# Kernel tuning notes

Hardware: AMD Instinct MI355X
Metric: run time of the kernel (lower is better)

## Reference

```python
"""Hybrid bidirectional encoder layer stack (DEPTH layers, post-LN with DeepNorm residual scaling).

Per layer l:
  1. parallel head groups on the residual stream x (B,S,D): ONE combined input projection whose
     columns are partitioned into [GQA attention group | bidirectional mLSTM group];
     group outputs are concatenated and sent through ONE output projection;
     x = LN1(alpha*x + mix(x))
  2. 4-head cross-attention from x into the memory tokens mem (B,256,D);
     x = LN2(alpha*x + xattn(x, mem))
  3. PEER product-key retrieval over 128^2 single-neuron experts;
     x = LN3(alpha*x + peer(x))
Inputs: x (B,S,D) float32, mem (B,256,D) float32; per-layer weights stacked on a leading DEPTH axis.
Output: (B,S,D).
"""
import jax, jax.numpy as jnp
from jax import lax
import numpy as np

D_MODEL = 2048
BATCH = 4
SEQ = 4096
DEPTH = 1

GRID_W = 64
MEM_LEN = 256

ATT_HEAD_DIM = 128
ATT_WIDTH = D_MODEL // 2
ATT_HEADS = ATT_WIDTH // ATT_HEAD_DIM
ATT_KV_HEADS = 2
Q_BLOCK = 128
ROPE_THETA = 10000.0

ML_WIDTH = D_MODEL - ATT_WIDTH
ML_HEADS = 4
ML_V_DIM = ML_WIDTH // ML_HEADS
ML_QK_DIM = ML_V_DIM // 2
ML_CHUNK = 64

MIX_WIDTH = ATT_WIDTH + ML_WIDTH
IN_SPLITS = (ATT_WIDTH, ATT_KV_HEADS * ATT_HEAD_DIM, ATT_KV_HEADS * ATT_HEAD_DIM,
             ML_HEADS * ML_QK_DIM, ML_HEADS * ML_QK_DIM, ML_WIDTH, ML_WIDTH,
             2 * ML_HEADS, 2 * ML_HEADS)
IN_TOTAL = sum(IN_SPLITS)

XA_HEADS = 4
XA_HEAD_DIM = D_MODEL // XA_HEADS

PEER_HEADS = 8
PEER_NKEYS = 128
PEER_EXPERTS = PEER_NKEYS * PEER_NKEYS
PEER_TOPK = 16
PEER_QDIM = 256
PEER_BLOCK = 128

ALPHA = (2.0 * DEPTH) ** 0.25
BETA = (8.0 * DEPTH) ** -0.25

LN_EPS = 1e-5
RMS_EPS = 1e-6


def _layer_norm(x, g, b):
    xf = x.astype(jnp.float32)
    xc = xf - jnp.mean(xf, -1, keepdims=True)
    var = jnp.mean(xc * xc, -1, keepdims=True)
    y = xc * lax.rsqrt(var + LN_EPS) * g.astype(jnp.float32) + b.astype(jnp.float32)
    return y.astype(x.dtype)


def _rms_norm(x, g):
    xf = x.astype(jnp.float32)
    return xf * lax.rsqrt(jnp.mean(xf * xf, -1, keepdims=True) + RMS_EPS) * g.astype(jnp.float32)


def _axial_rope_tables(seq_len):
    rows = seq_len // GRID_W
    row = jnp.repeat(jnp.arange(rows, dtype=jnp.float32), GRID_W)
    col = jnp.tile(jnp.arange(GRID_W, dtype=jnp.float32), rows)
    n_freq = ATT_HEAD_DIM // 4
    inv_freq = ROPE_THETA ** (-jnp.arange(n_freq, dtype=jnp.float32) / n_freq)
    ang_r = row[:, None] * inv_freq
    ang_c = col[:, None] * inv_freq
    return (jnp.cos(ang_r), jnp.sin(ang_r), jnp.cos(ang_c), jnp.sin(ang_c))


def _rotate(z, cos, sin):
    z1, z2 = jnp.split(z, 2, axis=-1)
    c = cos[:, None, :]
    s = sin[:, None, :]
    return jnp.concatenate([z1 * c - z2 * s, z1 * s + z2 * c], axis=-1)


def _apply_axial_rope(z, tables):
    cos_r, sin_r, cos_c, sin_c = tables
    z_row, z_col = jnp.split(z, 2, axis=-1)
    return jnp.concatenate([_rotate(z_row, cos_r, sin_r), _rotate(z_col, cos_c, sin_c)], axis=-1)


def _blocked_gqa(q, k, v):
    B, S, H, Dh = q.shape
    G = H // ATT_KV_HEADS
    nb = S // Q_BLOCK
    qb = jnp.transpose(q.reshape(B, nb, Q_BLOCK, ATT_KV_HEADS, G, Dh), (1, 0, 2, 3, 4, 5))
    scale = Dh ** -0.5

    def block(q_blk):
        s = jnp.einsum('bqhgd,bkhd->bhgqk', q_blk, k, preferred_element_type=jnp.float32) * scale
        p = jax.nn.softmax(s, axis=-1)
        return jnp.einsum('bhgqk,bkhd->bqhgd', p.astype(v.dtype), v)

    o = lax.map(block, qb)
    return jnp.transpose(o, (1, 0, 2, 3, 4, 5)).reshape(B, S, H * Dh)


def _mlstm_chunkwise(q, k, v, log_f, log_i):
    '''One-direction stabilised mLSTM in chunkwise-parallel form.
    q, k (B,H,S,dk) (k pre-scaled by dk^-0.5); v (B,H,S,dv); log_f = logsigmoid(f~), log_i = i~ (B,H,S).
    C_t = f_t C_{t-1} + i_t k_t v_t^T, n_t = f_t n_{t-1} + i_t k_t,
    h~_t = C_t^T q_t / max(|n_t . q_t|, 1), carried with a running-max stabiliser m.
    Returns h~ (B,H,S,dv) float32.'''
    B, H, S, dk = q.shape
    dv = v.shape[-1]
    L = ML_CHUNK
    nc = S // L

    def to_chunks(a):
        return jnp.moveaxis(a.reshape((B, H, nc, L) + a.shape[3:]), 2, 0)

    within = jnp.tril(jnp.ones((L, L), dtype=bool))

    def step(carry, inp):
        C, n, m = carry
        qc, kc, vc, fc, ic = inp
        b = jnp.cumsum(fc, axis=-1)
        log_d = b[..., :, None] - b[..., None, :] + ic[..., None, :]
        log_d = jnp.where(within, log_d, -jnp.inf)
        log_inter = b + m[..., None]
        m_row = jnp.maximum(log_inter, jnp.max(log_d, axis=-1))
        d = jnp.exp(log_d - m_row[..., None])
        w_inter = jnp.exp(log_inter - m_row)
        qk = jnp.einsum('bhld,bhsd->bhls', qc, kc) * d
        num = jnp.einsum('bhls,bhse->bhle', qk, vc) + w_inter[..., None] * jnp.einsum('bhld,bhde->bhle', qc, C)
        den = jnp.sum(qk, axis=-1) + w_inter * jnp.einsum('bhld,bhd->bhl', qc, n)
        h = num / jnp.maximum(jnp.abs(den), jnp.exp(-m_row))[..., None]
        b_last = b[..., -1]
        log_w = b_last[..., None] - b + ic
        m_new = jnp.maximum(b_last + m, jnp.max(log_w, axis=-1))
        w = jnp.exp(log_w - m_new[..., None])
        decay = jnp.exp(b_last + m - m_new)
        C = decay[..., None, None] * C + jnp.einsum('bhs,bhsd,bhse->bhde', w, kc, vc)
        n = decay[..., None] * n + jnp.einsum('bhs,bhsd->bhd', w, kc)
        return (C, n, m_new), h

    init = (jnp.zeros((B, H, dk, dv), jnp.float32), jnp.zeros((B, H, dk), jnp.float32),
            jnp.zeros((B, H), jnp.float32))
    _, h = lax.scan(step, init, (to_chunks(q), to_chunks(k), to_chunks(v), to_chunks(log_f), to_chunks(log_i)))
    return jnp.moveaxis(h, 0, 2).reshape(B, H, S, dv)


def _flip_seq(z):
    return jnp.flip(z, axis=2)


def _ml_heads(z, dim):
    B, S, _ = z.shape
    return jnp.transpose(z.reshape(B, S, ML_HEADS, dim).astype(jnp.float32), (0, 2, 1, 3))


def _hybrid_mixer(x, w_in, b_igate, b_fgate, att_q_norm, att_k_norm, ml_norm, w_out):
    B, S, _ = x.shape
    h = x @ w_in
    cuts = np.cumsum(IN_SPLITS)[:-1].tolist()
    aq, ak, av, mq, mk, mv, mo, gi, gf = jnp.split(h, cuts, axis=-1)

    tables = _axial_rope_tables(S)
    aq = _apply_axial_rope(_rms_norm(aq.reshape(B, S, ATT_HEADS, ATT_HEAD_DIM), att_q_norm), tables).astype(x.dtype)
    ak = _apply_axial_rope(_rms_norm(ak.reshape(B, S, ATT_KV_HEADS, ATT_HEAD_DIM), att_k_norm), tables).astype(x.dtype)
    av = av.reshape(B, S, ATT_KV_HEADS, ATT_HEAD_DIM)
    att = _blocked_gqa(aq, ak, av)

    mq = _ml_heads(mq, ML_QK_DIM)
    mk = _ml_heads(mk, ML_QK_DIM) * (ML_QK_DIM ** -0.5)
    mv = _ml_heads(mv, ML_V_DIM)
    log_i = jnp.transpose((gi.reshape(B, S, 2, ML_HEADS) + b_igate).astype(jnp.float32), (2, 0, 3, 1))
    log_f = jnp.transpose(jax.nn.log_sigmoid((gf.reshape(B, S, 2, ML_HEADS) + b_fgate).astype(jnp.float32)), (2, 0, 3, 1))
    h_fwd = _mlstm_chunkwise(mq, mk, mv, log_f[0], log_i[0])
    h_bwd = _flip_seq(_mlstm_chunkwise(_flip_seq(mq), _flip_seq(mk), _flip_seq(mv),
                                       _flip_seq(log_f[1]), _flip_seq(log_i[1])))
    hm = jnp.transpose(h_fwd + h_bwd, (0, 2, 1, 3))
    hm = _rms_norm(hm, ml_norm.reshape(ML_HEADS, ML_V_DIM)).reshape(B, S, ML_WIDTH)
    ml = (hm * jax.nn.sigmoid(mo.astype(jnp.float32))).astype(x.dtype)

    return jnp.concatenate([att, ml], axis=-1) @ w_out


def _memory_cross_attention(x, mem, wq, wk, wv, wo):
    B, S, D = x.shape
    M = mem.shape[1]
    q = (x @ wq).reshape(B, S, XA_HEADS, XA_HEAD_DIM)
    k = (mem @ wk).reshape(B, M, XA_HEADS, XA_HEAD_DIM)
    v = (mem @ wv).reshape(B, M, XA_HEADS, XA_HEAD_DIM)
    s = jnp.einsum('bqhd,bkhd->bhqk', q, k, preferred_element_type=jnp.float32) * (XA_HEAD_DIM ** -0.5)
    p = jax.nn.softmax(s, axis=-1)
    o = jnp.einsum('bhqk,bkhd->bqhd', p.astype(v.dtype), v).reshape(B, S, D)
    return o @ wo


def _peer(x, wq, subkeys, u, v):
    B, S, D = x.shape
    T = B * S
    xt = x.reshape(T, D)
    q = (xt @ wq).reshape(T, PEER_HEADS, 2, PEER_QDIM // 2)
    s = jnp.einsum('thcd,hckd->thck', q, subkeys).astype(jnp.float32)
    top_s, top_i = lax.top_k(s, PEER_TOPK)
    cand_s = top_s[:, :, 0, :, None] + top_s[:, :, 1, None, :]
    cand_e = top_i[:, :, 0, :, None] * PEER_NKEYS + top_i[:, :, 1, None, :]
    best_s, best_pos = lax.top_k(cand_s.reshape(T, PEER_HEADS, PEER_TOPK * PEER_TOPK), PEER_TOPK)
    experts = jnp.take_along_axis(cand_e.reshape(T, PEER_HEADS, PEER_TOPK * PEER_TOPK), best_pos, axis=-1)
    gates = jax.nn.softmax(best_s, axis=-1)
    E = PEER_HEADS * PEER_TOPK
    nb = T // PEER_BLOCK
    experts = experts.reshape(nb, PEER_BLOCK, E)
    gates = gates.reshape(nb, PEER_BLOCK, E).astype(x.dtype)

    def block(args):
        xb, eb, gb = args
        a = jax.nn.gelu(jnp.einsum('ted,td->te', u[eb], xb), approximate=False) * gb
        return jnp.einsum('te,ted->td', a, v[eb])

    out = lax.map(block, (xt.reshape(nb, PEER_BLOCK, D), experts, gates))
    return out.reshape(B, S, D)


def setup_inputs(seed: int = 0) -> dict:
    key = jax.random.key(seed)
    ks = jax.random.split(key, 23)
    f32 = jnp.float32
    D = D_MODEL

    def nrm(k, shape, scale):
        return jax.random.normal(k, shape, f32) * scale

    def gain(k, shape):
        return 1.0 + 0.02 * jax.random.normal(k, shape, f32)

    def bias(k, shape):
        return 0.02 * jax.random.normal(k, shape, f32)

    col_scale = jnp.asarray(np.concatenate(
        [np.full((n,), BETA if i in (2, 5) else 1.0, dtype=np.float32) for i, n in enumerate(IN_SPLITS)]))
    return {
        'x': nrm(ks[0], (BATCH, SEQ, D), 1.0),
        'mem': nrm(ks[1], (BATCH, MEM_LEN, D), 1.0),
        'w_in': nrm(ks[2], (DEPTH, D, IN_TOTAL), D ** -0.5) * col_scale,
        'b_igate': -1.0 + 0.1 * jax.random.normal(ks[3], (DEPTH, 2, ML_HEADS), f32),
        'b_fgate': jnp.linspace(3.0, 6.0, ML_HEADS, dtype=f32) + 0.1 * jax.random.normal(ks[4], (DEPTH, 2, ML_HEADS), f32),
        'att_q_norm': gain(ks[5], (DEPTH, ATT_HEAD_DIM)),
        'att_k_norm': gain(ks[6], (DEPTH, ATT_HEAD_DIM)),
        'ml_norm': gain(ks[7], (DEPTH, ML_WIDTH)),
        'w_out': nrm(ks[8], (DEPTH, MIX_WIDTH, D), MIX_WIDTH ** -0.5) * BETA,
        'ln1_g': gain(ks[9], (DEPTH, D)),
        'ln1_b': bias(ks[10], (DEPTH, D)),
        'xa_wq': nrm(ks[11], (DEPTH, D, D), D ** -0.5),
        'xa_wk': nrm(ks[12], (DEPTH, D, D), D ** -0.5),
        'xa_wv': nrm(ks[13], (DEPTH, D, D), D ** -0.5) * BETA,
        'xa_wo': nrm(ks[14], (DEPTH, D, D), D ** -0.5) * BETA,
        'ln2_g': gain(ks[15], (DEPTH, D)),
        'ln2_b': bias(ks[16], (DEPTH, D)),
        'peer_wq': nrm(ks[17], (DEPTH, D, PEER_HEADS * PEER_QDIM), D ** -0.5),
        'peer_subkeys': nrm(ks[18], (DEPTH, PEER_HEADS, 2, PEER_NKEYS, PEER_QDIM // 2), (PEER_QDIM // 2) ** -0.5),
        'peer_u': nrm(ks[19], (DEPTH, PEER_EXPERTS, D), D ** -0.5),
        'peer_v': nrm(ks[20], (DEPTH, PEER_EXPERTS, D), (PEER_HEADS * PEER_TOPK) ** -0.5) * BETA,
        'ln3_g': gain(ks[21], (DEPTH, D)),
        'ln3_b': bias(ks[22], (DEPTH, D)),
    }


def reference(x, mem, w_in, b_igate, b_fgate, att_q_norm, att_k_norm, ml_norm, w_out,
              ln1_g, ln1_b, xa_wq, xa_wk, xa_wv, xa_wo, ln2_g, ln2_b,
              peer_wq, peer_subkeys, peer_u, peer_v, ln3_g, ln3_b):
    for l in range(DEPTH):
        y = _hybrid_mixer(x, w_in[l], b_igate[l], b_fgate[l], att_q_norm[l], att_k_norm[l], ml_norm[l], w_out[l])
        x = _layer_norm(ALPHA * x + y, ln1_g[l], ln1_b[l])
        y = _memory_cross_attention(x, mem, xa_wq[l], xa_wk[l], xa_wv[l], xa_wo[l])
        x = _layer_norm(ALPHA * x + y, ln2_g[l], ln2_b[l])
        y = _peer(x, peer_wq[l], peer_subkeys[l], peer_u[l], peer_v[l])
        x = _layer_norm(ALPHA * x + y, ln3_g[l], ln3_b[l])
    return x
```

## Files before the change

### kernel.hip

```cpp
#include <hip/hip_runtime.h>
#include <hip/hip_bf16.h>
#include <hip/hip_cooperative_groups.h>
#include <cstdio>
#include <cstdint>
namespace cg = cooperative_groups;

#define GAS __attribute__((address_space(1)))
#define LAS __attribute__((address_space(3)))
typedef unsigned short bf16_t;
typedef short bf16x8 __attribute__((ext_vector_type(8)));
typedef short s16x4 __attribute__((ext_vector_type(4)));
typedef float f32x4 __attribute__((ext_vector_type(4)));
typedef float f32x2 __attribute__((ext_vector_type(2)));
typedef float f32x16 __attribute__((ext_vector_type(16)));
typedef unsigned u32x4 __attribute__((ext_vector_type(4)));
typedef unsigned u32x2 __attribute__((ext_vector_type(2)));

constexpr int NB = 4, SEQ = 4096, DM = 2048, NT = NB * SEQ;
constexpr int MEML = 256, NMEM = NB * MEML;
constexpr int IN_TOTAL = 4624, HP = 4608, NPAD = 4864;
constexpr int C_AQ = 0, C_AK = 1024, C_AV = 1280, C_MQ = 1536, C_MK = 2048, C_MV = 2560, C_MO = 3584, C_G = 4608;
constexpr int NEXP = 16384;
constexpr float ALPHA = 1.189207115002721f;
constexpr float LN_EPS = 1e-5f, RMS_EPS = 1e-6f;
constexpr int NWAVES = 8, NTHREADS = 512;

constexpr size_t MiB = 1u << 20;
constexpr size_t WS_CTL = 0, CTL_ZERO_BYTES = 65536;
constexpr size_t WS_WIN = 2 * MiB;
constexpr size_t WS_WOUT = 22 * MiB, WS_XWQ = 30 * MiB, WS_XWK = 38 * MiB, WS_XWV = 46 * MiB, WS_XWO = 54 * MiB, WS_PWQ = 62 * MiB;
constexpr size_t WS_SK = 70 * MiB;
constexpr size_t WS_MEMB = 71 * MiB;
constexpr size_t WS_K2 = 75 * MiB;
constexpr size_t WS_V2T = 79 * MiB;
constexpr size_t WS_GATES = 83 * MiB;
constexpr size_t WS_EXP = 84 * MiB, WS_PG = 92 * MiB;
constexpr size_t WS_XN = 100 * MiB;
constexpr size_t WS_H = 164 * MiB;
constexpr size_t WS_ZB = WS_H, WS_Q2 = WS_H + 64 * MiB, WS_O2 = WS_H + 64 * MiB, WS_PQ = WS_H + 64 * MiB;
constexpr size_t WS_ST1 = 330 * MiB, WS_ST2 = 336 * MiB;
constexpr size_t WS_CS = 32768;
constexpr size_t WS_CSP = 342 * MiB;
constexpr size_t WS_UB = 308 * MiB, WS_VB = 372 * MiB;
constexpr size_t WS_USC = 1 * MiB, WS_VSC = 1 * MiB + 65536;
constexpr size_t WS_WQN = 400 * MiB;
constexpr size_t WS_MT = 408 * MiB;
constexpr size_t WS_VWT = 424 * MiB;
constexpr size_t WS_CS2 = 1 * MiB + 262144;
constexpr size_t WS_END = 448 * MiB;
constexpr int CW_BAR = 4096;

constexpr int RING_BYTES = 131072;
constexpr int LDSCTL_OFF = 143360;
constexpr int LDS_BYTES = 155648;

#define LDS_WAIT() asm volatile("s_waitcnt lgkmcnt(0)" ::: "memory")
#define VM_WAIT() asm volatile("s_waitcnt vmcnt(0)" ::: "memory")
#define SBAR() __builtin_amdgcn_sched_barrier(0)
__device__ __forceinline__ unsigned f2bf(float f) { unsigned u = __builtin_bit_cast(unsigned, f); return (u + 0x7fffu + ((u >> 16) & 1u)) >> 16; }
__device__ __forceinline__ float bf2f(unsigned short h) { return __builtin_bit_cast(float, (unsigned)h << 16); }
__device__ __forceinline__ float bflo(unsigned w) { return __builtin_bit_cast(float, w << 16); }
__device__ __forceinline__ float bfhi(unsigned w) { return __builtin_bit_cast(float, w & 0xffff0000u); }
typedef __bf16 bf16x2_t __attribute__((ext_vector_type(2)));
__device__ __forceinline__ unsigned cvt_pk_bf16(float lo, float hi) { const f32x2 v = {lo, hi}; return __builtin_bit_cast(unsigned, __builtin_convertvector(v, bf16x2_t)); }
__device__ __forceinline__ unsigned pk2(float lo, float hi) { return cvt_pk_bf16(lo, hi); }
__device__ __forceinline__ float wave_sum(float v) {
#pragma unroll
    for (int o = 1; o < 64; o <<= 1) v += __shfl_xor(v, o);
    return v;
}
__device__ __forceinline__ float wave_max(float v) {
#pragma unroll
    for (int o = 1; o < 64; o <<= 1) v = fmaxf(v, __shfl_xor(v, o));
    return v;
}
__device__ __forceinline__ int crow(int r, int hi) { return (r & 3) + 8 * (r >> 2) + 4 * hi; }

#define XB_TMO      128
#define XB_XCNT(j)  (256  + 64 * (j))
#define XB_XSUB(j)  (1280 + 64 * (j))
#define XB_XGEN(j)  (2304 + 64 * (j))
#define XB_TOP      3328
#define XB_TOPGEN   3392
#define XCD_BAR_WORDS 3456
#define XB_SPIN_CAP (1u << 20)
__device__ __forceinline__ unsigned xb_ld(unsigned* p)              { return __hip_atomic_load((GAS unsigned*)p, __ATOMIC_RELAXED, __HIP_MEMORY_SCOPE_AGENT); }
__device__ __forceinline__ unsigned xb_add(unsigned* p, unsigned v) { return __hip_atomic_fetch_add((GAS unsigned*)p, v, __ATOMIC_RELAXED, __HIP_MEMORY_SCOPE_AGENT); }
__device__ __forceinline__ unsigned xb_xcc_id() { return (unsigned)__builtin_amdgcn_s_getreg((3 << 11) | 20) & 0xFu; }
#define XB_SPIN(cond, bar) do { unsigned _sp = 0; while (cond) { __builtin_amdgcn_s_sleep(1); \
    if ((++_sp & 255u) == 0u) { if (xb_ld(&(bar)[XB_TMO])) break; if (_sp > XB_SPIN_CAP) { (void)xb_add(&(bar)[XB_TMO], 1u); break; } } } } while (0)
struct XcdBarrier { unsigned* bar; unsigned x; volatile LAS unsigned* st; };
__device__ __forceinline__ XcdBarrier xcd_barrier_post(unsigned* bar, volatile LAS unsigned* st, bool leader) {
    XcdBarrier b; b.bar = bar; b.x = xb_xcc_id(); b.st = st;
    if (leader) (void)xb_add(&bar[XB_XCNT(b.x)], 1u);
    return b;
}
__device__ __forceinline__ void xcd_barrier_complete(unsigned* bar, unsigned x, unsigned& nloc, unsigned& nx) {
    const unsigned G = gridDim.x * gridDim.y * gridDim.z;
    unsigned sum, cnt, mine, sp = 0u;
    for (;;) {
        sum = 0u; cnt = 0u; mine = 0u;
#pragma unroll
        for (unsigned j = 0; j < 16; ++j) { const unsigned c = xb_ld(&bar[XB_XCNT(j)]); sum += c; cnt += (c > 0u) ? 1u : 0u; mine = (j == x) ? c : mine; }
        if (sum == G) break;
        __builtin_amdgcn_s_sleep(1);
        if ((++sp & 255u) == 0u) { if (xb_ld(&bar[XB_TMO])) break; if (sp > XB_SPIN_CAP) { (void)xb_add(&bar[XB_TMO], 1u); break; } }
    }
    nloc = mine > 0u ? mine : 1u; nx = cnt > 0u ? cnt : 1u;
}
__device__ __forceinline__ void xcd_barrier(const XcdBarrier& b, bool leader) {
    asm volatile("s_waitcnt vmcnt(0)" ::: "memory");
    __syncthreads();
    if (leader) {
        unsigned* bar = b.bar;
        __builtin_amdgcn_s_waitcnt(0);
        unsigned nloc = b.st[0], nx = b.st[1];
        if (nloc == 0u) { xcd_barrier_complete(bar, b.x, nloc, nx); b.st[0] = nloc; b.st[1] = nx; }
        const unsigned old = xb_add(&bar[XB_XSUB(b.x)], 1u);
        const unsigned gen = old / nloc;
        if (old + 1u == (gen + 1u) * nloc) {
            __builtin_amdgcn_fence(__ATOMIC_RELEASE, "agent");
            asm volatile("s_waitcnt vmcnt(0)" ::: "memory");
            const unsigned og = xb_add(&bar[XB_TOP], 1u);
            const unsigned tg = og / nx;
            if (og + 1u == (tg + 1u) * nx) xb_add(&bar[XB_TOPGEN], 1u);
            else XB_SPIN(xb_ld(&bar[XB_TOPGEN]) == tg, bar);
            __builtin_amdgcn_fence(__ATOMIC_ACQUIRE, "agent");
            xb_add(&bar[XB_XGEN(b.x)], 1u);
            asm volatile("s_waitcnt vmcnt(0)" ::: "memory");
        } else {
            XB_SPIN(xb_ld(&bar[XB_XGEN(b.x)]) == gen, bar);
            __builtin_amdgcn_fence(__ATOMIC_ACQUIRE, "agent");
            asm volatile("s_waitcnt vmcnt(0)" ::: "memory");
        }
    }
    __syncthreads();
}

__device__ __forceinline__ void ctr_barrier(unsigned* cnt, unsigned target, bool leader) {
    asm volatile("s_waitcnt vmcnt(0)" ::: "memory");
    __syncthreads();
    if (leader) {
        __builtin_amdgcn_fence(__ATOMIC_RELEASE, "agent");
        asm volatile("s_waitcnt vmcnt(0)" ::: "memory");
        (void)xb_add(cnt, 1u);
        unsigned sp = 0u;
        while (xb_ld(cnt) < target) { __builtin_amdgcn_s_sleep(2); if (++sp > (1u << 24)) break; }
        __builtin_amdgcn_fence(__ATOMIC_ACQUIRE, "agent");
        asm volatile("s_waitcnt vmcnt(0)" ::: "memory");
    }
    __syncthreads();
}

namespace pg8 {
constexpr int BM = 256, BK = 64, HALF = 128, HTB = HALF * BK * 2, STAGE_BYTES = 8 * HTB, NXCD = 8, WGM = 8;
__host__ __device__ __forceinline__ int lds_byte(int r, int c) { const int st = (r >> 4) * 2 + (c >> 5), rr = r & 15, cc = c & 31, ob = rr * 64 + cc * 2; return st * 1024 + (ob ^ (((ob >> 9) & 1) << 5)); }
__host__ __device__ __forceinline__ void stage_rc(int b, int& R, int& C) { const int st = b / 1024, sb = b % 1024, swz = sb ^ (((sb >> 9) & 1) << 5); R = (st >> 1) * 16 + swz / 64; C = (st & 1) * 32 + (swz % 64) / 2; }
__host__ __device__ __forceinline__ int perm32(int rho) { const int n = rho >> 4, i = rho & 15; return 8 * (i >> 2) + 4 * n + (i & 3); }

struct Unit { int pm, pn; const char* a; const char* b; };
struct Gemm { int lda, ldb, K; };

struct PlainOrder {
    const bf16_t* A; const bf16_t* Bt; int lda, ldb; int nM, nN, nwg, G, c, c0;
    __device__ void init(const bf16_t* A_, const bf16_t* Bt_, int lda_, int ldb_, int M, int N, int G_, int c_, int c0_ = 0) { A = A_; Bt = Bt_; lda = lda_; ldb = ldb_; nM = M / BM; nN = N / BM; nwg = nM * nN; G = G_; c = c_; c0 = c0_; }
    __device__ bool next(int i, Unit& u) const {
        const int cc = c - c0; if (cc < 0) return false;
        const long L = (long)i * G + cc; if (L >= nwg) return false;
        int wgid = (int)L; { const int q = nwg / NXCD, r = nwg % NXCD, xcd = wgid % NXCD, off = wgid / NXCD; wgid = (xcd < r ? xcd * (q + 1) : r * (q + 1) + (xcd - r) * q) + off; }
        const int nig = WGM * nN, gid = wgid / nig, fm = gid * WGM, gsz = (nM - fm) < WGM ? (nM - fm) : WGM;
        u.pm = fm + ((wgid % nig) % gsz); u.pn = (wgid % nig) / gsz;
        u.a = (const char*)(A + (size_t)u.pm * BM * lda); u.b = (const char*)(Bt + (size_t)u.pn * BM * ldb); return true;
    }
};

template <class Epi, class Sched>
__device__ __forceinline__ void gemm_phase(LAS unsigned char* lds, const int tid, const int wid, const Gemm g, const Sched& S, const Epi& E) {
    const int lane = tid & 63, wr = wid >> 2, wc = wid & 3, fr = lane & 15, fq = lane >> 4;
    const int K = g.K, nt = K / BK;
    unsigned voffA[2], voffB[2];
#pragma unroll
    for (int i = 0; i < 2; ++i) { int R, C; stage_rc(tid * 16 + i * 8192, R, C); const int Rb = Epi::PERM ? ((R & ~31) + perm32(R & 31)) : R;
        voffA[i] = (unsigned)(R * g.lda + C) * 2u; voffB[i] = (unsigned)(Rb * g.ldb + C) * 2u; }
    const size_t kstep = (size_t)(BK * 2);
    const size_t hsA = (size_t)HALF * g.lda * 2, hsB = (size_t)HALF * g.ldb * 2;
    const unsigned ldsw = (unsigned)wid * 1024u;
    const int aoff = lds_byte(wr * 64 + fr, fq * 8), boff = lds_byte(wc * 32 + fr, fq * 8);
#define PG8_SA(b, h) (((b) * 2 + (h)) * HTB)
#define PG8_SB(b, h) ((4 + (b) * 2 + (h)) * HTB)
#define PG8_STAGE(bufoff, gbase, voff) do { _Pragma("unroll") for (int _i = 0; _i < 2; ++_i) \
        __builtin_amdgcn_global_load_lds((const unsigned*)((const char*)(gbase) + (voff)[_i]), (LAS unsigned*)(lds + (bufoff) + ldsw + _i * 8192), 16, 0, 0); } while (0)
#define PG8_LDA(dst, b, h) do { _Pragma("unroll") for (int m = 0; m < 4; ++m) _Pragma("unroll") for (int k = 0; k < 2; ++k) dst[m][k] = *(const LAS bf16x8*)(lds + PG8_SA(b, h) + aoff + m * 2048 + k * 1024); } while (0)
#define PG8_LDB(dst, b, h) do { _Pragma("unroll") for (int n = 0; n < 2; ++n) _Pragma("unroll") for (int k = 0; k < 2; ++k) dst[n][k] = *(const LAS bf16x8*)(lds + PG8_SB(b, h) + boff + n * 2048 + k * 1024); } while (0)
#define PG8_MMA(ai, bj, At, Bt) do { __builtin_amdgcn_s_setprio(1); _Pragma("unroll") for (int m = 0; m < 4; ++m) _Pragma("unroll") for (int n = 0; n < 2; ++n) _Pragma("unroll") for (int k = 0; k < 2; ++k) \
        acc[ai][bj][m][n] = __builtin_amdgcn_mfma_f32_16x16x32_bf16(Bt[n][k], At[m][k], acc[ai][bj][m][n], 0, 0, 0); __builtin_amdgcn_s_setprio(0); } while (0)
#define PG8_WAIT_V(n) asm volatile("s_waitcnt vmcnt(" #n ")" ::: "memory")
#define PG8_WAIT_L(n) asm volatile("s_waitcnt lgkmcnt(" #n ")" ::: "memory")
#define PG8_BAR __builtin_amdgcn_s_barrier()
#define PG8_SCHED __builtin_amdgcn_sched_barrier(0)
    Unit cur, nxt; int ui = 0;
    if (!S.next(0, cur)) return;
    f32x4 acc[2][2][4][2];
#pragma unroll
    for (int a = 0; a < 2; ++a)
#pragma unroll
        for (int b = 0; b < 2; ++b)
#pragma unroll
            for (int m = 0; m < 4; ++m)
#pragma unroll
                for (int n = 0; n < 2; ++n) acc[a][b][m][n] = (f32x4){0.f, 0.f, 0.f, 0.f};
    bf16x8 At[4][2], B0[2][2], B1[2][2];
    const char* cA = cur.a; const char* cB = cur.b;
    PG8_STAGE(PG8_SB(0, 0), cB, voffB); PG8_STAGE(PG8_SB(0, 1), cB + hsB, voffB); PG8_STAGE(PG8_SA(0, 0), cA, voffA); PG8_STAGE(PG8_SA(0, 1), cA + hsA, voffA);
    if (wr == 1) PG8_BAR;
    PG8_WAIT_V(2); PG8_BAR;
    PG8_STAGE(PG8_SB(1, 0), cB + kstep, voffB); PG8_STAGE(PG8_SA(1, 0), cA + kstep, voffA); PG8_STAGE(PG8_SB(1, 1), cB + hsB + kstep, voffB);
    PG8_WAIT_V(6); PG8_BAR;
    for (;;) {
        const bool has_next = S.next(ui + 1, nxt);
        const char* nA = has_next ? nxt.a : cA; const char* nB = has_next ? nxt.b : cB;
        for (int t = 0; t < nt; t += 2) {
            const bool last = (t == nt - 2);
            const char* a1 = cA + (size_t)(t + 1) * kstep;
            const char* a2 = last ? nA : cA + (size_t)(t + 2) * kstep; const char* b2 = last ? nB : cB + (size_t)(t + 2) * kstep;
            const char* a3 = a2 + kstep; const char* b3 = b2 + kstep;
            PG8_LDB(B0, 0, 0); PG8_LDB(B1, 0, 1); PG8_SCHED; PG8_LDA(At, 0, 0); PG8_STAGE(PG8_SA(1, 1), a1 + hsA, voffA);
            PG8_WAIT_V(8); PG8_WAIT_L(0); PG8_BAR; PG8_MMA(0, 0, At, B0); PG8_MMA(0, 1, At, B1); PG8_BAR; PG8_SCHED;
            PG8_LDA(At, 0, 1); PG8_STAGE(PG8_SB(0, 0), b2, voffB); PG8_STAGE(PG8_SB(0, 1), b2 + hsB, voffB); PG8_STAGE(PG8_SA(0, 0), a2, voffA);
            PG8_WAIT_V(8); PG8_WAIT_L(0); PG8_BAR; PG8_MMA(1, 0, At, B0); PG8_MMA(1, 1, At, B1); PG8_BAR; PG8_SCHED;
            PG8_LDB(B0, 1, 0); PG8_LDB(B1, 1, 1); PG8_SCHED; PG8_LDA(At, 1, 0); PG8_STAGE(PG8_SA(0, 1), a2 + hsA, voffA);
            PG8_WAIT_V(8); PG8_WAIT_L(0); PG8_BAR; PG8_MMA(0, 0, At, B0); PG8_MMA(0, 1, At, B1); PG8_BAR; PG8_SCHED;
            PG8_LDA(At, 1, 1); PG8_STAGE(PG8_SB(1, 0), b3, voffB); PG8_STAGE(PG8_SB(1, 1), b3 + hsB, voffB); PG8_STAGE(PG8_SA(1, 0), a3, voffA);
            PG8_WAIT_V(8); PG8_WAIT_L(0); PG8_BAR; PG8_MMA(1, 0, At, B0); PG8_MMA(1, 1, At, B1); PG8_BAR; PG8_SCHED;
        }
        if (wr == 0) PG8_BAR;
        E(acc, cur, wr, wc, fr, fq);
        if (!has_next) break;
#pragma unroll
        for (int a = 0; a < 2; ++a)
#pragma unroll
            for (int b = 0; b < 2; ++b)
#pragma unroll
                for (int m = 0; m < 4; ++m)
#pragma unroll
                    for (int n = 0; n < 2; ++n) acc[a][b][m][n] = (f32x4){0.f, 0.f, 0.f, 0.f};
        cur = nxt; cA = nA; cB = nB; ++ui;
        if (wr == 1) PG8_BAR;
    }
    PG8_WAIT_V(0);
    PG8_BAR;
#undef PG8_SA
#undef PG8_SB
#undef PG8_STAGE
#undef PG8_LDA
#undef PG8_LDB
#undef PG8_MMA
#undef PG8_WAIT_V
#undef PG8_WAIT_L
#undef PG8_BAR
#undef PG8_SCHED
}

struct EpiBf16 {
    static constexpr bool PERM = true;
    bf16_t* O; int ldc; float scale;
    __device__ __forceinline__ void operator()(const f32x4 (&acc)[2][2][4][2], const Unit& u, int wr, int wc, int fr, int fq) const {
        const int row0 = u.pm * BM + wr * 64 + fr, col0 = u.pn * BM + wc * 32 + 8 * fq;
#pragma unroll
        for (int ai = 0; ai < 2; ++ai)
#pragma unroll
            for (int m = 0; m < 4; ++m) { bf16_t* rowp = O + (size_t)(row0 + ai * HALF + m * 16) * ldc + col0;
#pragma unroll
                for (int bj = 0; bj < 2; ++bj) { const f32x4 v0 = acc[ai][bj][m][0] * scale, v1 = acc[ai][bj][m][1] * scale;
                    u32x4 w; w.x = cvt_pk_bf16(v0[0], v0[1]); w.y = cvt_pk_bf16(v0[2], v0[3]); w.z = cvt_pk_bf16(v1[0], v1[1]); w.w = cvt_pk_bf16(v1[2], v1[3]);
                    *(u32x4*)(rowp + bj * HALF) = w; } }
    }
};
struct EpiH {
    static constexpr bool PERM = true;
    bf16_t* H; float* gates;
    __device__ __forceinline__ void operator()(const f32x4 (&acc)[2][2][4][2], const Unit& u, int wr, int wc, int fr, int fq) const {
        const int row0 = u.pm * BM + wr * 64 + fr;
        if (u.pn < 18) {
            const int col0 = u.pn * BM + wc * 32 + 8 * fq;
#pragma unroll
            for (int ai = 0; ai < 2; ++ai)
#pragma unroll
                for (int m = 0; m < 4; ++m) { bf16_t* rowp = H + (size_t)(row0 + ai * HALF + m * 16) * HP + col0;
#pragma unroll
                    for (int bj = 0; bj < 2; ++bj) { const f32x4 v0 = acc[ai][bj][m][0], v1 = acc[ai][bj][m][1];
                        u32x4 w; w.x = cvt_pk_bf16(v0[0], v0[1]); w.y = cvt_pk_bf16(v0[2], v0[3]); w.z = cvt_pk_bf16(v1[0], v1[1]); w.w = cvt_pk_bf16(v1[2], v1[3]);
                        *(u32x4*)(rowp + bj * HALF) = w; } }
        } else if (wc == 0 && fq < 2) {
#pragma unroll
            for (int ai = 0; ai < 2; ++ai)
#pragma unroll
                for (int m = 0; m < 4; ++m) { float* rowp = gates + (size_t)(row0 + ai * HALF + m * 16) * 16 + 8 * fq;
                    *(f32x4*)(rowp) = acc[ai][0][m][0]; *(f32x4*)(rowp + 4) = acc[ai][0][m][1]; }
        }
    }
};
__device__ __forceinline__ void ln_build_table(const f32x2* __restrict__ ST, int pm, int tid, LAS f32x2* tab) {
    const int rl = tid >> 1, hf = tid & 1; const f32x2* p = ST + (size_t)(pm * BM + rl) * 32 + 16 * hf; float s = 0.f, q = 0.f;
#pragma unroll
    for (int j = 0; j < 16; ++j) { const f32x2 v = p[j]; s += v[0]; q += v[1]; }
    s += __shfl_xor(s, 1); q += __shfl_xor(q, 1);
    const float mean = s * (1.0f / DM); const float var = fmaxf(q * (1.0f / DM) - mean * mean, 0.f);
    if (hf == 0) tab[rl] = (f32x2){mean, 1.0f / sqrtf(var + LN_EPS)};
}
template <class Sched> __device__ __forceinline__ int ln_build_tables(const f32x2* __restrict__ ST, const Sched& S, int tid, LAS f32x2* tab) {
    Unit u; int pm0 = -1;
    if (S.next(0, u)) { pm0 = u.pm; ln_build_table(ST, u.pm, tid, tab); if (S.next(1, u)) ln_build_table(ST, u.pm, tid, tab + 256); }
    LDS_WAIT(); __syncthreads();
    return pm0;
}
template <int MODE> struct EpiResStats {
    static constexpr bool PERM = true;
    const float* base; bf16_t* zb; f32x2* stn; LAS const f32x2* tab; int pm0; const float* gain; const float* bias; float alpha;
    __device__ __forceinline__ void operator()(const f32x4 (&acc)[2][2][4][2], const Unit& u, int wr, int wc, int fr, int fq) const {
        const int row0 = u.pm * BM + wr * 64 + fr, col0 = u.pn * BM + wc * 32 + 8 * fq;
        f32x4 gg[2][2], bb[2][2];
        if (MODE == 1) {
#pragma unroll
            for (int bj = 0; bj < 2; ++bj)
#pragma unroll
                for (int n = 0; n < 2; ++n) { gg[bj][n] = *(const f32x4*)(gain + col0 + bj * HALF + 4 * n); bb[bj][n] = *(const f32x4*)(bias + col0 + bj * HALF + 4 * n); } }
        u32x4 zin[3][2]; f32x4 xin[3][2][2];
#define ERS_LOAD(IT, SLOT) do { const int ai_ = (IT) >> 2, m_ = (IT) & 3; const size_t off_ = (size_t)(row0 + ai_ * HALF + m_ * 16) * DM + col0; \
            _Pragma("unroll") for (int bj = 0; bj < 2; ++bj) { if (MODE == 1) zin[SLOT][bj] = *(const u32x4*)(zb + off_ + bj * HALF); \
                else { xin[SLOT][bj][0] = *(const f32x4*)(base + off_ + bj * HALF); xin[SLOT][bj][1] = *(const f32x4*)(base + off_ + bj * HALF + 4); } } } while (0)
        ERS_LOAD(0, 0); ERS_LOAD(1, 1);
#pragma unroll
        for (int it = 0; it < 8; ++it) { const int ai = it >> 2, m = it & 3, sl = it % 3;
            if (it + 2 < 8) ERS_LOAD(it + 2, (it + 2) % 3);
            const int row = row0 + ai * HALF + m * 16; const size_t off = (size_t)row * DM + col0;
            f32x2 st = {0.f, 1.f}; if (MODE == 1) st = tab[(u.pm == pm0 ? 0 : 256) + ai * HALF + wr * 64 + m * 16 + fr];
            float s = 0.f, q = 0.f;
#pragma unroll
            for (int bj = 0; bj < 2; ++bj) { f32x4 o[2];
                if (MODE == 1) { const u32x4 zo = zin[sl][bj];
                    const f32x4 z0 = {bflo(zo[0]), bfhi(zo[0]), bflo(zo[1]), bfhi(zo[1])}, z1 = {bflo(zo[2]), bfhi(zo[2]), bflo(zo[3]), bfhi(zo[3])};
                    o[0] = ((z0 - st[0]) * st[1] * gg[bj][0] + bb[bj][0]) * alpha + acc[ai][bj][m][0]; o[1] = ((z1 - st[0]) * st[1] * gg[bj][1] + bb[bj][1]) * alpha + acc[ai][bj][m][1];
                } else {
                    o[0] = xin[sl][bj][0] * alpha + acc[ai][bj][m][0]; o[1] = xin[sl][bj][1] * alpha + acc[ai][bj][m][1]; }
#pragma unroll
                for (int n = 0; n < 2; ++n) { s += (o[n][0] + o[n][1]) + (o[n][2] + o[n][3]); q += (o[n][0] * o[n][0] + o[n][1] * o[n][1]) + (o[n][2] * o[n][2] + o[n][3] * o[n][3]); }
                u32x4 w; w.x = cvt_pk_bf16(o[0][0], o[0][1]); w.y = cvt_pk_bf16(o[0][2], o[0][3]); w.z = cvt_pk_bf16(o[1][0], o[1][1]); w.w = cvt_pk_bf16(o[1][2], o[1][3]);
                *(u32x4*)(zb + off + bj * HALF) = w; }
            s += __shfl_xor(s, 16); s += __shfl_xor(s, 32); q += __shfl_xor(q, 16); q += __shfl_xor(q, 32);
            if (fq == 0) stn[(size_t)row * 32 + 4 * u.pn + wc] = (f32x2){s, q}; }
#undef ERS_LOAD
    }
};
struct EpiLnFold {
    static constexpr bool PERM = true;
    bf16_t* O; int ldc; LAS const f32x2* tab; int pm0; const float* colsum; const float* bw;
    __device__ __forceinline__ void operator()(const f32x4 (&acc)[2][2][4][2], const Unit& u, int wr, int wc, int fr, int fq) const {
        const int row0 = u.pm * BM + wr * 64 + fr, col0 = u.pn * BM + wc * 32 + 8 * fq;
        f32x4 cs[2][2], bb[2][2];
#pragma unroll
        for (int bj = 0; bj < 2; ++bj)
#pragma unroll
            for (int n = 0; n < 2; ++n) { cs[bj][n] = *(const f32x4*)(colsum + col0 + bj * HALF + 4 * n); bb[bj][n] = *(const f32x4*)(bw + col0 + bj * HALF + 4 * n); }
#pragma unroll
        for (int ai = 0; ai < 2; ++ai)
#pragma unroll
            for (int m = 0; m < 4; ++m) { const int row = row0 + ai * HALF + m * 16; bf16_t* rowp = O + (size_t)row * ldc + col0; const f32x2 s = tab[(u.pm == pm0 ? 0 : 256) + ai * HALF + wr * 64 + m * 16 + fr];
#pragma unroll
                for (int bj = 0; bj < 2; ++bj) { const f32x4 v0 = (acc[ai][bj][m][0] - cs[bj][0] * s[0]) * s[1] + bb[bj][0], v1 = (acc[ai][bj][m][1] - cs[bj][1] * s[0]) * s[1] + bb[bj][1];
                    u32x4 w; w.x = cvt_pk_bf16(v0[0], v0[1]); w.y = cvt_pk_bf16(v0[2], v0[3]); w.z = cvt_pk_bf16(v1[0], v1[1]); w.w = cvt_pk_bf16(v1[2], v1[3]);
                    *(u32x4*)(rowp + bj * HALF) = w; } }
    }
};
struct EpiSoftmaxP {
    static constexpr bool PERM = true;
    bf16_t* P; int ldc; float scale; LAS float* tmax; LAS float* tsum;
    __device__ __forceinline__ void operator()(f32x4 (&acc)[2][2][4][2], const Unit& u, int wr, int wc, int fr, int fq) const {
        int fro = fr; asm volatile("" : "+v"(fro));
        const int row0 = u.pm * BM + wr * 64 + fro, col0 = u.pn * BM + wc * 32 + 8 * fq;
        float mx[2][4];
#pragma unroll
        for (int ai = 0; ai < 2; ++ai)
#pragma unroll
            for (int m = 0; m < 4; ++m) { float v = -__builtin_inff();
#pragma unroll
                for (int bj = 0; bj < 2; ++bj)
#pragma unroll
                    for (int n = 0; n < 2; ++n) { const f32x4 x = acc[ai][bj][m][n]; v = fmaxf(v, fmaxf(fmaxf(x[0], x[1]), fmaxf(x[2], x[3]))); }
                v = fmaxf(v, __shfl_xor(v, 16)); v = fmaxf(v, __shfl_xor(v, 32)); mx[ai][m] = v;
                if (fq == 0) tmax[(ai * HALF + wr * 64 + m * 16 + fro) * 4 + wc] = v; }
        LDS_WAIT(); __builtin_amdgcn_s_barrier(); asm volatile("" ::: "memory");
#pragma unroll
        for (int ai = 0; ai < 2; ++ai)
#pragma unroll
            for (int m = 0; m < 4; ++m) { const f32x4 pm4 = *(const LAS f32x4*)(tmax + (ai * HALF + wr * 64 + m * 16 + fro) * 4);
                const float rm = fmaxf(fmaxf(pm4[0], pm4[1]), fmaxf(pm4[2], pm4[3])) * scale; float s = 0.f;
#pragma unroll
                for (int bj = 0; bj < 2; ++bj)
#pragma unroll
                    for (int n = 0; n < 2; ++n) { f32x4 x = acc[ai][bj][m][n];
#pragma unroll
                        for (int j = 0; j < 4; ++j) { x[j] = __expf(x[j] * scale - rm); s += x[j]; }
                        acc[ai][bj][m][n] = x; }
                s += __shfl_xor(s, 16); s += __shfl_xor(s, 32);
                if (fq == 0) tsum[(ai * HALF + wr * 64 + m * 16 + fro) * 4 + wc] = s; }
        LDS_WAIT(); __builtin_amdgcn_s_barrier(); asm volatile("" ::: "memory");
#pragma unroll
        for (int ai = 0; ai < 2; ++ai)
#pragma unroll
            for (int m = 0; m < 4; ++m) { const f32x4 ps4 = *(const LAS f32x4*)(tsum + (ai * HALF + wr * 64 + m * 16 + fro) * 4);
                const float inv = 1.0f / ((ps4[0] + ps4[1]) + (ps4[2] + ps4[3])); bf16_t* rowp = P + (size_t)(row0 + ai * HALF + m * 16) * ldc + col0;
#pragma unroll
                for (int bj = 0; bj < 2; ++bj) { const f32x4 v0 = acc[ai][bj][m][0] * inv, v1 = acc[ai][bj][m][1] * inv;
                    u32x4 w; w.x = cvt_pk_bf16(v0[0], v0[1]); w.y = cvt_pk_bf16(v0[2], v0[3]); w.z = cvt_pk_bf16(v1[0], v1[1]); w.w = cvt_pk_bf16(v1[2], v1[3]);
                    *(u32x4*)(rowp + bj * HALF) = w; } }
    }
};
struct EpiLnSoftmaxP {
    static constexpr bool PERM = true;
    EpiSoftmaxP sm; LAS const f32x2* tab; const float* cs; const float* bw;
    __device__ __forceinline__ void operator()(f32x4 (&acc)[2][2][4][2], const Unit& u, int wr, int wc, int fr, int fq) const {
        int fro = fr; asm volatile("" : "+v"(fro));
        const int col0 = u.pn * BM + wc * 32 + 8 * fq;
#pragma unroll
        for (int bj = 0; bj < 2; ++bj)
#pragma unroll
            for (int n = 0; n < 2; ++n) { const f32x4 c4 = *(const f32x4*)(cs + col0 + bj * HALF + 4 * n), b4 = *(const f32x4*)(bw + col0 + bj * HALF + 4 * n);
#pragma unroll
                for (int ai = 0; ai < 2; ++ai)
#pragma unroll
                    for (int m = 0; m < 4; ++m) { const f32x2 st = tab[ai * HALF + wr * 64 + m * 16 + fro]; acc[ai][bj][m][n] = (acc[ai][bj][m][n] - c4 * st[0]) * st[1] + b4; } }
        sm(acc, u, wr, wc, fr, fq);
    }
};
struct BatchOrder : PlainOrder {
    size_t bstride;
    __device__ bool next(int i, Unit& u) const { if (!PlainOrder::next(i, u)) return false; u.b += (size_t)(u.pm >> 4) * bstride; return true; }
};
struct EpiF32 {
    static constexpr bool PERM = false;
    float* C; int ldc; float scale;
    __device__ __forceinline__ void operator()(const f32x4 (&acc)[2][2][4][2], const Unit& u, int wr, int wc, int fr, int fq) const {
        const int row0 = u.pm * BM + wr * 64 + fr, col0 = u.pn * BM + wc * 32 + 4 * fq;
#pragma unroll
        for (int ai = 0; ai < 2; ++ai)
#pragma unroll
            for (int m = 0; m < 4; ++m) { float* rowp = C + (size_t)(row0 + ai * HALF + m * 16) * ldc + col0;
#pragma unroll
                for (int bj = 0; bj < 2; ++bj)
#pragma unroll
                    for (int n = 0; n < 2; ++n) *(f32x4*)(rowp + bj * HALF + n * 16) = acc[ai][bj][m][n] * scale; }
    }
};
}

struct Ctx { LAS unsigned char* lds; int tid, lane, wave, vcu, G, gw, NGW, bx; };

__device__ __forceinline__ void p0_transpose_item(const float* W, int K, int N, bf16_t* WT, LAS float* scr, int item, int nblk, int lane,
                                                  const float* gvec = nullptr, const float* bvec = nullptr, float* colsum = nullptr, float* bw = nullptr, bf16_t* WN = nullptr) {
    const int kb = item / nblk, nb = item % nblk, k0 = 64 * kb, n0 = 32 * nb;
    const int nn = n0 + (lane & 31);
    float pcs = 0.f, pbw = 0.f; float wv[32];
#pragma unroll
    for (int i = 0; i < 32; ++i) { const int kk = 2 * i + (lane >> 5); wv[i] = (nn < N) ? W[(size_t)(k0 + kk) * N + nn] : 0.f; }
#pragma unroll
    for (int i = 0; i < 32; ++i) { const int kk = 2 * i + (lane >> 5); float w = wv[i];
        if (gvec) { pbw += w * bvec[k0 + kk]; w *= gvec[k0 + kk]; pcs += w; }
        scr[kk * 33 + (lane & 31)] = w; }
    if (gvec) { pcs += __shfl_xor(pcs, 32); pbw += __shfl_xor(pbw, 32); if (lane < 32) { colsum[(size_t)kb * 2048 + nn] = pcs; bw[(size_t)kb * 2048 + nn] = pbw; } }
    LDS_WAIT(); asm volatile("" ::: "memory");
    if (WN) {
        const LAS float* rp = scr + lane * 33;
#pragma unroll
        for (int q = 0; q < 4; ++q) { u32x4 o; o.x = pk2(rp[8 * q], rp[8 * q + 1]); o.y = pk2(rp[8 * q + 2], rp[8 * q + 3]); o.z = pk2(rp[8 * q + 4], rp[8 * q + 5]); o.w = pk2(rp[8 * q + 6], rp[8 * q + 7]);
            *(u32x4*)(WN + (size_t)(k0 + lane) * N + n0 + 8 * q) = o; }
        LDS_WAIT(); asm volatile("" ::: "memory");
        return; }
    const int c = lane & 7;
#pragma unroll
    for (int j = 0; j < 4; ++j) { const int n = (lane >> 3) + 8 * j; const LAS float* s = scr + (8 * c) * 33 + n;
        u32x4 o; o.x = pk2(s[0 * 33], s[1 * 33]); o.y = pk2(s[2 * 33], s[3 * 33]); o.z = pk2(s[4 * 33], s[5 * 33]); o.w = pk2(s[6 * 33], s[7 * 33]);
        *(u32x4*)(WT + (size_t)(n0 + n) * K + k0 + 8 * c) = o; }
    LDS_WAIT(); asm volatile("" ::: "memory");
}
__device__ __forceinline__ void p0_convert(const Ctx& C, const float* __restrict__ src, bf16_t* __restrict__ dst, long n8) {
    const long gt = (long)C.vcu * NTHREADS + C.tid, NGT = (long)C.G * NTHREADS;
    long i = gt;
    for (; i + 3 * NGT < n8; i += 4 * NGT) {
        f32x4 a[4], b[4];
#pragma unroll
        for (int u = 0; u < 4; ++u) { a[u] = *(const f32x4*)(src + (i + u * NGT) * 8); b[u] = *(const f32x4*)(src + (i + u * NGT) * 8 + 4); }
#pragma unroll
        for (int u = 0; u < 4; ++u) { u32x4 o; o.x = pk2(a[u][0], a[u][1]); o.y = pk2(a[u][2], a[u][3]); o.z = pk2(b[u][0], b[u][1]); o.w = pk2(b[u][2], b[u][3]); *(u32x4*)(dst + (i + u * NGT) * 8) = o; }
    }
    for (; i < n8; i += NGT) {
        const f32x4 a = *(const f32x4*)(src + i * 8), b = *(const f32x4*)(src + i * 8 + 4);
        u32x4 o; o.x = pk2(a[0], a[1]); o.y = pk2(a[2], a[3]); o.z = pk2(b[0], b[1]); o.w = pk2(b[2], b[3]);
        *(u32x4*)(dst + i * 8) = o;
    }
}

__device__ __forceinline__ void p0_convert_rowscale(const Ctx& C, const float* __restrict__ src, bf16_t* __restrict__ dst, const float* __restrict__ g, long n8) {
    const long gt = (long)C.vcu * NTHREADS + C.tid, NGT = (long)C.G * NTHREADS;
    for (long i = gt; i < n8; i += NGT) { const float sc = g[i >> 8];
        const f32x4 a = *(const f32x4*)(src + i * 8) * sc, b = *(const f32x4*)(src + i * 8 + 4) * sc;
        u32x4 o; o.x = pk2(a[0], a[1]); o.y = pk2(a[2], a[3]); o.z = pk2(b[0], b[1]); o.w = pk2(b[2], b[3]);
        *(u32x4*)(dst + i * 8) = o; }
}
__device__ __forceinline__ void pass_knormrope(const Ctx& C, bf16_t* H, const float* __restrict__ kn) {
    const int l = C.lane, p = l & 31, isc = l >> 5;
    const int d1 = isc * 64 + p, d2 = d1 + 32;
    const float invf = exp2f(-(float)p * (13.287712379549449f / 32.0f));
    const float gk1 = kn[d1], gk2 = kn[d2];
    for (int row = C.gw; row < NT; row += C.NGW) {
        const int t = row & (SEQ - 1); const float pos = (float)(isc ? (t & 63) : (t >> 6));
        const float ang = pos * invf; const float rev = ang * 0.15915494309189535f; const float fr = rev - floorf(rev);
        const float sn = __builtin_amdgcn_sinf(fr), cs = __builtin_amdgcn_cosf(fr);
        bf16_t* hr = H + (size_t)row * HP + C_AK;
        float z1[2], z2[2], ss[2];
#pragma unroll
        for (int hd = 0; hd < 2; ++hd) { z1[hd] = bf2f(hr[hd * 128 + d1]); z2[hd] = bf2f(hr[hd * 128 + d2]); ss[hd] = z1[hd] * z1[hd] + z2[hd] * z2[hd]; }
#pragma unroll
        for (int o = 1; o < 64; o <<= 1) { ss[0] += __shfl_xor(ss[0], o); ss[1] += __shfl_xor(ss[1], o); }
#pragma unroll
        for (int hd = 0; hd < 2; ++hd) { const float rstd = 1.0f / sqrtf(ss[hd] * (1.0f / 128.0f) + RMS_EPS);
            const float a = z1[hd] * rstd * gk1, b = z2[hd] * rstd * gk2;
            hr[hd * 128 + d1] = (bf16_t)f2bf(a * cs - b * sn); hr[hd * 128 + d2] = (bf16_t)f2bf(a * sn + b * cs); }
    }
}

__device__ __forceinline__ void pass_mlpost(const Ctx& C, const bf16_t* __restrict__ HF, const bf16_t* __restrict__ HBk, const bf16_t* __restrict__ H, const float* __restrict__ mlnorm, bf16_t* __restrict__ CC) {
    for (int row = C.gw; row < NT; row += C.NGW) {
        f32x4 v[4]; u32x2 mo[4]; float ss[4];
#pragma unroll
        for (int hh = 0; hh < 4; ++hh) { const int col = hh * 256 + C.lane * 4;
            { const u32x2 a = *(const u32x2*)(HF + (size_t)row * 1024 + col), b = *(const u32x2*)(HBk + (size_t)row * 1024 + col);
              v[hh] = (f32x4){bflo(a.x) + bflo(b.x), bfhi(a.x) + bfhi(b.x), bflo(a.y) + bflo(b.y), bfhi(a.y) + bfhi(b.y)}; }
            mo[hh] = *(const u32x2*)(H + (size_t)row * HP + C_MO + col);
            ss[hh] = v[hh][0] * v[hh][0] + v[hh][1] * v[hh][1] + v[hh][2] * v[hh][2] + v[hh][3] * v[hh][3]; }
#pragma unroll
        for (int o = 1; o < 64; o <<= 1) {
#pragma unroll
            for (int hh = 0; hh < 4; ++hh) ss[hh] += __shfl_xor(ss[hh], o); }
#pragma unroll
        for (int hh = 0; hh < 4; ++hh) { const int col = hh * 256 + C.lane * 4;
            const float rstd = 1.0f / sqrtf(ss[hh] * (1.0f / 256.0f) + RMS_EPS);
            const f32x4 g = *(const f32x4*)(mlnorm + col);
            const float m0 = bflo(mo[hh].x), m1 = bfhi(mo[hh].x), m2 = bflo(mo[hh].y), m3 = bfhi(mo[hh].y);
            const float o0 = v[hh][0] * rstd * g[0] / (1.0f + __expf(-m0)), o1 = v[hh][1] * rstd * g[1] / (1.0f + __expf(-m1));
            const float o2 = v[hh][2] * rstd * g[2] / (1.0f + __expf(-m2)), o3 = v[hh][3] * rstd * g[3] / (1.0f + __expf(-m3));
            u32x2 o; o.x = pk2(o0, o1); o.y = pk2(o2, o3);
            *(u32x2*)(CC + (size_t)row * DM + 1024 + col) = o; }
    }
}

__device__ __forceinline__ void pass_softmax(const Ctx& C, const float* __restrict__ SC, bf16_t* __restrict__ P) {
    for (int row = C.gw; row < NT; row += C.NGW) {
        const f32x4* sr = (const f32x4*)(SC + (size_t)row * 1024) + C.lane;
        u32x2* pr = (u32x2*)(P + (size_t)row * 1024) + C.lane;
        f32x4 v[4]; float mx[4], sm[4];
#pragma unroll
        for (int h = 0; h < 4; ++h) { v[h] = sr[64 * h]; mx[h] = fmaxf(fmaxf(v[h][0], v[h][1]), fmaxf(v[h][2], v[h][3])); }
#pragma unroll
        for (int o = 1; o < 64; o <<= 1) {
#pragma unroll
            for (int h = 0; h < 4; ++h) mx[h] = fmaxf(mx[h], __shfl_xor(mx[h], o)); }
#pragma unroll
        for (int h = 0; h < 4; ++h) { v[h][0] = __expf(v[h][0] - mx[h]); v[h][1] = __expf(v[h][1] - mx[h]); v[h][2] = __expf(v[h][2] - mx[h]); v[h][3] = __expf(v[h][3] - mx[h]); sm[h] = (v[h][0] + v[h][1]) + (v[h][2] + v[h][3]); }
#pragma unroll
        for (int o = 1; o < 64; o <<= 1) {
#pragma unroll
            for (int h = 0; h < 4; ++h) sm[h] += __shfl_xor(sm[h], o); }
#pragma unroll
        for (int h = 0; h < 4; ++h) { const float inv = 1.0f / sm[h]; u32x2 o; o.x = pk2(v[h][0] * inv, v[h][1] * inv); o.y = pk2(v[h][2] * inv, v[h][3] * inv); pr[64 * h] = o; }
    }
}

namespace attn {
constexpr int D = 128, NW = 8, QBLK = 32, KVBLK = 64;
constexpr float SCALE = 0.088388347648318440f;
constexpr float THR = 8.f;
constexpr int LDQ = HP, LDK = HP, LDO = DM;
constexpr size_t SHM_V = KVBLK * D * 2, SHM_K = KVBLK * D * 2, SHM_ATTN = 2 * SHM_V + 2 * SHM_K + NW * 64 * 4;
#define KSWZ(row, colB) ((row) * 256 + ((colB) ^ (((row) & 7) << 4)))
__device__ __forceinline__ unsigned cvtpk(float lo, float hi) { unsigned r; asm volatile("v_cvt_pk_bf16_f32 %0, %1, %2" : "=v"(r) : "v"(lo), "v"(hi)); return r; }
__device__ __forceinline__ void partialSM(f32x16& p0, f32x16& p1, float& m_reg, float& mn, float& alpha) {
  constexpr float C = SCALE * 1.4426950408889634f;
  float pmax = p0[0]; for (int r = 1; r < 16; ++r) pmax = fmaxf(pmax, p0[r]); for (int r = 0; r < 16; ++r) pmax = fmaxf(pmax, p1[r]);
  { auto rr = __builtin_amdgcn_permlane32_swap(__float_as_uint(pmax), __float_as_uint(pmax), false, false);
    pmax = fmaxf(__uint_as_float(rr[0]), __uint_as_float(rr[1])); }
  if (__builtin_expect(__all(pmax - m_reg <= THR / SCALE), 1)) { mn = m_reg; alpha = 1.f; }
  else { mn = fmaxf(m_reg, pmax); alpha = __builtin_amdgcn_exp2f((m_reg - mn) * C); m_reg = mn; }
  float mnC = -mn * C;
  for (int r = 0; r < 16; ++r) p0[r] = fmaf(p0[r], C, mnC); for (int r = 0; r < 16; ++r) p1[r] = fmaf(p1[r], C, mnC);
  for (int r = 0; r < 16; ++r) p0[r] = __builtin_amdgcn_exp2f(p0[r]);
}
__device__ __forceinline__ void finishSM(f32x16& p0, f32x16& p1, float alpha, float& l_reg, bf16x8& pa0, bf16x8& pa1, bf16x8& pa2, bf16x8& pa3) {
  for (int r = 0; r < 16; ++r) p1[r] = __builtin_amdgcn_exp2f(p1[r]);
  float ps = 0; for (int r = 0; r < 16; ++r) ps += p0[r]; for (int r = 0; r < 16; ++r) ps += p1[r];
  { auto rr = __builtin_amdgcn_permlane32_swap(__float_as_uint(ps), __float_as_uint(ps), false, false);
    ps = __uint_as_float(rr[0]) + __uint_as_float(rr[1]); }
  l_reg = l_reg * alpha + ps;
#define PK4(P, BASE, OUT) do { unsigned a0 = cvtpk(P[BASE + 0], P[BASE + 1]), a1 = cvtpk(P[BASE + 2], P[BASE + 3]);   \
    unsigned b0 = cvtpk(P[BASE + 4], P[BASE + 5]), b1 = cvtpk(P[BASE + 6], P[BASE + 7]);                              \
    auto r0 = __builtin_amdgcn_permlane32_swap(a0, b0, false, false); auto r1 = __builtin_amdgcn_permlane32_swap(a1, b1, false, false); \
    u32x4 w = {r0[0], r1[0], r0[1], r1[1]}; OUT = *reinterpret_cast<bf16x8*>(&w); } while (0)
  PK4(p0, 0, pa0); PK4(p0, 8, pa1); PK4(p1, 0, pa2); PK4(p1, 8, pa3);
#undef PK4
}
__device__ __forceinline__ void qkt(f32x16& p0, f32x16& p1, const bf16_t* Ks, const bf16x8* qr, int r32, int hi) {
  p0 = f32x16{}; p1 = f32x16{};
  for (int d0 = 0; d0 < 8; ++d0) { int cb = (d0 * 16 + hi * 8) * 2;
    bf16x8 b0 = *reinterpret_cast<const bf16x8*>((const char*)Ks + KSWZ(r32, cb));
    bf16x8 b1 = *reinterpret_cast<const bf16x8*>((const char*)Ks + KSWZ(32 + r32, cb));
    p0 = __builtin_amdgcn_mfma_f32_32x32x16_bf16(b0, qr[d0], p0, 0, 0, 0);
    p1 = __builtin_amdgcn_mfma_f32_32x32x16_bf16(b1, qr[d0], p1, 0, 0, 0); }
}
__device__ __forceinline__ int v_st(int k, int c) { const int kk = (k & ~0xC) | ((k & 4) << 1) | ((k & 8) >> 1); return ((kk >> 3) * 4 + (c >> 5)) * 512 + ((kk & 7) * 32 + (c & 31)) * 2; }
__device__ __forceinline__ int v_rd_base(int lane) { return ((lane & 3) << 3) | (((lane >> 2) & 3) << 6) | (((lane >> 4) & 1) << 5) | (((lane >> 5) & 1) << 8); }
constexpr int v_rd_off(int d0, int ks, int half) { return d0 * 512 + ks * 4096 + half * 2048; }
template <int OFF> __device__ __forceinline__ s16x4 tr_read(int vb) {
  s16x4 r; asm volatile("ds_read_b64_tr_b16 %0, %1 offset:%2" : "=&v"(r) : "v"(vb), "i"(OFF) : "memory"); return r;
}
template <int D0> __device__ __forceinline__ void pv_one(f32x16& od, int vb, bf16x8 pa0, bf16x8 pa1, bf16x8 pa2, bf16x8 pa3) {
  const s16x4 l0 = tr_read<v_rd_off(D0, 0, 0)>(vb), h0 = tr_read<v_rd_off(D0, 0, 1)>(vb), l1 = tr_read<v_rd_off(D0, 1, 0)>(vb), h1 = tr_read<v_rd_off(D0, 1, 1)>(vb);
  const s16x4 l2 = tr_read<v_rd_off(D0, 2, 0)>(vb), h2 = tr_read<v_rd_off(D0, 2, 1)>(vb), l3 = tr_read<v_rd_off(D0, 3, 0)>(vb), h3 = tr_read<v_rd_off(D0, 3, 1)>(vb);
  asm volatile("s_waitcnt lgkmcnt(0)" ::: "memory"); SBAR();
#define PK(L, H) (bf16x8){L[0], L[1], L[2], L[3], H[0], H[1], H[2], H[3]}
  od = __builtin_amdgcn_mfma_f32_32x32x16_bf16(pa0, PK(l0, h0), od, 0, 0, 0);
  od = __builtin_amdgcn_mfma_f32_32x32x16_bf16(pa1, PK(l1, h1), od, 0, 0, 0);
  od = __builtin_amdgcn_mfma_f32_32x32x16_bf16(pa2, PK(l2, h2), od, 0, 0, 0);
  od = __builtin_amdgcn_mfma_f32_32x32x16_bf16(pa3, PK(l3, h3), od, 0, 0, 0);
#undef PK
}
__device__ __forceinline__ void pv_d0(f32x16* o, int vb, bf16x8 pa0, bf16x8 pa1, bf16x8 pa2, bf16x8 pa3) {
  pv_one<0>(o[0], vb, pa0, pa1, pa2, pa3); pv_one<1>(o[1], vb, pa0, pa1, pa2, pa3); pv_one<2>(o[2], vb, pa0, pa1, pa2, pa3); pv_one<3>(o[3], vb, pa0, pa1, pa2, pa3);
}
__device__ __forceinline__ void q_norm_rope_frag(const bf16_t* __restrict__ Qw, const float* __restrict__ qgain, int hi, int tq, bf16x8 (&qr)[8]) {
    int hio = hi; asm volatile("" : "+v"(hio));
    float ss = 0.f;
#pragma unroll
    for (int d0 = 0; d0 < 8; ++d0) { qr[d0] = *reinterpret_cast<const bf16x8*>(Qw + d0 * 16);
#pragma unroll
      for (int j = 0; j < 8; ++j) { const float v = bf2f((unsigned short)qr[d0][j]); ss += v * v; } }
    { auto rr = __builtin_amdgcn_permlane32_swap(__float_as_uint(ss), __float_as_uint(ss), false, false); ss = __uint_as_float(rr[0]) + __uint_as_float(rr[1]); }
    const float rstd = 1.0f / sqrtf(ss * (1.0f / 128.0f) + RMS_EPS);
#pragma unroll
    for (int hf = 0; hf < 2; ++hf) {
      const float pos = (float)(hf ? (tq & 63) : (tq >> 6));
#pragma unroll
      for (int dq = 0; dq < 2; ++dq) { const int da = 4 * hf + dq, db = da + 2;
        const f32x4 ga0 = *(const f32x4*)(qgain + 16 * da + 8 * hio), ga1 = *(const f32x4*)(qgain + 16 * da + 8 * hio + 4), gb0 = *(const f32x4*)(qgain + 16 * db + 8 * hio), gb1 = *(const f32x4*)(qgain + 16 * db + 8 * hio + 4);
        float za[8], zb[8];
#pragma unroll
        for (int j = 0; j < 8; ++j) { const float ga = j < 4 ? ga0[j & 3] : ga1[j & 3], gb = j < 4 ? gb0[j & 3] : gb1[j & 3];
          const float z1 = bf2f((unsigned short)qr[da][j]) * rstd * ga, z2 = bf2f((unsigned short)qr[db][j]) * rstd * gb;
          const int p = 16 * dq + 8 * hio + j; const float invf = exp2f(-(float)p * (13.287712379549449f / 32.0f));
          const float rev = pos * invf * 0.15915494309189535f, fr = rev - floorf(rev); const float sn = __builtin_amdgcn_sinf(fr), cs = __builtin_amdgcn_cosf(fr);
          za[j] = z1 * cs - z2 * sn; zb[j] = z1 * sn + z2 * cs; }
        { u32x4 w = {cvt_pk_bf16(za[0], za[1]), cvt_pk_bf16(za[2], za[3]), cvt_pk_bf16(za[4], za[5]), cvt_pk_bf16(za[6], za[7])}; qr[da] = *reinterpret_cast<bf16x8*>(&w); }
        { u32x4 w = {cvt_pk_bf16(zb[0], zb[1]), cvt_pk_bf16(zb[2], zb[3]), cvt_pk_bf16(zb[4], zb[5]), cvt_pk_bf16(zb[6], zb[7])}; qr[db] = *reinterpret_cast<bf16x8*>(&w); }
        SBAR(); } }
}
__device__ __forceinline__ void attn_dense_body(const bf16_t* __restrict__ Qb, const bf16_t* __restrict__ Kh, const bf16_t* __restrict__ Vh, bf16_t* __restrict__ Ob, int seq, char* lds, int tid, int wid, const float* __restrict__ qgain, int t0) {
  const int lane = tid & 63, r32 = lane & 31, hi = lane >> 5;
  bf16_t* V_lds = (bf16_t*)lds; bf16_t* K_lds = (bf16_t*)(lds + 2 * SHM_V);
  float* ws = (float*)(lds + 2 * SHM_V + 2 * SHM_K) + wid * 64; float* li_l = ws; float* al_l = ws + 32;
  bf16x8 qr[8];
  const bf16_t* Qw = Qb + (long)(wid * QBLK + r32) * LDQ + hi * 8;
  q_norm_rope_frag(Qw, qgain, hi, t0 + wid * QBLK + r32, qr);
  float m_reg = -1e30f, l_reg = 0; f32x16 o[4] = {};
  const int sr = tid >> 4, sc = (tid & 15) * 8, vst0 = v_st(sr, sc), vst1 = v_st(32 + sr, sc);
  const int vb0 = (int)(uintptr_t)V_lds + v_rd_base(lane);
  struct { bf16x8 vs0, vs1, ks0, ks1; } sr_[2];
#define SLOAD(i, k0) do { sr_[i].vs0 = *reinterpret_cast<const bf16x8*>(&Vh[(long)((k0) + sr) * LDK + sc]); sr_[i].vs1 = *reinterpret_cast<const bf16x8*>(&Vh[(long)((k0) + 32 + sr) * LDK + sc]); \
    sr_[i].ks0 = *reinterpret_cast<const bf16x8*>(&Kh[(long)((k0) + sr) * LDK + sc]); sr_[i].ks1 = *reinterpret_cast<const bf16x8*>(&Kh[(long)((k0) + 32 + sr) * LDK + sc]); } while (0)
#define SWRITE(b, i) do { *(bf16x8*)((char*)V_lds + (b) * SHM_V + vst0) = sr_[i].vs0;          \
    *(bf16x8*)((char*)V_lds + (b) * SHM_V + vst1) = sr_[i].vs1; int kc = sc * 2;               \
    *(bf16x8*)((char*)K_lds + (b) * SHM_K + KSWZ(sr, kc)) = sr_[i].ks0;                       \
    *(bf16x8*)((char*)K_lds + (b) * SHM_K + KSWZ(32 + sr, kc)) = sr_[i].ks1; } while (0)
#define SWAIT() asm volatile("s_waitcnt vmcnt(4)" ::: "memory")
#define RESC(a) do { if (__any((a) < 1.f)) { if (hi == 0) al_l[r32] = (a); asm volatile("s_waitcnt lgkmcnt(0)" ::: "memory"); \
    for (int d = 0; d < 4; ++d) for (int r = 0; r < 16; ++r) o[d][r] *= al_l[crow(r, hi)]; } } while (0)
  f32x16 pA0, pA1, pB0, pB1; float mnA, mnB, alA, alB; bf16x8 pa0, pa1, pa2, pa3; const int NTL = seq / KVBLK;
  constexpr int SE = 0, SO = 1;
  SLOAD(SE, 0); asm volatile("s_waitcnt vmcnt(0)" ::: "memory"); SWRITE(0, SE); __syncthreads();
  qkt(pA0, pA1, K_lds, qr, r32, hi); partialSM(pA0, pA1, m_reg, mnA, alA);
  SLOAD(SO, KVBLK); if (2 < NTL) SLOAD(SE, 2 * KVBLK);
  SWAIT(); SWRITE(1, SO); __syncthreads();
  for (int j = 1; j + 1 < NTL; j += 2) {
    SBAR(); qkt(pB0, pB1, (bf16_t*)((char*)K_lds + SHM_K), qr, r32, hi);
    finishSM(pA0, pA1, alA, l_reg, pa0, pa1, pa2, pa3); SBAR();
    SLOAD(SO, (j + 2) * KVBLK); SBAR();
    pv_d0(o, vb0, pa0, pa1, pa2, pa3); partialSM(pB0, pB1, m_reg, mnB, alB);
    __syncthreads(); SWAIT(); SWRITE(0, SE);
    RESC(alB); __syncthreads();
    SBAR(); qkt(pA0, pA1, K_lds, qr, r32, hi);
    finishSM(pB0, pB1, alB, l_reg, pa0, pa1, pa2, pa3); SBAR();
    if (j + 3 < NTL) SLOAD(SE, (j + 3) * KVBLK); SBAR();
    pv_d0(o, vb0 + (int)SHM_V, pa0, pa1, pa2, pa3); partialSM(pA0, pA1, m_reg, mnA, alA);
    __syncthreads(); SWAIT(); SWRITE(1, SO);
    RESC(alA); __syncthreads();
  }
  SBAR(); qkt(pB0, pB1, (bf16_t*)((char*)K_lds + SHM_K), qr, r32, hi);
  finishSM(pA0, pA1, alA, l_reg, pa0, pa1, pa2, pa3); SBAR();
  pv_d0(o, vb0, pa0, pa1, pa2, pa3); partialSM(pB0, pB1, m_reg, mnB, alB);
  __syncthreads(); RESC(alB);
  finishSM(pB0, pB1, alB, l_reg, pa0, pa1, pa2, pa3); SBAR();
  pv_d0(o, vb0 + (int)SHM_V, pa0, pa1, pa2, pa3);
  if (hi == 0) li_l[r32] = l_reg; asm volatile("s_waitcnt lgkmcnt(0)" ::: "memory");
  float rli[16];
#pragma unroll
  for (int r = 0; r < 16; ++r) rli[r] = __builtin_amdgcn_rcpf(li_l[crow(r, hi)]);
  bf16_t* Ow = Ob + (long)(wid * QBLK) * LDO;
#pragma unroll
  for (int r = 0; r < 16; ++r) { int orow = crow(r, hi);
    for (int d0 = 0; d0 < 4; ++d0) Ow[(long)orow * LDO + d0 * 32 + r32] = (bf16_t)f2bf(o[d0][r] * rli[r]); }
#undef SLOAD
#undef SWRITE
#undef SWAIT
#undef RESC
}
#undef KSWZ
}

namespace mlstm {
constexpr int QP = 136, TP = 72, CP = 136, VP = 40;
constexpr int QSB = 64 * QP * 2, VSB = 64 * VP * 2, PSB = 64 * TP * 2, CTB = 32 * CP * 2;
constexpr int O_QS = 0, O_KS = O_QS + 2 * QSB, O_VS = O_KS + 2 * QSB, O_WV = O_VS + 3 * VSB, O_PS = O_WV + 2 * VSB, O_CT = O_PS + 2 * PSB;
constexpr int O_TAB = O_CT + 2 * CTB;
constexpr int O_GB = O_TAB + 4 * 384 * 4, O_NV = O_GB + 4 * 128 * 4, O_DEN = O_NV + 2 * 512, O_END = O_DEN + 2 * 256 * 4;
constexpr int O_HB = LDSCTL_OFF + 1024, HBB = 64 * VP * 2;
static_assert(O_HB + 2 * HBB <= LDS_BYTES && O_END <= LDSCTL_OFF && (O_VS % 16) == 0 && (O_WV % 16) == 0 && (O_PS % 16) == 0 && (O_CT % 16) == 0 && (O_TAB % 16) == 0 && (O_NV % 16) == 0, "mlstm LDS map");
constexpr float KSCALE = 0.08838834764831845f;
constexpr float LOG2E = 1.4426950408889634f, LOG2_KSCALE = -3.5f;

#define MFMA32(a, b, c) __builtin_amdgcn_mfma_f32_32x32x16_bf16(a, b, c, 0, 0, 0)
__device__ __forceinline__ s16x4 trrd(int addr) { s16x4 r; asm volatile("ds_read_b64_tr_b16 %0, %1" : "=v"(r) : "v"(addr) : "memory"); return r; }
#define TR_WAIT() asm volatile("s_waitcnt lgkmcnt(0)" ::: "memory")
#define PK8(L, H) (bf16x8){L[0], L[1], L[2], L[3], H[0], H[1], H[2], H[3]}
__device__ __forceinline__ float psum_halves(float v) { auto rr = __builtin_amdgcn_permlane32_swap(__float_as_uint(v), __float_as_uint(v), false, false); return __uint_as_float(rr[0]) + __uint_as_float(rr[1]); }

__device__ __forceinline__ void item(const Ctx& C, int it, const bf16_t* __restrict__ H, const float* __restrict__ gates, const float* __restrict__ b_ig, const float* __restrict__ b_fg, bf16_t* HF, bf16_t* HBk) {
    LAS unsigned char* lds = C.lds;
    const int tid = C.tid, lane = C.lane, wid = C.wave, r32 = lane & 31, hi = lane >> 5;
    const int seq = it >> 3, sl = it & 7, bb = seq >> 3, hh = (seq >> 1) & 3, dir = seq & 1;
    const size_t rowbase = (size_t)bb * SEQ;
    const bf16_t* qcol = H + C_MQ + hh * 128; const bf16_t* kcol = H + C_MK + hh * 128; const bf16_t* vcol = H + C_MV + hh * 256 + sl * 32;
    bf16_t* Hout = (dir ? HBk : HF) + hh * 256 + sl * 32;
    LAS float* tab = (LAS float*)(lds + O_TAB); LAS float* denp = (LAS float*)(lds + O_DEN);
#define TMAP(c, l) (dir ? (SEQ - 1 - (64 * (c) + (l))) : (64 * (c) + (l)))
    bf16x8 qreg[2], kreg[2], vreg = {};
    const int srow0 = tid & 31, sch = tid >> 5, vrow = tid & 63, vch = tid >> 6;
#define GLD16(dst, ptr) asm volatile("global_load_dwordx4 %0, %1, off" : "=v"(dst) : "v"(ptr) : "memory")
#define GLD4(dst, ptr) asm volatile("global_load_dword %0, %1, off" : "=v"(dst) : "v"(ptr) : "memory")
#define STAGE_LOAD(c) do { _Pragma("unroll") for (int i_ = 0; i_ < 2; ++i_) { const size_t gr_ = (rowbase + TMAP(c, srow0 + 32 * i_)) * HP + sch * 8; \
        GLD16(qreg[i_], qcol + gr_); GLD16(kreg[i_], kcol + gr_); } \
        if (tid < 256) GLD16(vreg, vcol + (rowbase + TMAP(c, vrow)) * HP + vch * 8); } while (0)
#define STAGE_WAIT() asm volatile("s_waitcnt vmcnt(0)" : "+v"(qreg[0]), "+v"(qreg[1]), "+v"(kreg[0]), "+v"(kreg[1]), "+v"(vreg), "+v"(g_i), "+v"(g_f) :: "memory")
#define STAGE_WRITE(c) do { const LAS float* tw_ = tab + ((c) & 3) * 384 + 256; \
        _Pragma("unroll") for (int i_ = 0; i_ < 2; ++i_) { const int l_ = srow0 + 32 * i_; \
            *(LAS bf16x8*)(lds + O_QS + ((c) & 1) * QSB + (l_ * QP + sch * 8) * 2) = qreg[i_]; *(LAS bf16x8*)(lds + O_KS + ((c) & 1) * QSB + (l_ * QP + sch * 8) * 2) = kreg[i_]; } \
        if (tid < 256) { const float w_ = tw_[vrow]; u32x4 wv_; \
            wv_.x = cvt_pk_bf16(bf2f((unsigned short)vreg[0]) * w_, bf2f((unsigned short)vreg[1]) * w_); wv_.y = cvt_pk_bf16(bf2f((unsigned short)vreg[2]) * w_, bf2f((unsigned short)vreg[3]) * w_); \
            wv_.z = cvt_pk_bf16(bf2f((unsigned short)vreg[4]) * w_, bf2f((unsigned short)vreg[5]) * w_); wv_.w = cvt_pk_bf16(bf2f((unsigned short)vreg[6]) * w_, bf2f((unsigned short)vreg[7]) * w_); \
            *(LAS bf16x8*)(lds + O_VS + ((c) % 3) * VSB + (vrow * VP + vch * 8) * 2) = vreg; *(LAS u32x4*)(lds + O_WV + ((c) & 1) * VSB + (vrow * VP + vch * 8) * 2) = wv_; } } while (0)
    float m_run = 0.f, g_i = 0.f, g_f = 0.f;
    const float big = b_ig[dir * 4 + hh], bfg = b_fg[dir * 4 + hh];
#define TLOAD(c) do { const size_t gr_ = (rowbase + TMAP(c, lane)) * 16; GLD4(g_i, gates + gr_ + dir * 4 + hh); GLD4(g_f, gates + gr_ + 8 + dir * 4 + hh); } while (0)
#define DPPMOV(idn, v, ctrl, rm) __builtin_bit_cast(float, __builtin_amdgcn_update_dpp(__builtin_bit_cast(int, (float)(idn)), __builtin_bit_cast(int, v), ctrl, rm, 0xf, false))
#define TCOMP(c) do { const float li_ = gbuf[((c) & 3) * 128 + lane] + big; const float gf_ = gbuf[((c) & 3) * 128 + 64 + lane] + bfg; \
        const float lf_ = fminf(gf_, 0.f) - __logf(1.0f + __expf(-fabsf(gf_))); \
        float b_ = lf_; b_ += DPPMOV(0.f, b_, 0x111, 0xf); b_ += DPPMOV(0.f, b_, 0x112, 0xf); b_ += DPPMOV(0.f, b_, 0x114, 0xf); b_ += DPPMOV(0.f, b_, 0x118, 0xf); \
        b_ += DPPMOV(0.f, b_, 0x142, 0xa); b_ += DPPMOV(0.f, b_, 0x143, 0xc); \
        const float blast_ = __builtin_bit_cast(float, __builtin_amdgcn_readlane(__builtin_bit_cast(int, b_), 63)); const float a_ = li_ - b_; \
        const float ninf_ = -__builtin_inff(); float pm_ = a_; \
        pm_ = fmaxf(pm_, DPPMOV(ninf_, pm_, 0x111, 0xf)); pm_ = fmaxf(pm_, DPPMOV(ninf_, pm_, 0x112, 0xf)); pm_ = fmaxf(pm_, DPPMOV(ninf_, pm_, 0x114, 0xf)); pm_ = fmaxf(pm_, DPPMOV(ninf_, pm_, 0x118, 0xf)); \
        pm_ = fmaxf(pm_, DPPMOV(ninf_, pm_, 0x142, 0xa)); pm_ = fmaxf(pm_, DPPMOV(ninf_, pm_, 0x143, 0xc)); \
        const float mm_ = fmaxf(m_run, pm_); const float amax_ = __builtin_bit_cast(float, __builtin_amdgcn_readlane(__builtin_bit_cast(int, pm_), 63)); \
        const float mnew_ = fmaxf(blast_ + m_run, blast_ + amax_); \
        LAS float* tb_ = tab + ((c) & 3) * 384; \
        tb_[lane] = -mm_ * LOG2E + LOG2_KSCALE; tb_[64 + lane] = a_ * LOG2E; tb_[128 + lane] = __expf(m_run - mm_); tb_[192 + lane] = __expf(-(b_ + mm_)); \
        tb_[256 + lane] = __expf(blast_ + a_ - mnew_) * KSCALE; if (lane == 0) tb_[320] = __expf(blast_ + m_run - mnew_); \
        m_run = mnew_; } while (0)

#define BAR() do { LDS_WAIT(); __builtin_amdgcn_s_barrier(); asm volatile("" ::: "memory"); } while (0)
    LAS float* gbuf = (LAS float*)(lds + O_GB);
#define GSAVE(c) do { gbuf[((c) & 3) * 128 + lane] = g_i; gbuf[((c) & 3) * 128 + 64 + lane] = g_f; } while (0)
    for (int i = tid; i < 2 * CTB / 4; i += NTHREADS) ((LAS unsigned*)(lds + O_CT))[i] = 0u;
    if (tid < 256) ((LAS unsigned*)(lds + O_NV))[tid] = 0u;
    denp[tid] = 0.f;
    if (wid == 5) { TLOAD(0); STAGE_WAIT(); GSAVE(0); TCOMP(0); TLOAD(1); STAGE_WAIT(); GSAVE(1); TCOMP(1); TLOAD(2); STAGE_WAIT(); GSAVE(2); TLOAD(3); }
    STAGE_LOAD(0);
    STAGE_WAIT();
    BAR();
    STAGE_WRITE(0);
    STAGE_LOAD(1);
    f32x16 cacc = {}, nacc = {};
    f32x16 acc2 = {}; float qnl = 0.f;
    BAR();
#define FINALIZE(cm) do { const LAS float* tbm = tab + ((cm) & 3) * 384; const int li = wid - 4; f32x16 acc3 = {}; const int nks = li ? 4 : 2; \
            const int l = 32 * li + r32; const float wi = tbm[128 + l]; const LAS float* dp = denp + ((cm) & 1) * 256; \
            const float den = (dp[l] + dp[64 + l]) + (dp[128 + l] + dp[192 + l]) + wi * qnl; const float enl = tbm[192 + l]; \
            bf16x8 pb[4]; \
            _Pragma("unroll") for (int t = 0; t < 4; ++t) if (t < nks) pb[t] = *(const LAS bf16x8*)(lds + O_PS + ((cm) & 1) * PSB + ((32 * li + r32) * TP + 16 * t + 8 * hi) * 2); \
            const int aV = (int)(uintptr_t)(lds + O_VS + ((cm) % 3) * VSB) + ((8 * hi + trq) * VP + 16 * trg + 4 * trp) * 2; \
            s16x4 vl[4], vh[4]; \
            _Pragma("unroll") for (int t = 0; t < 4; ++t) if (t < nks) { vl[t] = trrd(aV + 16 * t * VP * 2); vh[t] = trrd(aV + (16 * t + 4) * VP * 2); } \
            TR_WAIT(); \
            _Pragma("unroll") for (int t = 0; t < 4; ++t) if (t < nks) acc3 = MFMA32(PK8(vl[t], vh[t]), pb[t], acc3); \
            const float rinv = __builtin_amdgcn_rcpf(fmaxf(fabsf(den), enl)); \
            _Pragma("unroll") for (int g = 0; g < 4; ++g) { u32x2 hw; \
                hw.x = cvt_pk_bf16((acc3[4 * g] + wi * acc2[4 * g]) * rinv, (acc3[4 * g + 1] + wi * acc2[4 * g + 1]) * rinv); \
                hw.y = cvt_pk_bf16((acc3[4 * g + 2] + wi * acc2[4 * g + 2]) * rinv, (acc3[4 * g + 3] + wi * acc2[4 * g + 3]) * rinv); \
                *(LAS u32x2*)(lds + O_HB + ((cm) & 1) * HBB + (l * VP + 8 * g + 4 * hi) * 2) = hw; } } while (0)
#define HSTORE(cm) do { _Pragma("unroll") for (int u_ = 0; u_ < 2; ++u_) { const int p_ = (wid - 6) * 64 + lane + 128 * u_, row_ = p_ >> 2, q_ = p_ & 3; \
        const u32x4 hv_ = *(const LAS u32x4*)(lds + O_HB + ((cm) & 1) * HBB + row_ * VP * 2 + q_ * 16); \
        *(u32x4*)(Hout + (rowbase + TMAP(cm, row_)) * 1024 + q_ * 8) = hv_; } } while (0)
#define RESTAGE(c) do { STAGE_WAIT(); if ((c) + 1 < 64) { STAGE_WRITE((c) + 1); if ((c) + 2 < 64) STAGE_LOAD((c) + 2); } \
        if (wid == 5) { if ((c) + 3 < 64) GSAVE((c) + 3); if ((c) + 4 < 64) TLOAD((c) + 4); } } while (0)
    for (int c = 0; c < 64; ++c) {
        const LAS float* tb = tab + (c & 3) * 384;
        if (wid > 5 && c > 1) HSTORE(c - 2);
        if (wid < 4 || wid > 5) {
            int lo_ = lane; asm volatile("" : "+v"(lo_));
            const int r32 = lo_ & 31, hi = lo_ >> 5, trq = (lo_ & 15) >> 2, trp = lo_ & 3, trg = (lo_ >> 4) & 1;
            const int job = (wid < 4) ? wid : wid - 2, tile = (job >= 3) ? job - 3 : job, si = tile >> 1, li = (tile + 1) >> 1;
            f32x16 acc = {};
#pragma unroll
            for (int t = 0; t < 8; ++t) {
                const bf16x8 a = *(const LAS bf16x8*)(lds + O_KS + (c & 1) * QSB + ((32 * si + r32) * QP + 16 * t + 8 * hi) * 2);
                const bf16x8 b = *(const LAS bf16x8*)(lds + O_QS + (c & 1) * QSB + ((32 * li + r32) * QP + 16 * t + 8 * hi) * 2);
                acc = MFMA32(a, b, acc);
            }
            const int l = 32 * li + r32; const float g1l = tb[l];
#define S_HALF(P_) do { float ps = 0.f; \
            _Pragma("unroll") for (int g = 2 * (P_); g < 2 * (P_) + 2; ++g) { const f32x4 g2 = *(const LAS f32x4*)(tb + 64 + 32 * si + 8 * g + 4 * hi); float pv[4]; \
                _Pragma("unroll") for (int e = 0; e < 4; ++e) { const int s_ = 32 * si + 8 * g + 4 * hi + e; const float v = (s_ <= l) ? acc[4 * g + e] * __builtin_amdgcn_exp2f(g1l + g2[e]) : 0.f; pv[e] = v; ps += v; } \
                u32x2 w; w.x = cvt_pk_bf16(pv[0], pv[1]); w.y = cvt_pk_bf16(pv[2], pv[3]); \
                *(LAS u32x2*)(lds + O_PS + (c & 1) * PSB + (l * TP + 32 * si + 8 * g + 4 * hi) * 2) = w; } \
            ps = psum_halves(ps); if (hi == 0) denp[(c & 1) * 256 + (2 * si + (P_)) * 64 + l] = ps; } while (0)
            if (job < 3) S_HALF(0); else S_HALF(1);
#undef S_HALF
            if (wid < 4) {
                const float decay = tb[320];
                const int aK = (int)(uintptr_t)(lds + O_KS + (c & 1) * QSB) + ((8 * hi + trq) * QP + 32 * wid + 16 * trg + 4 * trp) * 2;
                const int aW = (int)(uintptr_t)(lds + O_WV + (c & 1) * VSB) + ((8 * hi + trq) * VP + 16 * trg + 4 * trp) * 2;
                s16x4 kl[4], kh[4], wl[4], wh[4];
#pragma unroll
                for (int t = 0; t < 4; ++t) { kl[t] = trrd(aK + 16 * t * QP * 2); kh[t] = trrd(aK + (16 * t + 4) * QP * 2); wl[t] = trrd(aW + 16 * t * VP * 2); wh[t] = trrd(aW + (16 * t + 4) * VP * 2); }
#pragma unroll
                for (int r = 0; r < 16; ++r) { cacc[r] *= decay; nacc[r] *= decay; }
                TR_WAIT();
#pragma unroll
                for (int t = 0; t < 4; ++t) {
                    const f32x4 w0 = *(const LAS f32x4*)(tb + 256 + 16 * t + 8 * hi), w1 = *(const LAS f32x4*)(tb + 256 + 16 * t + 8 * hi + 4);
                    u32x4 wb; wb.x = cvt_pk_bf16(w0[0], w0[1]); wb.y = cvt_pk_bf16(w0[2], w0[3]); wb.z = cvt_pk_bf16(w1[0], w1[1]); wb.w = cvt_pk_bf16(w1[2], w1[3]);
                    if (r32 != 0) wb = (u32x4){0u, 0u, 0u, 0u};
                    const bf16x8 a = PK8(kl[t], kh[t]);
                    cacc = MFMA32(a, PK8(wl[t], wh[t]), cacc);
                    nacc = MFMA32(a, __builtin_bit_cast(bf16x8, wb), nacc);
                }
#pragma unroll
                for (int g = 0; g < 4; ++g) { u32x2 w; w.x = cvt_pk_bf16(cacc[4 * g], cacc[4 * g + 1]); w.y = cvt_pk_bf16(cacc[4 * g + 2], cacc[4 * g + 3]);
                    *(LAS u32x2*)(lds + O_CT + (c & 1) * CTB + (r32 * CP + 32 * wid + 8 * g + 4 * hi) * 2) = w; }
                if (r32 == 0) {
#pragma unroll
                    for (int g = 0; g < 4; ++g) { u32x2 h2, l2; h2.x = cvt_pk_bf16(nacc[4 * g], nacc[4 * g + 1]); h2.y = cvt_pk_bf16(nacc[4 * g + 2], nacc[4 * g + 3]);
                        l2.x = cvt_pk_bf16(nacc[4 * g] - bflo(h2.x), nacc[4 * g + 1] - bfhi(h2.x)); l2.y = cvt_pk_bf16(nacc[4 * g + 2] - bflo(h2.y), nacc[4 * g + 3] - bfhi(h2.y));
                        *(LAS u32x2*)(lds + O_NV + (c & 1) * 512 + (32 * wid + 8 * g + 4 * hi) * 2) = h2; *(LAS u32x2*)(lds + O_NV + (c & 1) * 512 + 256 + (32 * wid + 8 * g + 4 * hi) * 2) = l2; } }
            }
        } else {
            int lo_ = lane; asm volatile("" : "+v"(lo_));
            const int r32 = lo_ & 31, hi = lo_ >> 5, trq = (lo_ & 15) >> 2, trp = lo_ & 3, trg = (lo_ >> 4) & 1;
            if (c > 0) FINALIZE(c - 1);
            const int li = wid - 4; f32x16 accq = {}; acc2 = (f32x16){};
#pragma unroll
            for (int t = 0; t < 8; ++t) {
                const bf16x8 a = *(const LAS bf16x8*)(lds + O_CT + ((c + 1) & 1) * CTB + (r32 * CP + 16 * t + 8 * hi) * 2);
                const bf16x8 b = *(const LAS bf16x8*)(lds + O_QS + (c & 1) * QSB + ((32 * li + r32) * QP + 16 * t + 8 * hi) * 2);
                acc2 = MFMA32(a, b, acc2);
                u32x4 na = *(const LAS u32x4*)(lds + O_NV + ((c + 1) & 1) * 512 + (r32 & 1) * 256 + (16 * t + 8 * hi) * 2);
                if (r32 & 0x1a) na = (u32x4){0u, 0u, 0u, 0u};
                accq = MFMA32(__builtin_bit_cast(bf16x8, na), b, accq);
            }
            qnl = accq[0] + accq[1];
            if (wid == 5 && c + 2 < 64) TCOMP(c + 2);
        }
        RESTAGE(c);
        BAR();
    }
    if (wid > 5) HSTORE(62);
    if (wid == 4 || wid == 5) { const int trq = (lane & 15) >> 2, trp = lane & 3, trg = (lane >> 4) & 1; FINALIZE(63); }
    BAR();
    if (wid > 5) HSTORE(63);
    BAR();
#undef FINALIZE
#undef HSTORE
#undef RESTAGE
    asm volatile("s_waitcnt vmcnt(0)" ::: "memory");
#undef BAR
#undef GSAVE
#undef GLD16
#undef GLD4
#undef STAGE_WAIT
#undef TMAP
#undef TR_WAIT
#undef PK8
#undef STAGE_LOAD
#undef STAGE_WRITE
#undef TLOAD
#undef TCOMP
#undef DPPMOV
}
#undef MFMA32
}
#define SORT16(A_, O_) do { { const unsigned h_ = A_[(O_) + 0] > A_[(O_) + 1] ? A_[(O_) + 0] : A_[(O_) + 1], l_ = A_[(O_) + 0] > A_[(O_) + 1] ? A_[(O_) + 1] : A_[(O_) + 0]; A_[(O_) + 0] = h_; A_[(O_) + 1] = l_; } { const unsigned h_ = A_[(O_) + 2] > A_[(O_) + 3] ? A_[(O_) + 2] : A_[(O_) + 3], l_ = A_[(O_) + 2] > A_[(O_) + 3] ? A_[(O_) + 3] : A_[(O_) + 2]; A_[(O_) + 2] = l_; A_[(O_) + 3] = h_; } { const unsigned h_ = A_[(O_) + 4] > A_[(O_) + 5] ? A_[(O_) + 4] : A_[(O_) + 5], l_ = A_[(O_) + 4] > A_[(O_) + 5] ? A_[(O_) + 5] : A_[(O_) + 4]; A_[(O_) + 4] = h_; A_[(O_) + 5] = l_; } { const unsigned h_ = A_[(O_) + 6] > A_[(O_) + 7] ? A_[(O_) + 6] : A_[(O_) + 7], l_ = A_[(O_) + 6] > A_[(O_) + 7] ? A_[(O_) + 7] : A_[(O_) + 6]; A_[(O_) + 6] = l_; A_[(O_) + 7] = h_; } { const unsigned h_ = A_[(O_) + 8] > A_[(O_) + 9] ? A_[(O_) + 8] : A_[(O_) + 9], l_ = A_[(O_) + 8] > A_[(O_) + 9] ? A_[(O_) + 9] : A_[(O_) + 8]; A_[(O_) + 8] = h_; A_[(O_) + 9] = l_; } { const unsigned h_ = A_[(O_) + 10] > A_[(O_) + 11] ? A_[(O_) + 10] : A_[(O_) + 11], l_ = A_[(O_) + 10] > A_[(O_) + 11] ? A_[(O_) + 11] : A_[(O_) + 10]; A_[(O_) + 10] = l_; A_[(O_) + 11] = h_; } { const unsigned h_ = A_[(O_) + 12] > A_[(O_) + 13] ? A_[(O_) + 12] : A_[(O_) + 13], l_ = A_[(O_) + 12] > A_[(O_) + 13] ? A_[(O_) + 13] : A_[(O_) + 12]; A_[(O_) + 12] = h_; A_[(O_) + 13] = l_; } { const unsigned h_ = A_[(O_) + 14] > A_[(O_) + 15] ? A_[(O_) + 14] : A_[(O_) + 15], l_ = A_[(O_) + 14] > A_[(O_) + 15] ? A_[(O_) + 15] : A_[(O_) + 14]; A_[(O_) + 14] = l_; A_[(O_) + 15] = h_; } { const unsigned h_ = A_[(O_) + 0] > A_[(O_) + 2] ? A_[(O_) + 0] : A_[(O_) + 2], l_ = A_[(O_) + 0] > A_[(O_) + 2] ? A_[(O_) + 2] : A_[(O_) + 0]; A_[(O_) + 0] = h_; A_[(O_) + 2] = l_; } { const unsigned h_ = A_[(O_) + 1] > A_[(O_) + 3] ? A_[(O_) + 1] : A_[(O_) + 3], l_ = A_[(O_) + 1] > A_[(O_) + 3] ? A_[(O_) + 3] : A_[(O_) + 1]; A_[(O_) + 1] = h_; A_[(O_) + 3] = l_; } { const unsigned h_ = A_[(O_) + 4] > A_[(O_) + 6] ? A_[(O_) + 4] : A_[(O_) + 6], l_ = A_[(O_) + 4] > A_[(O_) + 6] ? A_[(O_) + 6] : A_[(O_) + 4]; A_[(O_) + 4] = l_; A_[(O_) + 6] = h_; } { const unsigned h_ = A_[(O_) + 5] > A_[(O_) + 7] ? A_[(O_) + 5] : A_[(O_) + 7], l_ = A_[(O_) + 5] > A_[(O_) + 7] ? A_[(O_) + 7] : A_[(O_) + 5]; A_[(O_) + 5] = l_; A_[(O_) + 7] = h_; } { const unsigned h_ = A_[(O_) + 8] > A_[(O_) + 10] ? A_[(O_) + 8] : A_[(O_) + 10], l_ = A_[(O_) + 8] > A_[(O_) + 10] ? A_[(O_) + 10] : A_[(O_) + 8]; A_[(O_) + 8] = h_; A_[(O_) + 10] = l_; } { const unsigned h_ = A_[(O_) + 9] > A_[(O_) + 11] ? A_[(O_) + 9] : A_[(O_) + 11], l_ = A_[(O_) + 9] > A_[(O_) + 11] ? A_[(O_) + 11] : A_[(O_) + 9]; A_[(O_) + 9] = h_; A_[(O_) + 11] = l_; } { const unsigned h_ = A_[(O_) + 12] > A_[(O_) + 14] ? A_[(O_) + 12] : A_[(O_) + 14], l_ = A_[(O_) + 12] > A_[(O_) + 14] ? A_[(O_) + 14] : A_[(O_) + 12]; A_[(O_) + 12] = l_; A_[(O_) + 14] = h_; } { const unsigned h_ = A_[(O_) + 13] > A_[(O_) + 15] ? A_[(O_) + 13] : A_[(O_) + 15], l_ = A_[(O_) + 13] > A_[(O_) + 15] ? A_[(O_) + 15] : A_[(O_) + 13]; A_[(O_) + 13] = l_; A_[(O_) + 15] = h_; } { const unsigned h_ = A_[(O_) + 0] > A_[(O_) + 1] ? A_[(O_) + 0] : A_[(O_) + 1], l_ = A_[(O_) + 0] > A_[(O_) + 1] ? A_[(O_) + 1] : A_[(O_) + 0]; A_[(O_) + 0] = h_; A_[(O_) + 1] = l_; } { const unsigned h_ = A_[(O_) + 2] > A_[(O_) + 3] ? A_[(O_) + 2] : A_[(O_) + 3], l_ = A_[(O_) + 2] > A_[(O_) + 3] ? A_[(O_) + 3] : A_[(O_) + 2]; A_[(O_) + 2] = h_; A_[(O_) + 3] = l_; } { const unsigned h_ = A_[(O_) + 4] > A_[(O_) + 5] ? A_[(O_) + 4] : A_[(O_) + 5], l_ = A_[(O_) + 4] > A_[(O_) + 5] ? A_[(O_) + 5] : A_[(O_) + 4]; A_[(O_) + 4] = l_; A_[(O_) + 5] = h_; } { const unsigned h_ = A_[(O_) + 6] > A_[(O_) + 7] ? A_[(O_) + 6] : A_[(O_) + 7], l_ = A_[(O_) + 6] > A_[(O_) + 7] ? A_[(O_) + 7] : A_[(O_) + 6]; A_[(O_) + 6] = l_; A_[(O_) + 7] = h_; } { const unsigned h_ = A_[(O_) + 8] > A_[(O_) + 9] ? A_[(O_) + 8] : A_[(O_) + 9], l_ = A_[(O_) + 8] > A_[(O_) + 9] ? A_[(O_) + 9] : A_[(O_) + 8]; A_[(O_) + 8] = h_; A_[(O_) + 9] = l_; } { const unsigned h_ = A_[(O_) + 10] > A_[(O_) + 11] ? A_[(O_) + 10] : A_[(O_) + 11], l_ = A_[(O_) + 10] > A_[(O_) + 11] ? A_[(O_) + 11] : A_[(O_) + 10]; A_[(O_) + 10] = h_; A_[(O_) + 11] = l_; } { const unsigned h_ = A_[(O_) + 12] > A_[(O_) + 13] ? A_[(O_) + 12] : A_[(O_) + 13], l_ = A_[(O_) + 12] > A_[(O_) + 13] ? A_[(O_) + 13] : A_[(O_) + 12]; A_[(O_) + 12] = l_; A_[(O_) + 13] = h_; } { const unsigned h_ = A_[(O_) + 14] > A_[(O_) + 15] ? A_[(O_) + 14] : A_[(O_) + 15], l_ = A_[(O_) + 14] > A_[(O_) + 15] ? A_[(O_) + 15] : A_[(O_) + 14]; A_[(O_) + 14] = l_; A_[(O_) + 15] = h_; } { const unsigned h_ = A_[(O_) + 0] > A_[(O_) + 4] ? A_[(O_) + 0] : A_[(O_) + 4], l_ = A_[(O_) + 0] > A_[(O_) + 4] ? A_[(O_) + 4] : A_[(O_) + 0]; A_[(O_) + 0] = h_; A_[(O_) + 4] = l_; } { const unsigned h_ = A_[(O_) + 1] > A_[(O_) + 5] ? A_[(O_) + 1] : A_[(O_) + 5], l_ = A_[(O_) + 1] > A_[(O_) + 5] ? A_[(O_) + 5] : A_[(O_) + 1]; A_[(O_) + 1] = h_; A_[(O_) + 5] = l_; } { const unsigned h_ = A_[(O_) + 2] > A_[(O_) + 6] ? A_[(O_) + 2] : A_[(O_) + 6], l_ = A_[(O_) + 2] > A_[(O_) + 6] ? A_[(O_) + 6] : A_[(O_) + 2]; A_[(O_) + 2] = h_; A_[(O_) + 6] = l_; } { const unsigned h_ = A_[(O_) + 3] > A_[(O_) + 7] ? A_[(O_) + 3] : A_[(O_) + 7], l_ = A_[(O_) + 3] > A_[(O_) + 7] ? A_[(O_) + 7] : A_[(O_) + 3]; A_[(O_) + 3] = h_; A_[(O_) + 7] = l_; } { const unsigned h_ = A_[(O_) + 8] > A_[(O_) + 12] ? A_[(O_) + 8] : A_[(O_) + 12], l_ = A_[(O_) + 8] > A_[(O_) + 12] ? A_[(O_) + 12] : A_[(O_) + 8]; A_[(O_) + 8] = l_; A_[(O_) + 12] = h_; } { const unsigned h_ = A_[(O_) + 9] > A_[(O_) + 13] ? A_[(O_) + 9] : A_[(O_) + 13], l_ = A_[(O_) + 9] > A_[(O_) + 13] ? A_[(O_) + 13] : A_[(O_) + 9]; A_[(O_) + 9] = l_; A_[(O_) + 13] = h_; } { const unsigned h_ = A_[(O_) + 10] > A_[(O_) + 14] ? A_[(O_) + 10] : A_[(O_) + 14], l_ = A_[(O_) + 10] > A_[(O_) + 14] ? A_[(O_) + 14] : A_[(O_) + 10]; A_[(O_) + 10] = l_; A_[(O_) + 14] = h_; } { const unsigned h_ = A_[(O_) + 11] > A_[(O_) + 15] ? A_[(O_) + 11] : A_[(O_) + 15], l_ = A_[(O_) + 11] > A_[(O_) + 15] ? A_[(O_) + 15] : A_[(O_) + 11]; A_[(O_) + 11] = l_; A_[(O_) + 15] = h_; } { const unsigned h_ = A_[(O_) + 0] > A_[(O_) + 2] ? A_[(O_) + 0] : A_[(O_) + 2], l_ = A_[(O_) + 0] > A_[(O_) + 2] ? A_[(O_) + 2] : A_[(O_) + 0]; A_[(O_) + 0] = h_; A_[(O_) + 2] = l_; } { const unsigned h_ = A_[(O_) + 1] > A_[(O_) + 3] ? A_[(O_) + 1] : A_[(O_) + 3], l_ = A_[(O_) + 1] > A_[(O_) + 3] ? A_[(O_) + 3] : A_[(O_) + 1]; A_[(O_) + 1] = h_; A_[(O_) + 3] = l_; } { const unsigned h_ = A_[(O_) + 4] > A_[(O_) + 6] ? A_[(O_) + 4] : A_[(O_) + 6], l_ = A_[(O_) + 4] > A_[(O_) + 6] ? A_[(O_) + 6] : A_[(O_) + 4]; A_[(O_) + 4] = h_; A_[(O_) + 6] = l_; } { const unsigned h_ = A_[(O_) + 5] > A_[(O_) + 7] ? A_[(O_) + 5] : A_[(O_) + 7], l_ = A_[(O_) + 5] > A_[(O_) + 7] ? A_[(O_) + 7] : A_[(O_) + 5]; A_[(O_) + 5] = h_; A_[(O_) + 7] = l_; } { const unsigned h_ = A_[(O_) + 8] > A_[(O_) + 10] ? A_[(O_) + 8] : A_[(O_) + 10], l_ = A_[(O_) + 8] > A_[(O_) + 10] ? A_[(O_) + 10] : A_[(O_) + 8]; A_[(O_) + 8] = l_; A_[(O_) + 10] = h_; } { const unsigned h_ = A_[(O_) + 9] > A_[(O_) + 11] ? A_[(O_) + 9] : A_[(O_) + 11], l_ = A_[(O_) + 9] > A_[(O_) + 11] ? A_[(O_) + 11] : A_[(O_) + 9]; A_[(O_) + 9] = l_; A_[(O_) + 11] = h_; } { const unsigned h_ = A_[(O_) + 12] > A_[(O_) + 14] ? A_[(O_) + 12] : A_[(O_) + 14], l_ = A_[(O_) + 12] > A_[(O_) + 14] ? A_[(O_) + 14] : A_[(O_) + 12]; A_[(O_) + 12] = l_; A_[(O_) + 14] = h_; } { const unsigned h_ = A_[(O_) + 13] > A_[(O_) + 15] ? A_[(O_) + 13] : A_[(O_) + 15], l_ = A_[(O_) + 13] > A_[(O_) + 15] ? A_[(O_) + 15] : A_[(O_) + 13]; A_[(O_) + 13] = l_; A_[(O_) + 15] = h_; } { const unsigned h_ = A_[(O_) + 0] > A_[(O_) + 1] ? A_[(O_) + 0] : A_[(O_) + 1], l_ = A_[(O_) + 0] > A_[(O_) + 1] ? A_[(O_) + 1] : A_[(O_) + 0]; A_[(O_) + 0] = h_; A_[(O_) + 1] = l_; } { const unsigned h_ = A_[(O_) + 2] > A_[(O_) + 3] ? A_[(O_) + 2] : A_[(O_) + 3], l_ = A_[(O_) + 2] > A_[(O_) + 3] ? A_[(O_) + 3] : A_[(O_) + 2]; A_[(O_) + 2] = h_; A_[(O_) + 3] = l_; } { const unsigned h_ = A_[(O_) + 4] > A_[(O_) + 5] ? A_[(O_) + 4] : A_[(O_) + 5], l_ = A_[(O_) + 4] > A_[(O_) + 5] ? A_[(O_) + 5] : A_[(O_) + 4]; A_[(O_) + 4] = h_; A_[(O_) + 5] = l_; } { const unsigned h_ = A_[(O_) + 6] > A_[(O_) + 7] ? A_[(O_) + 6] : A_[(O_) + 7], l_ = A_[(O_) + 6] > A_[(O_) + 7] ? A_[(O_) + 7] : A_[(O_) + 6]; A_[(O_) + 6] = h_; A_[(O_) + 7] = l_; } { const unsigned h_ = A_[(O_) + 8] > A_[(O_) + 9] ? A_[(O_) + 8] : A_[(O_) + 9], l_ = A_[(O_) + 8] > A_[(O_) + 9] ? A_[(O_) + 9] : A_[(O_) + 8]; A_[(O_) + 8] = l_; A_[(O_) + 9] = h_; } { const unsigned h_ = A_[(O_) + 10] > A_[(O_) + 11] ? A_[(O_) + 10] : A_[(O_) + 11], l_ = A_[(O_) + 10] > A_[(O_) + 11] ? A_[(O_) + 11] : A_[(O_) + 10]; A_[(O_) + 10] = l_; A_[(O_) + 11] = h_; } { const unsigned h_ = A_[(O_) + 12] > A_[(O_) + 13] ? A_[(O_) + 12] : A_[(O_) + 13], l_ = A_[(O_) + 12] > A_[(O_) + 13] ? A_[(O_) + 13] : A_[(O_) + 12]; A_[(O_) + 12] = l_; A_[(O_) + 13] = h_; } { const unsigned h_ = A_[(O_) + 14] > A_[(O_) + 15] ? A_[(O_) + 14] : A_[(O_) + 15], l_ = A_[(O_) + 14] > A_[(O_) + 15] ? A_[(O_) + 15] : A_[(O_) + 14]; A_[(O_) + 14] = l_; A_[(O_) + 15] = h_; } { const unsigned h_ = A_[(O_) + 0] > A_[(O_) + 8] ? A_[(O_) + 0] : A_[(O_) + 8], l_ = A_[(O_) + 0] > A_[(O_) + 8] ? A_[(O_) + 8] : A_[(O_) + 0]; A_[(O_) + 0] = h_; A_[(O_) + 8] = l_; } { const unsigned h_ = A_[(O_) + 1] > A_[(O_) + 9] ? A_[(O_) + 1] : A_[(O_) + 9], l_ = A_[(O_) + 1] > A_[(O_) + 9] ? A_[(O_) + 9] : A_[(O_) + 1]; A_[(O_) + 1] = h_; A_[(O_) + 9] = l_; } { const unsigned h_ = A_[(O_) + 2] > A_[(O_) + 10] ? A_[(O_) + 2] : A_[(O_) + 10], l_ = A_[(O_) + 2] > A_[(O_) + 10] ? A_[(O_) + 10] : A_[(O_) + 2]; A_[(O_) + 2] = h_; A_[(O_) + 10] = l_; } { const unsigned h_ = A_[(O_) + 3] > A_[(O_) + 11] ? A_[(O_) + 3] : A_[(O_) + 11], l_ = A_[(O_) + 3] > A_[(O_) + 11] ? A_[(O_) + 11] : A_[(O_) + 3]; A_[(O_) + 3] = h_; A_[(O_) + 11] = l_; } { const unsigned h_ = A_[(O_) + 4] > A_[(O_) + 12] ? A_[(O_) + 4] : A_[(O_) + 12], l_ = A_[(O_) + 4] > A_[(O_) + 12] ? A_[(O_) + 12] : A_[(O_) + 4]; A_[(O_) + 4] = h_; A_[(O_) + 12] = l_; } { const unsigned h_ = A_[(O_) + 5] > A_[(O_) + 13] ? A_[(O_) + 5] : A_[(O_) + 13], l_ = A_[(O_) + 5] > A_[(O_) + 13] ? A_[(O_) + 13] : A_[(O_) + 5]; A_[(O_) + 5] = h_; A_[(O_) + 13] = l_; } { const unsigned h_ = A_[(O_) + 6] > A_[(O_) + 14] ? A_[(O_) + 6] : A_[(O_) + 14], l_ = A_[(O_) + 6] > A_[(O_) + 14] ? A_[(O_) + 14] : A_[(O_) + 6]; A_[(O_) + 6] = h_; A_[(O_) + 14] = l_; } { const unsigned h_ = A_[(O_) + 7] > A_[(O_) + 15] ? A_[(O_) + 7] : A_[(O_) + 15], l_ = A_[(O_) + 7] > A_[(O_) + 15] ? A_[(O_) + 15] : A_[(O_) + 7]; A_[(O_) + 7] = h_; A_[(O_) + 15] = l_; } { const unsigned h_ = A_[(O_) + 0] > A_[(O_) + 4] ? A_[(O_) + 0] : A_[(O_) + 4], l_ = A_[(O_) + 0] > A_[(O_) + 4] ? A_[(O_) + 4] : A_[(O_) + 0]; A_[(O_) + 0] = h_; A_[(O_) + 4] = l_; } { const unsigned h_ = A_[(O_) + 1] > A_[(O_) + 5] ? A_[(O_) + 1] : A_[(O_) + 5], l_ = A_[(O_) + 1] > A_[(O_) + 5] ? A_[(O_) + 5] : A_[(O_) + 1]; A_[(O_) + 1] = h_; A_[(O_) + 5] = l_; } { const unsigned h_ = A_[(O_) + 2] > A_[(O_) + 6] ? A_[(O_) + 2] : A_[(O_) + 6], l_ = A_[(O_) + 2] > A_[(O_) + 6] ? A_[(O_) + 6] : A_[(O_) + 2]; A_[(O_) + 2] = h_; A_[(O_) + 6] = l_; } { const unsigned h_ = A_[(O_) + 3] > A_[(O_) + 7] ? A_[(O_) + 3] : A_[(O_) + 7], l_ = A_[(O_) + 3] > A_[(O_) + 7] ? A_[(O_) + 7] : A_[(O_) + 3]; A_[(O_) + 3] = h_; A_[(O_) + 7] = l_; } { const unsigned h_ = A_[(O_) + 8] > A_[(O_) + 12] ? A_[(O_) + 8] : A_[(O_) + 12], l_ = A_[(O_) + 8] > A_[(O_) + 12] ? A_[(O_) + 12] : A_[(O_) + 8]; A_[(O_) + 8] = h_; A_[(O_) + 12] = l_; } { const unsigned h_ = A_[(O_) + 9] > A_[(O_) + 13] ? A_[(O_) + 9] : A_[(O_) + 13], l_ = A_[(O_) + 9] > A_[(O_) + 13] ? A_[(O_) + 13] : A_[(O_) + 9]; A_[(O_) + 9] = h_; A_[(O_) + 13] = l_; } { const unsigned h_ = A_[(O_) + 10] > A_[(O_) + 14] ? A_[(O_) + 10] : A_[(O_) + 14], l_ = A_[(O_) + 10] > A_[(O_) + 14] ? A_[(O_) + 14] : A_[(O_) + 10]; A_[(O_) + 10] = h_; A_[(O_) + 14] = l_; } { const unsigned h_ = A_[(O_) + 11] > A_[(O_) + 15] ? A_[(O_) + 11] : A_[(O_) + 15], l_ = A_[(O_) + 11] > A_[(O_) + 15] ? A_[(O_) + 15] : A_[(O_) + 11]; A_[(O_) + 11] = h_; A_[(O_) + 15] = l_; } { const unsigned h_ = A_[(O_) + 0] > A_[(O_) + 2] ? A_[(O_) + 0] : A_[(O_) + 2], l_ = A_[(O_) + 0] > A_[(O_) + 2] ? A_[(O_) + 2] : A_[(O_) + 0]; A_[(O_) + 0] = h_; A_[(O_) + 2] = l_; } { const unsigned h_ = A_[(O_) + 1] > A_[(O_) + 3] ? A_[(O_) + 1] : A_[(O_) + 3], l_ = A_[(O_) + 1] > A_[(O_) + 3] ? A_[(O_) + 3] : A_[(O_) + 1]; A_[(O_) + 1] = h_; A_[(O_) + 3] = l_; } { const unsigned h_ = A_[(O_) + 4] > A_[(O_) + 6] ? A_[(O_) + 4] : A_[(O_) + 6], l_ = A_[(O_) + 4] > A_[(O_) + 6] ? A_[(O_) + 6] : A_[(O_) + 4]; A_[(O_) + 4] = h_; A_[(O_) + 6] = l_; } { const unsigned h_ = A_[(O_) + 5] > A_[(O_) + 7] ? A_[(O_) + 5] : A_[(O_) + 7], l_ = A_[(O_) + 5] > A_[(O_) + 7] ? A_[(O_) + 7] : A_[(O_) + 5]; A_[(O_) + 5] = h_; A_[(O_) + 7] = l_; } { const unsigned h_ = A_[(O_) + 8] > A_[(O_) + 10] ? A_[(O_) + 8] : A_[(O_) + 10], l_ = A_[(O_) + 8] > A_[(O_) + 10] ? A_[(O_) + 10] : A_[(O_) + 8]; A_[(O_) + 8] = h_; A_[(O_) + 10] = l_; } { const unsigned h_ = A_[(O_) + 9] > A_[(O_) + 11] ? A_[(O_) + 9] : A_[(O_) + 11], l_ = A_[(O_) + 9] > A_[(O_) + 11] ? A_[(O_) + 11] : A_[(O_) + 9]; A_[(O_) + 9] = h_; A_[(O_) + 11] = l_; } { const unsigned h_ = A_[(O_) + 12] > A_[(O_) + 14] ? A_[(O_) + 12] : A_[(O_) + 14], l_ = A_[(O_) + 12] > A_[(O_) + 14] ? A_[(O_) + 14] : A_[(O_) + 12]; A_[(O_) + 12] = h_; A_[(O_) + 14] = l_; } { const unsigned h_ = A_[(O_) + 13] > A_[(O_) + 15] ? A_[(O_) + 13] : A_[(O_) + 15], l_ = A_[(O_) + 13] > A_[(O_) + 15] ? A_[(O_) + 15] : A_[(O_) + 13]; A_[(O_) + 13] = h_; A_[(O_) + 15] = l_; } { const unsigned h_ = A_[(O_) + 0] > A_[(O_) + 1] ? A_[(O_) + 0] : A_[(O_) + 1], l_ = A_[(O_) + 0] > A_[(O_) + 1] ? A_[(O_) + 1] : A_[(O_) + 0]; A_[(O_) + 0] = h_; A_[(O_) + 1] = l_; } { const unsigned h_ = A_[(O_) + 2] > A_[(O_) + 3] ? A_[(O_) + 2] : A_[(O_) + 3], l_ = A_[(O_) + 2] > A_[(O_) + 3] ? A_[(O_) + 3] : A_[(O_) + 2]; A_[(O_) + 2] = h_; A_[(O_) + 3] = l_; } { const unsigned h_ = A_[(O_) + 4] > A_[(O_) + 5] ? A_[(O_) + 4] : A_[(O_) + 5], l_ = A_[(O_) + 4] > A_[(O_) + 5] ? A_[(O_) + 5] : A_[(O_) + 4]; A_[(O_) + 4] = h_; A_[(O_) + 5] = l_; } { const unsigned h_ = A_[(O_) + 6] > A_[(O_) + 7] ? A_[(O_) + 6] : A_[(O_) + 7], l_ = A_[(O_) + 6] > A_[(O_) + 7] ? A_[(O_) + 7] : A_[(O_) + 6]; A_[(O_) + 6] = h_; A_[(O_) + 7] = l_; } { const unsigned h_ = A_[(O_) + 8] > A_[(O_) + 9] ? A_[(O_) + 8] : A_[(O_) + 9], l_ = A_[(O_) + 8] > A_[(O_) + 9] ? A_[(O_) + 9] : A_[(O_) + 8]; A_[(O_) + 8] = h_; A_[(O_) + 9] = l_; } { const unsigned h_ = A_[(O_) + 10] > A_[(O_) + 11] ? A_[(O_) + 10] : A_[(O_) + 11], l_ = A_[(O_) + 10] > A_[(O_) + 11] ? A_[(O_) + 11] : A_[(O_) + 10]; A_[(O_) + 10] = h_; A_[(O_) + 11] = l_; } { const unsigned h_ = A_[(O_) + 12] > A_[(O_) + 13] ? A_[(O_) + 12] : A_[(O_) + 13], l_ = A_[(O_) + 12] > A_[(O_) + 13] ? A_[(O_) + 13] : A_[(O_) + 12]; A_[(O_) + 12] = h_; A_[(O_) + 13] = l_; } { const unsigned h_ = A_[(O_) + 14] > A_[(O_) + 15] ? A_[(O_) + 14] : A_[(O_) + 15], l_ = A_[(O_) + 14] > A_[(O_) + 15] ? A_[(O_) + 15] : A_[(O_) + 14]; A_[(O_) + 14] = h_; A_[(O_) + 15] = l_; } } while (0)
#define MERGE16(T_) do { { const unsigned h_ = T_[0] > T_[8] ? T_[0] : T_[8], l_ = T_[0] > T_[8] ? T_[8] : T_[0]; T_[0] = h_; T_[8] = l_; } { const unsigned h_ = T_[1] > T_[9] ? T_[1] : T_[9], l_ = T_[1] > T_[9] ? T_[9] : T_[1]; T_[1] = h_; T_[9] = l_; } { const unsigned h_ = T_[2] > T_[10] ? T_[2] : T_[10], l_ = T_[2] > T_[10] ? T_[10] : T_[2]; T_[2] = h_; T_[10] = l_; } { const unsigned h_ = T_[3] > T_[11] ? T_[3] : T_[11], l_ = T_[3] > T_[11] ? T_[11] : T_[3]; T_[3] = h_; T_[11] = l_; } { const unsigned h_ = T_[4] > T_[12] ? T_[4] : T_[12], l_ = T_[4] > T_[12] ? T_[12] : T_[4]; T_[4] = h_; T_[12] = l_; } { const unsigned h_ = T_[5] > T_[13] ? T_[5] : T_[13], l_ = T_[5] > T_[13] ? T_[13] : T_[5]; T_[5] = h_; T_[13] = l_; } { const unsigned h_ = T_[6] > T_[14] ? T_[6] : T_[14], l_ = T_[6] > T_[14] ? T_[14] : T_[6]; T_[6] = h_; T_[14] = l_; } { const unsigned h_ = T_[7] > T_[15] ? T_[7] : T_[15], l_ = T_[7] > T_[15] ? T_[15] : T_[7]; T_[7] = h_; T_[15] = l_; } { const unsigned h_ = T_[0] > T_[4] ? T_[0] : T_[4], l_ = T_[0] > T_[4] ? T_[4] : T_[0]; T_[0] = h_; T_[4] = l_; } { const unsigned h_ = T_[1] > T_[5] ? T_[1] : T_[5], l_ = T_[1] > T_[5] ? T_[5] : T_[1]; T_[1] = h_; T_[5] = l_; } { const unsigned h_ = T_[2] > T_[6] ? T_[2] : T_[6], l_ = T_[2] > T_[6] ? T_[6] : T_[2]; T_[2] = h_; T_[6] = l_; } { const unsigned h_ = T_[3] > T_[7] ? T_[3] : T_[7], l_ = T_[3] > T_[7] ? T_[7] : T_[3]; T_[3] = h_; T_[7] = l_; } { const unsigned h_ = T_[8] > T_[12] ? T_[8] : T_[12], l_ = T_[8] > T_[12] ? T_[12] : T_[8]; T_[8] = h_; T_[12] = l_; } { const unsigned h_ = T_[9] > T_[13] ? T_[9] : T_[13], l_ = T_[9] > T_[13] ? T_[13] : T_[9]; T_[9] = h_; T_[13] = l_; } { const unsigned h_ = T_[10] > T_[14] ? T_[10] : T_[14], l_ = T_[10] > T_[14] ? T_[14] : T_[10]; T_[10] = h_; T_[14] = l_; } { const unsigned h_ = T_[11] > T_[15] ? T_[11] : T_[15], l_ = T_[11] > T_[15] ? T_[15] : T_[11]; T_[11] = h_; T_[15] = l_; } { const unsigned h_ = T_[0] > T_[2] ? T_[0] : T_[2], l_ = T_[0] > T_[2] ? T_[2] : T_[0]; T_[0] = h_; T_[2] = l_; } { const unsigned h_ = T_[1] > T_[3] ? T_[1] : T_[3], l_ = T_[1] > T_[3] ? T_[3] : T_[1]; T_[1] = h_; T_[3] = l_; } { const unsigned h_ = T_[4] > T_[6] ? T_[4] : T_[6], l_ = T_[4] > T_[6] ? T_[6] : T_[4]; T_[4] = h_; T_[6] = l_; } { const unsigned h_ = T_[5] > T_[7] ? T_[5] : T_[7], l_ = T_[5] > T_[7] ? T_[7] : T_[5]; T_[5] = h_; T_[7] = l_; } { const unsigned h_ = T_[8] > T_[10] ? T_[8] : T_[10], l_ = T_[8] > T_[10] ? T_[10] : T_[8]; T_[8] = h_; T_[10] = l_; } { const unsigned h_ = T_[9] > T_[11] ? T_[9] : T_[11], l_ = T_[9] > T_[11] ? T_[11] : T_[9]; T_[9] = h_; T_[11] = l_; } { const unsigned h_ = T_[12] > T_[14] ? T_[12] : T_[14], l_ = T_[12] > T_[14] ? T_[14] : T_[12]; T_[12] = h_; T_[14] = l_; } { const unsigned h_ = T_[13] > T_[15] ? T_[13] : T_[15], l_ = T_[13] > T_[15] ? T_[15] : T_[13]; T_[13] = h_; T_[15] = l_; } { const unsigned h_ = T_[0] > T_[1] ? T_[0] : T_[1], l_ = T_[0] > T_[1] ? T_[1] : T_[0]; T_[0] = h_; T_[1] = l_; } { const unsigned h_ = T_[2] > T_[3] ? T_[2] : T_[3], l_ = T_[2] > T_[3] ? T_[3] : T_[2]; T_[2] = h_; T_[3] = l_; } { const unsigned h_ = T_[4] > T_[5] ? T_[4] : T_[5], l_ = T_[4] > T_[5] ? T_[5] : T_[4]; T_[4] = h_; T_[5] = l_; } { const unsigned h_ = T_[6] > T_[7] ? T_[6] : T_[7], l_ = T_[6] > T_[7] ? T_[7] : T_[6]; T_[6] = h_; T_[7] = l_; } { const unsigned h_ = T_[8] > T_[9] ? T_[8] : T_[9], l_ = T_[8] > T_[9] ? T_[9] : T_[8]; T_[8] = h_; T_[9] = l_; } { const unsigned h_ = T_[10] > T_[11] ? T_[10] : T_[11], l_ = T_[10] > T_[11] ? T_[11] : T_[10]; T_[10] = h_; T_[11] = l_; } { const unsigned h_ = T_[12] > T_[13] ? T_[12] : T_[13], l_ = T_[12] > T_[13] ? T_[13] : T_[12]; T_[12] = h_; T_[13] = l_; } { const unsigned h_ = T_[14] > T_[15] ? T_[14] : T_[15], l_ = T_[14] > T_[15] ? T_[15] : T_[14]; T_[14] = h_; T_[15] = l_; } } while (0)

namespace peer {
__device__ __forceinline__ unsigned f2ord(float f) { const unsigned u = __builtin_bit_cast(unsigned, f); return u ^ ((unsigned)((int)u >> 31) | 0x80000000u); }
__device__ __forceinline__ float ord2f(unsigned o) { const unsigned u = (o & 0x80000000u) ? (o ^ 0x80000000u) : ~o; return __builtin_bit_cast(float, u); }
__device__ __forceinline__ unsigned pair_max(unsigned v) { auto rr = __builtin_amdgcn_permlane32_swap(v, v, false, false); return rr[0] > rr[1] ? rr[0] : rr[1]; }

template <int C_> __device__ __forceinline__ void route_half(int r32, int hi, int tok0, int h, const bf16_t* __restrict__ PQ, const bf16_t* __restrict__ SK, unsigned (&kt)[16]) {
    const bf16_t* skb = SK + (size_t)((h * 2 + C_) * 128) * 128;
    f32x16 acc[4] = {};
    const bf16_t* qrow = PQ + (size_t)(tok0 + r32) * DM + (h * 2 + C_) * 128 + 8 * hi;
#pragma unroll
    for (int t = 0; t < 8; ++t) {
        const bf16x8 b = *(const bf16x8*)(qrow + 16 * t);
#pragma unroll
        for (int kq = 0; kq < 4; ++kq) { const bf16x8 a = *(const bf16x8*)(skb + (size_t)(32 * kq + r32) * 128 + 16 * t + 8 * hi);
            acc[kq] = __builtin_amdgcn_mfma_f32_32x32x16_bf16(a, b, acc[kq], 0, 0, 0); }
    }
    unsigned key[64];
#pragma unroll
    for (int kq = 0; kq < 4; ++kq)
#pragma unroll
        for (int r = 0; r < 16; ++r) key[kq * 16 + r] = (f2ord(acc[kq][r]) & ~127u) | (unsigned)(127 - (32 * kq + (r & 3) + 8 * (r >> 2)) - 4 * hi);
    SORT16(key, 0); SORT16(key, 16); SORT16(key, 32); SORT16(key, 48);
    unsigned t0[16], t1[16];
#pragma unroll
    for (int i = 0; i < 16; ++i) { t0[i] = key[i] > key[31 - i] ? key[i] : key[31 - i]; t1[i] = key[32 + i] > key[63 - i] ? key[32 + i] : key[63 - i]; }
    MERGE16(t0); MERGE16(t1);
#pragma unroll
    for (int i = 0; i < 16; ++i) t0[i] = t0[i] > t1[15 - i] ? t0[i] : t1[15 - i];
    MERGE16(t0);
#pragma unroll
    for (int i = 0; i < 16; ++i) { const unsigned u = t0[15 - i]; auto rr = __builtin_amdgcn_permlane32_swap(u, u, false, false); const unsigned pu = hi ? rr[0] : rr[1];
        kt[i] = t0[i] > pu ? t0[i] : pu; }
    MERGE16(kt);
}
__device__ __forceinline__ void route_unit(int lane, int tok0, int h, const bf16_t* __restrict__ PQ, const bf16_t* __restrict__ SK, int* __restrict__ experts, float* __restrict__ pgates, LAS unsigned* rt) {
    const int r32 = lane & 31, hi = lane >> 5;
    unsigned kt0[16], kt1[16];
    route_half<0>(r32, hi, tok0, h, PQ, SK, kt0); SBAR();
    route_half<1>(r32, hi, tok0, h, PQ, SK, kt1); SBAR();
    unsigned ck[64];
    { int n = 0;
#pragma unroll
      for (int a = 0; a < 16; ++a)
#pragma unroll
        for (int b = 0; b < 16; ++b) if ((a + 1) * (b + 1) <= 16) { ck[n] = (f2ord(ord2f(kt0[a] & ~127u) + ord2f(kt1[b] & ~127u)) & ~255u) | (unsigned)(255 - (a * 16 + b)); ++n; }
#pragma unroll
      for (int z = 50; z < 64; ++z) ck[z] = 0u; }
    SBAR();
    SORT16(ck, 0); SORT16(ck, 16); SORT16(ck, 32); SORT16(ck, 48);
    unsigned c0[16], c1[16];
#pragma unroll
    for (int i = 0; i < 16; ++i) { c0[i] = ck[i] > ck[31 - i] ? ck[i] : ck[31 - i]; c1[i] = ck[32 + i] > ck[63 - i] ? ck[32 + i] : ck[63 - i]; }
    MERGE16(c0); MERGE16(c1);
#pragma unroll
    for (int i = 0; i < 16; ++i) c0[i] = c0[i] > c1[15 - i] ? c0[i] : c1[15 - i];
    MERGE16(c0);
#pragma unroll
    for (int a = 0; a < 16; ++a) { rt[a * 64 + lane] = kt0[a]; rt[(16 + a) * 64 + lane] = kt1[a]; }
    float bs[16]; int be[16];
#pragma unroll
    for (int p = 0; p < 16; ++p) { const unsigned best = c0[p];
        const int flat = 255 - (int)(best & 255u), ia = flat >> 4, ib = flat & 15;
        const unsigned ka = rt[ia * 64 + lane], kb = rt[(16 + ib) * 64 + lane];
        bs[p] = ord2f(best & ~255u); be[p] = (127 - (int)(ka & 127u)) * 128 + (127 - (int)(kb & 127u)); }
    float es[16]; float sum = 0.f;
#pragma unroll
    for (int p = 0; p < 16; ++p) { es[p] = __expf(bs[p] - bs[0]); sum += es[p]; }
    const float inv = 1.0f / sum;
    if (hi == 0) { int* ep = experts + (size_t)(tok0 + r32) * 128 + h * 16;
#pragma unroll
        for (int g = 0; g < 4; ++g) *(int4*)(ep + 4 * g) = make_int4(be[4 * g], be[4 * g + 1], be[4 * g + 2], be[4 * g + 3]);
    } else { float* gp = pgates + (size_t)(tok0 + r32) * 128 + h * 16;
#pragma unroll
        for (int g = 0; g < 4; ++g) *(f32x4*)(gp + 4 * g) = (f32x4){es[4 * g] * inv, es[4 * g + 1] * inv, es[4 * g + 2] * inv, es[4 * g + 3] * inv}; }
}

__device__ __forceinline__ float gelu_exact(float v) { return 0.5f * v * (1.0f + erff(v * 0.70710678118654752f)); }

__device__ __forceinline__ unsigned fp6_code(float y) {
    const float a = fabsf(y);
    const float mult = a < 2.0f ? 8.0f : (a < 4.0f ? 4.0f : 2.0f); const unsigned base = a < 2.0f ? 0u : (a < 4.0f ? 8u : 16u);
    unsigned c = base + (unsigned)__builtin_rintf(a * mult); c = c > 31u ? 31u : c;
    return c | ((__builtin_bit_cast(unsigned, y) >> 31) << 5);
}
typedef unsigned u32x6 __attribute__((ext_vector_type(6)));
typedef float f32x32 __attribute__((ext_vector_type(32)));
__device__ __forceinline__ void quant_row_fp6(int lane, const float* __restrict__ src, unsigned char* __restrict__ dst, float* __restrict__ scale_out) {
    f32x4 v[8]; float am = 0.f;
#pragma unroll
    for (int j = 0; j < 8; ++j) { v[j] = *(const f32x4*)(src + 256 * j + 4 * lane);
        am = fmaxf(am, fmaxf(fmaxf(fabsf(v[j][0]), fabsf(v[j][1])), fmaxf(fabsf(v[j][2]), fabsf(v[j][3])))); }
    am = wave_max(am);
    const float sc = am > 0.f ? 7.5f / am : 1.0f;
    if (lane == 0) *scale_out = am > 0.f ? am * (1.0f / 7.5f) : 1.0f;
    unsigned long long lo = 0ull, mid = 0ull, hi = 0ull;
    unsigned w[6] = {0u, 0u, 0u, 0u, 0u, 0u};
#pragma unroll
    for (int e = 0; e < 32; ++e) { const unsigned c = fp6_code(v[e >> 2][e & 3] * sc); const int bit = 6 * e, d = bit >> 5, sh = bit & 31;
        w[d] |= c << sh; if (sh > 26) w[d + 1] |= c >> (32 - sh); }
    (void)lo; (void)mid; (void)hi;
    *(u32x4*)(dst + 16 * lane) = (u32x4){w[0], w[1], w[2], w[3]};
    *(u32x2*)(dst + 1024 + 8 * lane) = (u32x2){w[4], w[5]};
}

__device__ __forceinline__ unsigned fp4_code(float y) { const float a = fabsf(y);
    const unsigned idx = (unsigned)(a > 0.25f) + (unsigned)(a > 0.75f) + (unsigned)(a > 1.25f) + (unsigned)(a > 1.75f) + (unsigned)(a > 2.5f) + (unsigned)(a > 3.5f) + (unsigned)(a > 5.0f);
    return idx | ((__builtin_bit_cast(unsigned, y) >> 31) << 3); }
__device__ __forceinline__ void quant_row_fp4(int lane, const float* __restrict__ src, unsigned char* __restrict__ dst, float* __restrict__ scale_out) {
    f32x4 v[8]; float am = 0.f;
#pragma unroll
    for (int j = 0; j < 8; ++j) { v[j] = *(const f32x4*)(src + 256 * j + 4 * lane);
        am = fmaxf(am, fmaxf(fmaxf(fabsf(v[j][0]), fabsf(v[j][1])), fmaxf(fabsf(v[j][2]), fabsf(v[j][3])))); }
    am = wave_max(am);
    const float sc = am > 0.f ? 6.0f / am : 1.0f;
    if (lane == 0) *scale_out = am > 0.f ? am * (1.0f / 6.0f) : 1.0f;
    unsigned w[4] = {0u, 0u, 0u, 0u};
#pragma unroll
    for (int e = 0; e < 32; ++e) w[e >> 3] |= fp4_code(v[e >> 2][e & 3] * sc) << (4 * (e & 7));
    *(u32x4*)(dst + 16 * lane) = (u32x4){w[0], w[1], w[2], w[3]};
}
__device__ __forceinline__ void quant_rows2_fp4(int lane, const float* __restrict__ s0, const float* __restrict__ s1, unsigned char* __restrict__ d0, unsigned char* __restrict__ d1, float* __restrict__ sc0, float* __restrict__ sc1) {
    f32x4 v[2][8]; float am[2] = {0.f, 0.f};
#pragma unroll
    for (int j = 0; j < 8; ++j) { v[0][j] = *(const f32x4*)(s0 + 256 * j + 4 * lane); v[1][j] = *(const f32x4*)(s1 + 256 * j + 4 * lane); }
#pragma unroll
    for (int r = 0; r < 2; ++r)
#pragma unroll
        for (int j = 0; j < 8; ++j) am[r] = fmaxf(am[r], fmaxf(fmaxf(fabsf(v[r][j][0]), fabsf(v[r][j][1])), fmaxf(fabsf(v[r][j][2]), fabsf(v[r][j][3]))));
#pragma unroll
    for (int o = 1; o < 64; o <<= 1) { am[0] = fmaxf(am[0], __shfl_xor(am[0], o)); am[1] = fmaxf(am[1], __shfl_xor(am[1], o)); }
#pragma unroll
    for (int r = 0; r < 2; ++r) { const float sc = am[r] > 0.f ? 6.0f / am[r] : 1.0f;
        if (lane == 0) *(r ? sc1 : sc0) = am[r] > 0.f ? am[r] * (1.0f / 6.0f) : 1.0f;
        unsigned w[4] = {0u, 0u, 0u, 0u};
#define QP_(d_, b_) w[d_] = __builtin_amdgcn_cvt_scalef32_pk_fp4_f32(w[d_], v[r][2 * (d_) + ((b_) >> 1)][2 * ((b_) & 1)] * sc, v[r][2 * (d_) + ((b_) >> 1)][2 * ((b_) & 1) + 1] * sc, 1.0f, b_)
#define QD_(d_) QP_(d_, 0); QP_(d_, 1); QP_(d_, 2); QP_(d_, 3)
        QD_(0); QD_(1); QD_(2); QD_(3);
#undef QD_
#undef QP_
        *(u32x4*)((r ? d1 : d0) + 16 * lane) = (u32x4){w[0], w[1], w[2], w[3]}; }
}

__device__ __forceinline__ float dpp_total(float v) {
#define DPPADD(ctrl, rmask) v += __builtin_bit_cast(float, __builtin_amdgcn_update_dpp(0, __builtin_bit_cast(int, v), ctrl, rmask, 0xf, true))
    DPPADD(0xB1, 0xf); DPPADD(0x4E, 0xf); DPPADD(0x141, 0xf); DPPADD(0x140, 0xf); DPPADD(0x142, 0xa); DPPADD(0x143, 0xc);
#undef DPPADD
    return __builtin_bit_cast(float, __builtin_amdgcn_readlane(__builtin_bit_cast(int, v), 63));
}
#ifndef PEER_FP4
#define PEER_FP4 1
#endif
#if PEER_FP4
constexpr int ROWB = 1024;
struct Row6 { u32x4 a; };
#define LOADROW(W_, TAB_, i_) do { const int e_ = __builtin_amdgcn_readlane((i_) < 64 ? ev0 : ev1, (i_) & 63); W_.a = *(const u32x4*)((TAB_) + (size_t)e_ * ROWB + 16 * lane); } while (0)
struct F2x16 { f32x2 p[16]; };
__device__ __forceinline__ F2x16 dec32_fp4(const u32x4 w) { F2x16 f;
#pragma unroll
    for (int d = 0; d < 4; ++d) { f.p[4 * d] = __builtin_amdgcn_cvt_scalef32_pk_f32_fp4(w[d], 1.0f, 0); f.p[4 * d + 1] = __builtin_amdgcn_cvt_scalef32_pk_f32_fp4(w[d], 1.0f, 1);
        f.p[4 * d + 2] = __builtin_amdgcn_cvt_scalef32_pk_f32_fp4(w[d], 1.0f, 2); f.p[4 * d + 3] = __builtin_amdgcn_cvt_scalef32_pk_f32_fp4(w[d], 1.0f, 3); }
    return f; }
#define DEC32(W_) dec32_fp4(W_.a)
#else
constexpr int ROWB = 1536;
struct Row6 { u32x4 a; u32x2 b; };
#define LOADROW(W_, TAB_, i_) do { const int e_ = __builtin_amdgcn_readlane((i_) < 64 ? ev0 : ev1, (i_) & 63); const unsigned char* p_ = (TAB_) + (size_t)e_ * ROWB; \
        W_.a = *(const u32x4*)(p_ + 16 * lane); W_.b = *(const u32x2*)(p_ + 1024 + 8 * lane); } while (0)
struct F2x16 { f32x2 p[16]; };
__device__ __forceinline__ F2x16 dec32_fp6(const u32x4 a, const u32x2 b) { const f32x32 v = __builtin_amdgcn_cvt_scalef32_pk32_f32_fp6((u32x6){a[0], a[1], a[2], a[3], b[0], b[1]}, 1.0f); F2x16 f;
#pragma unroll
    for (int i = 0; i < 16; ++i) f.p[i] = (f32x2){v[2 * i], v[2 * i + 1]};
    return f; }
#define DEC32(W_) dec32_fp6(W_.a, W_.b)
#endif
__device__ __forceinline__ void gather_token(int lane_in, int tok, const f32x2* __restrict__ ST, const float* __restrict__ g2, const float* __restrict__ b2, const bf16_t* __restrict__ ZB, float* XO, const unsigned char* __restrict__ U8, const unsigned char* __restrict__ V8,
                                             const float* __restrict__ USC, const float* __restrict__ VSC, const int* __restrict__ experts, const float* __restrict__ pgates,
                                             const float* __restrict__ g3, const float* __restrict__ b3) {
    int lane = lane_in; asm volatile("" : "+v"(lane));
    f32x2 xr[16];
    { const f32x2 pp = lane < 32 ? ST[(size_t)tok * 32 + lane] : (f32x2){0.f, 0.f}; const f32x2 pv = {wave_sum(pp[0]), wave_sum(pp[1])}; const float mean = pv[0] * (1.f / DM); const float rstd = 1.f / sqrtf(fmaxf(pv[1] * (1.f / DM) - mean * mean, 0.f) + LN_EPS);
#pragma unroll
      for (int j = 0; j < 8; ++j) { const int c0 = 256 * j + 4 * lane; const u32x2 zw = *(const u32x2*)(ZB + (size_t)tok * DM + c0); const f32x4 gg = *(const f32x4*)(g2 + c0), bb = *(const f32x4*)(b2 + c0);
        xr[2 * j] = (f32x2){(bflo(zw[0]) - mean) * rstd * gg[0] + bb[0], (bfhi(zw[0]) - mean) * rstd * gg[1] + bb[1]};
        xr[2 * j + 1] = (f32x2){(bflo(zw[1]) - mean) * rstd * gg[2] + bb[2], (bfhi(zw[1]) - mean) * rstd * gg[3] + bb[3]}; } }
    const int ev0 = experts[(size_t)tok * 128 + lane], ev1 = experts[(size_t)tok * 128 + 64 + lane];
    float sv0 = 0.f, sv1 = 0.f;
    Row6 wA[4], wB[4];
#define UPART(W_, P_) do { const F2x16 f = DEC32(W_); f32x2 sa_ = {0.f, 0.f}, sb_ = {0.f, 0.f}; _Pragma("unroll") for (int e_ = 0; e_ < 16; e_ += 2) { sa_ = __builtin_elementwise_fma(f.p[e_], xr[e_], sa_); sb_ = __builtin_elementwise_fma(f.p[e_ + 1], xr[e_ + 1], sb_); } \
        sa_ += sb_; P_ = sa_[0] + sa_[1]; SBAR(); } while (0)
#define DPPF(v, ctrl, rm, bm) __builtin_bit_cast(float, __builtin_amdgcn_update_dpp(0, __builtin_bit_cast(int, (float)(v)), ctrl, rm, bm, false))
    const bool lb0 = lane & 1, lb1 = lane & 2, lb2 = lane & 4; const int lgrp = lane >> 3;
    float ps[8];
#pragma unroll
    for (int q = 0; q < 4; ++q) LOADROW(wA[q], U8, q);
#pragma unroll 1
    for (int i0 = 0; i0 < 128; i0 += 8) {
#pragma unroll
        for (int q = 0; q < 4; ++q) LOADROW(wB[q], U8, i0 + 4 + q);
        SBAR();
#pragma unroll
        for (int q = 0; q < 4; ++q) UPART(wA[q], ps[q]);
        if (i0 + 8 < 128) {
#pragma unroll
            for (int q = 0; q < 4; ++q) LOADROW(wA[q], U8, i0 + 8 + q); }
        SBAR();
#pragma unroll
        for (int q = 0; q < 4; ++q) UPART(wB[q], ps[4 + q]);
        float t1[4], t2[2];
#pragma unroll
        for (int k = 0; k < 4; ++k) { const float keep = lb0 ? ps[2 * k + 1] : ps[2 * k], send = lb0 ? ps[2 * k] : ps[2 * k + 1]; t1[k] = keep + DPPF(send, 0xB1, 0xf, 0xf); }
#pragma unroll
        for (int m = 0; m < 2; ++m) { const float keep = lb1 ? t1[2 * m + 1] : t1[2 * m], send = lb1 ? t1[2 * m] : t1[2 * m + 1]; t2[m] = keep + DPPF(send, 0x4E, 0xf, 0xf); }
        float rr; { const float keep = lb2 ? t2[1] : t2[0], send = lb2 ? t2[0] : t2[1]; rr = keep + DPPF(send, 0x104, 0xf, 0x5) + DPPF(send, 0x114, 0xf, 0xa); }
        rr += DPPF(rr, 0x128, 0xf, 0xf);
        { auto s16 = __builtin_amdgcn_permlane16_swap(__float_as_uint(rr), __float_as_uint(rr), false, false); rr = __uint_as_float(s16[0]) + __uint_as_float(s16[1]); }
        { auto s32 = __builtin_amdgcn_permlane32_swap(__float_as_uint(rr), __float_as_uint(rr), false, false); rr = __uint_as_float(s32[0]) + __uint_as_float(s32[1]); }
        const bool mine = lgrp == ((i0 >> 3) & 7);
        if (i0 < 64) sv0 = mine ? rr : sv0; else sv1 = mine ? rr : sv1;
        SBAR();
    }
#undef UPART
#undef DPPF
    const float av0 = gelu_exact(sv0 * USC[ev0]) * pgates[(size_t)tok * 128 + lane] * VSC[ev0];
    const float av1 = gelu_exact(sv1 * USC[ev1]) * pgates[(size_t)tok * 128 + 64 + lane] * VSC[ev1];
    f32x2 acc2[16];
#pragma unroll
    for (int e = 0; e < 16; ++e) acc2[e] = (f32x2){0.f, 0.f};
#define VROW(W_, i_) do { const float a_ = __builtin_bit_cast(float, __builtin_amdgcn_readlane(__builtin_bit_cast(int, (i_) < 64 ? av0 : av1), (i_) & 63)); \
        const F2x16 f = DEC32(W_); const f32x2 a2_ = {a_, a_}; _Pragma("unroll") for (int e_ = 0; e_ < 16; ++e_) acc2[e_] = __builtin_elementwise_fma(f.p[e_], a2_, acc2[e_]); SBAR(); } while (0)
#pragma unroll
    for (int q = 0; q < 4; ++q) LOADROW(wA[q], V8, q);
#pragma unroll 1
    for (int i0 = 0; i0 < 128; i0 += 8) {
#pragma unroll
        for (int q = 0; q < 4; ++q) LOADROW(wB[q], V8, i0 + 4 + q);
        SBAR();
#pragma unroll
        for (int q = 0; q < 4; ++q) VROW(wA[q], i0 + q);
        if (i0 + 8 < 128) {
#pragma unroll
            for (int q = 0; q < 4; ++q) LOADROW(wA[q], V8, i0 + 8 + q); }
        SBAR();
#pragma unroll
        for (int q = 0; q < 4; ++q) VROW(wB[q], i0 + 4 + q);
    }
#undef VROW
    asm volatile("" : "+v"(lane) :: "memory");
    float* orow = XO + (size_t)tok * DM; float s = 0.f; float acc[32];
#pragma unroll
    for (int e = 0; e < 16; ++e) { acc[2 * e] = acc2[e][0] + ALPHA * xr[e][0]; acc[2 * e + 1] = acc2[e][1] + ALPHA * xr[e][1]; s += acc[2 * e] + acc[2 * e + 1]; }
    const float mean = wave_sum(s) * (1.f / DM); float s2 = 0.f;
#pragma unroll
    for (int e = 0; e < 32; ++e) { acc[e] -= mean; s2 += acc[e] * acc[e]; }
    const float rstd = 1.f / sqrtf(wave_sum(s2) * (1.f / DM) + LN_EPS);
#pragma unroll
    for (int j = 0; j < 8; ++j) { const int c0 = 256 * j + 4 * lane;
        const f32x4 ga = *(const f32x4*)(g3 + c0), ba = *(const f32x4*)(b3 + c0); f32x4 oa;
#pragma unroll
        for (int e = 0; e < 4; ++e) oa[e] = acc[4 * j + e] * rstd * ga[e] + ba[e];
        *(f32x4*)(orow + c0) = oa; }
}
#undef DEC32
#undef LOADROW
}

#if PEER_FP4
#define PEER_QUANT peer::quant_row_fp4
#else
#define PEER_QUANT peer::quant_row_fp6
#endif
#ifndef MK_ONE_LAUNCH
#define MK_ONE_LAUNCH 1
#endif
#ifndef MK_DUP
#define MK_DUP 0
#endif
#define DUP(b) ((MK_DUP >> (b)) & 1)
#ifndef MK_CG_SYNC
#define MK_CG_SYNC 0
#endif
constexpr int NPH = 16;
struct Args { GAS const float* in[23]; GAS float* out; GAS unsigned char* ws; int ph_lo, ph_hi; };
typedef const __attribute__((address_space(4))) Args* ArgsP;
__device__ __forceinline__ ArgsP get_args() { size_t z = 0; asm volatile("" : "+s"(z)); return (ArgsP)((const __attribute__((address_space(4))) char*)__builtin_amdgcn_kernarg_segment_ptr() + z); }
#define AIN(i) ((const float*)A->in[i])
#define AOUT ((float*)A->out)
enum { I_X = 0, I_MEM, I_WIN, I_BIG, I_BFG, I_AQN, I_AKN, I_MLN, I_WOUT, I_LN1G, I_LN1B, I_XWQ, I_XWK, I_XWV, I_XWO, I_LN2G, I_LN2B, I_PWQ, I_PSK, I_PU, I_PV, I_LN3G, I_LN3B };

struct SGemmOrder {
    const bf16_t* Q2; const bf16_t* K2; int G, c;
    __device__ bool next(int i, pg8::Unit& u) const { const int L = i * G + c; if (L >= 256) return false; u.pm = L >> 2; u.pn = L & 3;
        u.a = (const char*)(Q2 + (size_t)u.pm * 256 * DM + u.pn * 512); u.b = (const char*)(K2 + (size_t)(u.pm >> 4) * 256 * DM + u.pn * 512); return true; }
};
struct PVGemmOrder {
    const bf16_t* P; const bf16_t* V2T; int G, c;
    __device__ bool next(int i, pg8::Unit& u) const { const int L = i * G + c; if (L >= 512) return false; u.pm = L >> 3; u.pn = L & 7;
        u.a = (const char*)(P + (size_t)u.pm * 256 * 1024 + (u.pn >> 1) * 256); u.b = (const char*)(V2T + (size_t)u.pn * 256 * 1024 + (u.pm >> 4) * 256); return true; }
};

__device__ __forceinline__ unsigned lane_now() { unsigned z0 = 0u; asm volatile("" : "+v"(z0)); return __builtin_amdgcn_mbcnt_hi(~0u, __builtin_amdgcn_mbcnt_lo(~0u, z0)); }
__device__ __forceinline__ Ctx mk_ctx(unsigned char* lds_raw, int wave_s) {
    Ctx C; int wv = wave_s; asm volatile("" : "+s"(wv));
    unsigned z0 = 0u; asm volatile("" : "+v"(z0));
    int tid = wv * 64 + (int)__builtin_amdgcn_mbcnt_hi(~0u, __builtin_amdgcn_mbcnt_lo(~0u, z0)); asm volatile("" : "+v"(tid));
    int bx = blockIdx.x; asm volatile("" : "+s"(bx)); int G = gridDim.x; asm volatile("" : "+s"(G));
    C.lds = (LAS unsigned char*)lds_raw; C.tid = tid; C.lane = tid & 63; C.wave = wv;
    C.G = G; C.vcu = (G % 8 == 0) ? (bx % 8) * (G / 8) + bx / 8 : bx; C.bx = bx;
    C.gw = C.vcu * NWAVES + C.wave; C.NGW = G * NWAVES; return C;
}
#define WSP(T, off) ((T*)(ws + (off)))

__device__ __forceinline__ void phase0(unsigned char* lds_raw, int wave_s) {
    const Ctx C = mk_ctx(lds_raw, wave_s); const ArgsP A = get_args(); unsigned char* ws = (unsigned char*)A->ws;
    LAS float* scr = (LAS float*)(C.lds + C.wave * 16384);
    constexpr int I_W = 32 * 152, I_S = 32 * 64;
    for (int it = C.gw; it < I_W + 6 * I_S; it += C.NGW) {
        int r = it;
        if (r < I_W) { p0_transpose_item(AIN(I_WIN), DM, IN_TOTAL, WSP(bf16_t, WS_WIN), scr, r, 152, C.lane); continue; } r -= I_W;
        const int which = r / I_S; r -= which * I_S;
        const float* W = which == 0 ? AIN(I_WOUT) : which == 1 ? AIN(I_XWQ) : which == 2 ? AIN(I_XWK) : which == 3 ? AIN(I_XWV) : which == 4 ? AIN(I_XWO) : AIN(I_PWQ);
        bf16_t* WT = WSP(bf16_t, WS_WOUT + (size_t)which * 8 * MiB);
        if (which == 1) p0_transpose_item(W, DM, DM, WT, scr, r, 64, C.lane, AIN(I_LN1G), AIN(I_LN1B), WSP(float, WS_CSP), WSP(float, WS_CSP + 262144), WSP(bf16_t, WS_WQN));
        else if (which == 5) p0_transpose_item(W, DM, DM, WT, scr, r, 64, C.lane, AIN(I_LN2G), AIN(I_LN2B), WSP(float, WS_CSP + 524288), WSP(float, WS_CSP + 786432));
        else p0_transpose_item(W, DM, DM, WT, scr, r, 64, C.lane);
    }
    p0_convert(C, AIN(I_X), WSP(bf16_t, WS_XN), (long)NT * DM / 8);
    p0_convert(C, AIN(I_MEM), WSP(bf16_t, WS_MEMB), (long)NMEM * DM / 8);
    p0_convert(C, AIN(I_PSK), WSP(bf16_t, WS_SK), 8L * 2 * 128 * 128 / 8);
#if PEER_FP4
    for (int e = C.gw; e < NEXP; e += C.NGW)
        peer::quant_rows2_fp4(C.lane, AIN(I_PU) + (size_t)e * DM, AIN(I_PV) + (size_t)e * DM, WSP(unsigned char, WS_UB) + (size_t)e * peer::ROWB, WSP(unsigned char, WS_VB) + (size_t)e * peer::ROWB, WSP(float, WS_USC) + e, WSP(float, WS_VSC) + e);
#else
    for (int r = C.gw; r < 2 * NEXP; r += C.NGW) { const int isv = r >= NEXP, e = isv ? r - NEXP : r;
        PEER_QUANT(C.lane, AIN(isv ? I_PV : I_PU) + (size_t)e * DM, WSP(unsigned char, isv ? WS_VB : WS_UB) + (size_t)e * peer::ROWB, WSP(float, isv ? WS_VSC : WS_USC) + e); }
#endif
}
__device__ __forceinline__ void phase1(unsigned char* lds_raw, int wave_s) {
    const Ctx C = mk_ctx(lds_raw, wave_s); const ArgsP A = get_args(); unsigned char* ws = (unsigned char*)A->ws;
    { pg8::PlainOrder S; S.init(WSP(bf16_t, WS_XN), WSP(bf16_t, WS_WIN), DM, DM, NT, NPAD, C.G, C.bx); pg8::EpiH E{WSP(bf16_t, WS_H), WSP(float, WS_GATES)};
      pg8::gemm_phase(C.lds, C.tid, C.wave, pg8::Gemm{DM, DM, DM}, S, E); }
    { pg8::PlainOrder S; S.init(WSP(bf16_t, WS_MEMB), WSP(bf16_t, WS_XWK), DM, DM, NMEM, DM, C.G, C.bx, 192); pg8::EpiBf16 E{WSP(bf16_t, WS_K2), DM, 1.0f};
      pg8::gemm_phase(C.lds, C.tid, C.wave, pg8::Gemm{DM, DM, DM}, S, E); }
    { pg8::PlainOrder S; S.init(WSP(bf16_t, WS_MEMB), WSP(bf16_t, WS_XWV), DM, DM, NMEM, DM, C.G, C.bx, 224); pg8::EpiBf16 E{WSP(bf16_t, WS_V2T), DM, 1.0f};
      pg8::gemm_phase(C.lds, C.tid, C.wave, pg8::Gemm{DM, DM, DM}, S, E); }
}
constexpr int CW_KRDY = 1024;
__device__ __forceinline__ void phase3a(unsigned char* lds_raw, int wave_s) {
    const Ctx C = mk_ctx(lds_raw, wave_s); const ArgsP A = get_args(); unsigned char* ws = (unsigned char*)A->ws;
    pass_knormrope(C, WSP(bf16_t, WS_H), AIN(I_AKN));
    VM_WAIT(); __syncthreads();
    if (C.tid == 0) { __builtin_amdgcn_fence(__ATOMIC_RELEASE, "agent"); VM_WAIT(); (void)xb_add(WSP(unsigned, WS_CTL) + CW_KRDY, 1u); }
    bf16_t* HF = (bf16_t*)AOUT; bf16_t* HBk = (bf16_t*)AOUT + (size_t)NT * 1024;
    for (int it = C.vcu; it < 256; it += C.G) { mlstm::item(C, it, WSP(bf16_t, WS_H), WSP(float, WS_GATES), AIN(I_BIG), AIN(I_BFG), HF, HBk); __syncthreads(); }
}
__device__ __forceinline__ void phase3b(unsigned char* lds_raw, int wave_s) {
    const Ctx C = mk_ctx(lds_raw, wave_s); const ArgsP A = get_args(); unsigned char* ws = (unsigned char*)A->ws;
    if (C.tid == 0) { unsigned sp = 0u; while (xb_ld(WSP(unsigned, WS_CTL) + CW_KRDY) < (unsigned)C.G) { __builtin_amdgcn_s_sleep(2); if (++sp > (1u << 22)) break; } __builtin_amdgcn_fence(__ATOMIC_ACQUIRE, "agent"); VM_WAIT(); }
    __syncthreads();
    bf16_t* Hb = WSP(bf16_t, WS_H); bf16_t* XN = WSP(bf16_t, WS_XN);
    for (int k = C.vcu; k < 512; k += C.G) {
        const int g8 = (k & 255) >> 5, idx = (k & 31) + 32 * (k >> 8);
        const int b = g8 >> 1, kvh = g8 & 1, qh = kvh * 4 + (idx >> 4), qb = idx & 15;
        const bf16_t* Qb = Hb + (size_t)(b * SEQ + qb * 256) * HP + C_AQ + qh * 128;
        const bf16_t* Kh = Hb + (size_t)(b * SEQ) * HP + C_AK + kvh * 128; const bf16_t* Vh = Hb + (size_t)(b * SEQ) * HP + C_AV + kvh * 128;
        bf16_t* Ob = XN + (size_t)(b * SEQ + qb * 256) * DM + qh * 128;
        attn::attn_dense_body(Qb, Kh, Vh, Ob, SEQ, (char*)lds_raw, C.tid, C.wave, AIN(I_AQN), qb * 256);
        __syncthreads();
    }
}
struct OneUnit { pg8::Unit u; __device__ bool next(int i, pg8::Unit& o) const { if (i) return false; o = u; return true; } };
__device__ __forceinline__ void phase4(unsigned char* lds_raw, int wave_s) { const Ctx C = mk_ctx(lds_raw, wave_s); const ArgsP A = get_args(); unsigned char* ws = (unsigned char*)A->ws;
    pass_mlpost(C, (const bf16_t*)AOUT, (const bf16_t*)AOUT + (size_t)NT * 1024, WSP(bf16_t, WS_H), AIN(I_MLN), WSP(bf16_t, WS_XN));
    for (int i = C.vcu * NTHREADS + C.tid; i < 4 * 2048; i += C.G * NTHREADS) { const float* pp = WSP(float, WS_CSP) + (size_t)(i >> 11) * 65536 + (i & 2047); float s = 0.f;
        for (int kb = 0; kb < 32; ++kb) s += pp[kb * 2048];
        WSP(float, WS_CS)[i] = s; }
    for (int L = C.bx; L < 256; L += C.G) { const int q = L & 127, b = q >> 5, h = (q >> 3) & 3, t8 = q & 7; const bool isv = L >= 128;
        OneUnit S; pg8::EpiBf16 E{nullptr, 0, 1.0f};
        if (!isv) { S.u.pm = b * 4 + h; S.u.pn = t8; S.u.a = (const char*)(WSP(bf16_t, WS_K2) + (size_t)(b * 256) * DM + h * 512); S.u.b = (const char*)(WSP(bf16_t, WS_WQN) + (size_t)(t8 * 256) * DM + h * 512); E.O = WSP(bf16_t, WS_MT); E.ldc = DM; }
        else { S.u.pm = b * 8 + t8; S.u.pn = h; S.u.a = (const char*)(WSP(bf16_t, WS_XWO) + (size_t)(t8 * 256) * DM + h * 512); S.u.b = (const char*)(WSP(bf16_t, WS_V2T) + (size_t)(b * 256) * DM + h * 512); E.O = WSP(bf16_t, WS_VWT); E.ldc = 1024; }
        int K = 512; asm volatile("" : "+s"(K));
        pg8::gemm_phase(C.lds, C.tid, C.wave, pg8::Gemm{DM, DM, K}, S, E); } }
#define LNTAB ((LAS f32x2*)(C.lds + LDSCTL_OFF + 1024))
__device__ __forceinline__ void phase5(unsigned char* lds_raw, int wave_s) {
    const Ctx C = mk_ctx(lds_raw, wave_s); const ArgsP A = get_args(); unsigned char* ws = (unsigned char*)A->ws;
    for (int o = C.gw; o < 4096; o += C.NGW) { const int b = o >> 10, j = o & 1023, h = j >> 8, key = j & 255;
        const u32x4 kv = *(const u32x4*)(WSP(bf16_t, WS_K2) + (size_t)(b * 256 + key) * DM + h * 512 + 8 * C.lane);
        const float* c1 = WSP(float, WS_CS) + h * 512 + 8 * C.lane; const float* b1 = c1 + 2048;
        const f32x4 ca = *(const f32x4*)c1, cb = *(const f32x4*)(c1 + 4), ba = *(const f32x4*)b1, bb = *(const f32x4*)(b1 + 4);
        const float k0 = bflo(kv.x), k1 = bfhi(kv.x), k2 = bflo(kv.y), k3 = bfhi(kv.y), k4 = bflo(kv.z), k5 = bfhi(kv.z), k6 = bflo(kv.w), k7 = bfhi(kv.w);
        float s1 = (k0 * ca[0] + k1 * ca[1]) + (k2 * ca[2] + k3 * ca[3]) + (k4 * cb[0] + k5 * cb[1]) + (k6 * cb[2] + k7 * cb[3]);
        float s2 = (k0 * ba[0] + k1 * ba[1]) + (k2 * ba[2] + k3 * ba[3]) + (k4 * bb[0] + k5 * bb[1]) + (k6 * bb[2] + k7 * bb[3]);
        s1 = wave_sum(s1); s2 = wave_sum(s2);
        if (C.lane == 0) { WSP(float, WS_CS2)[o] = s1; WSP(float, WS_CS2)[4096 + o] = s2; } }
    pg8::PlainOrder S; S.init(WSP(bf16_t, WS_XN), WSP(bf16_t, WS_WOUT), DM, DM, NT, DM, C.G, C.bx);
    pg8::EpiResStats<0> E{AIN(I_X), WSP(bf16_t, WS_ZB), WSP(f32x2, WS_ST1), nullptr, 0, nullptr, nullptr, ALPHA};
    pg8::gemm_phase(C.lds, C.tid, C.wave, pg8::Gemm{DM, DM, DM}, S, E);
}
__device__ __forceinline__ void phase_lnfold(unsigned char* lds_raw, int wave_s, size_t offB, size_t offO, size_t offST, size_t offCS) {
    const Ctx C = mk_ctx(lds_raw, wave_s); const ArgsP A = get_args(); unsigned char* ws = (unsigned char*)A->ws;
    pg8::PlainOrder S; S.init(WSP(bf16_t, WS_ZB), WSP(bf16_t, offB), DM, DM, NT, DM, C.G, C.bx);
    const int pm0 = pg8::ln_build_tables(WSP(f32x2, offST), S, C.tid, LNTAB);
    pg8::EpiLnFold E{WSP(bf16_t, offO), DM, LNTAB, pm0, WSP(float, offCS), WSP(float, offCS + 8192)};
    pg8::gemm_phase(C.lds, C.tid, C.wave, pg8::Gemm{DM, DM, DM}, S, E);
}
struct TwoUnits { pg8::Unit u0, u1; __device__ bool next(int i, pg8::Unit& o) const { if (i > 1) return false; o = i ? u1 : u0; return true; } };
__device__ __forceinline__ void phase_xattn(unsigned char* lds_raw, int wave_s) {
    { const Ctx C = mk_ctx(lds_raw, wave_s); const ArgsP A = get_args(); unsigned char* ws = (unsigned char*)A->ws;
      const bf16_t* Q2 = WSP(bf16_t, WS_Q2); const bf16_t* K2 = WSP(bf16_t, WS_K2); bf16_t* P = WSP(bf16_t, WS_XN);
      LAS float* tmax = (LAS float*)(C.lds + LDSCTL_OFF + 1024); LAS float* tsum = tmax + 1024;
      for (int L = C.bx; L < 256; L += C.G) { const int pm = L >> 2, h = L & 3;
          OneUnit S; S.u.pm = pm; S.u.pn = h; S.u.a = (const char*)(Q2 + (size_t)pm * 256 * DM + h * 512); S.u.b = (const char*)(K2 + (size_t)(pm >> 4) * 256 * DM + h * 512);
          pg8::EpiSoftmaxP E{P, 1024, 0.04419417382415922f, tmax, tsum}; int K = 512; asm volatile("" : "+s"(K));
          pg8::gemm_phase(C.lds, C.tid, C.wave, pg8::Gemm{DM, DM, K}, S, E); }
      VM_WAIT(); __syncthreads();
      if (C.tid == 0) { __builtin_amdgcn_fence(__ATOMIC_ACQUIRE, "agent"); VM_WAIT(); }
      __syncthreads(); }
    { const Ctx C = mk_ctx(lds_raw, wave_s); const ArgsP A = get_args(); unsigned char* ws = (unsigned char*)A->ws;
      const bf16_t* P = WSP(bf16_t, WS_XN); const bf16_t* V2T = WSP(bf16_t, WS_V2T);
      for (int L = C.bx; L < 256; L += C.G) { const int pm = L >> 2, h = L & 3;
          TwoUnits S; S.u0.pm = pm; S.u0.pn = 2 * h; S.u0.a = (const char*)(P + (size_t)pm * 256 * 1024 + h * 256); S.u0.b = (const char*)(V2T + (size_t)(2 * h) * 256 * 1024 + (pm >> 4) * 256);
          S.u1 = S.u0; S.u1.pn = 2 * h + 1; S.u1.b = (const char*)(V2T + (size_t)(2 * h + 1) * 256 * 1024 + (pm >> 4) * 256);
          pg8::EpiBf16 E{WSP(bf16_t, WS_O2), DM, 1.0f}; int K = 256; asm volatile("" : "+s"(K));
          pg8::gemm_phase(C.lds, C.tid, C.wave, pg8::Gemm{1024, 1024, K}, S, E); } }
}
__device__ __forceinline__ void phase8(unsigned char* lds_raw, int wave_s) {
    const Ctx C = mk_ctx(lds_raw, wave_s); const ArgsP A = get_args(); unsigned char* ws = (unsigned char*)A->ws;
    SGemmOrder S{WSP(bf16_t, WS_Q2), WSP(bf16_t, WS_K2), C.G, C.bx}; pg8::EpiF32 E{AOUT, 1024, 0.04419417382415922f};
    int K = 512; asm volatile("" : "+s"(K));
    pg8::gemm_phase(C.lds, C.tid, C.wave, pg8::Gemm{DM, DM, K}, S, E);
}
__device__ __forceinline__ void phase9(unsigned char* lds_raw, int wave_s) { const Ctx C = mk_ctx(lds_raw, wave_s); const ArgsP A = get_args(); unsigned char* ws = (unsigned char*)A->ws; pass_softmax(C, AOUT, WSP(bf16_t, WS_XN)); }
__device__ __forceinline__ void phase10(unsigned char* lds_raw, int wave_s) {
    const Ctx C = mk_ctx(lds_raw, wave_s); const ArgsP A = get_args(); unsigned char* ws = (unsigned char*)A->ws;
    PVGemmOrder S{WSP(bf16_t, WS_XN), WSP(bf16_t, WS_V2T), C.G, C.bx}; pg8::EpiBf16 E{WSP(bf16_t, WS_O2), DM, 1.0f};
    int K = 256; asm volatile("" : "+s"(K));
    pg8::gemm_phase(C.lds, C.tid, C.wave, pg8::Gemm{1024, 1024, K}, S, E);
}
__device__ __forceinline__ void phase_scores(unsigned char* lds_raw, int wave_s) {
    const Ctx C = mk_ctx(lds_raw, wave_s); const ArgsP A = get_args(); unsigned char* ws = (unsigned char*)A->ws;
    LAS f32x2* lntab = (LAS f32x2*)(C.lds + LDSCTL_OFF + 1024); LAS float* tmax = (LAS float*)(C.lds + LDSCTL_OFF + 1024 + 2048); LAS float* tsum = tmax + 1024;
    for (int L = C.bx; L < 256; L += C.G) { const int pm = L >> 2, h = L & 3, b = pm >> 4;
        pg8::ln_build_table(WSP(f32x2, WS_ST1), pm, C.tid, lntab); LDS_WAIT(); __syncthreads();
        OneUnit S; S.u.pm = pm; S.u.pn = h; S.u.a = (const char*)(WSP(bf16_t, WS_ZB) + (size_t)pm * 256 * DM); S.u.b = (const char*)(WSP(bf16_t, WS_MT) + (size_t)(b * 1024 + h * 256) * DM);
        pg8::EpiLnSoftmaxP E{pg8::EpiSoftmaxP{WSP(bf16_t, WS_XN), 1024, 0.04419417382415922f, tmax, tsum}, lntab, WSP(float, WS_CS2) + b * 1024, WSP(float, WS_CS2) + 4096 + b * 1024};
        pg8::gemm_phase(C.lds, C.tid, C.wave, pg8::Gemm{DM, DM, DM}, S, E); __syncthreads(); }
}
__device__ __forceinline__ void phase11(unsigned char* lds_raw, int wave_s) {
    const Ctx C = mk_ctx(lds_raw, wave_s); const ArgsP A = get_args(); unsigned char* ws = (unsigned char*)A->ws;
    pg8::BatchOrder S; S.init(WSP(bf16_t, WS_XN), WSP(bf16_t, WS_VWT), 1024, 1024, NT, DM, C.G, C.bx); S.bstride = (size_t)2048 * 1024 * 2;
    const int pm0 = pg8::ln_build_tables(WSP(f32x2, WS_ST1), S, C.tid, LNTAB);
    pg8::EpiResStats<1> E{nullptr, WSP(bf16_t, WS_ZB), WSP(f32x2, WS_ST2), LNTAB, pm0, AIN(I_LN1G), AIN(I_LN1B), ALPHA};
    int K = 1024; asm volatile("" : "+s"(K));
    pg8::gemm_phase(C.lds, C.tid, C.wave, pg8::Gemm{1024, 1024, K}, S, E);
}
__device__ __forceinline__ void phase14(unsigned char* lds_raw, int wave_s) {
    const Ctx C = mk_ctx(lds_raw, wave_s); const ArgsP A = get_args(); unsigned char* ws = (unsigned char*)A->ws;
    for (int un = C.gw; un < (NT / 32) * 8; un += C.NGW) peer::route_unit(C.lane, (un >> 3) * 32, un & 7, WSP(bf16_t, WS_PQ), WSP(bf16_t, WS_SK), WSP(int, WS_EXP), WSP(float, WS_PG), (LAS unsigned*)(C.lds + C.wave * 8192));
}
__device__ __forceinline__ void phase15(unsigned char* lds_raw, int wave_s, bool dummy = false) {
    const Ctx C = mk_ctx(lds_raw, wave_s); const ArgsP A = get_args(); unsigned char* ws = (unsigned char*)A->ws;
    for (int tok = C.gw; tok < NT; tok += C.NGW) peer::gather_token(C.lane, tok, WSP(f32x2, WS_ST2), AIN(I_LN2G), AIN(I_LN2B), WSP(bf16_t, WS_ZB), AOUT, WSP(unsigned char, WS_UB), WSP(unsigned char, WS_VB), WSP(float, WS_USC), WSP(float, WS_VSC), WSP(int, WS_EXP), WSP(float, WS_PG), AIN(I_LN3G), AIN(I_LN3B));
}

__device__ __forceinline__ void fwd_body(const int lo, const int hi, unsigned char* lds_raw) {
    const int wave_s = __builtin_amdgcn_readfirstlane((int)threadIdx.x >> 6);
    const bool multi = (hi - lo) > 1;
    volatile LAS unsigned* st = (volatile LAS unsigned*)((LAS unsigned char*)lds_raw + LDSCTL_OFF);
#define LEADER() (wave_s == 0 && lane_now() == 0u)

    XcdBarrier bar; bar.bar = nullptr; bar.x = 0; bar.st = st;
    if (multi) { if (LEADER()) { st[0] = 0u; st[1] = 0u; } __syncthreads(); bar = xcd_barrier_post((unsigned*)get_args()->ws + CW_BAR, st, LEADER()); }
#define IN(k) (lo <= (k) && (k) < hi)
#if MK_CG_SYNC
    cg::grid_group grid = cg::this_grid();
#define SEAM(k) do { if (multi && (k) + 1 < hi) { __syncthreads(); grid.sync(); } } while (0)
#else
#define SEAM(k) do { if (multi && (k) + 1 < hi) { xcd_barrier(bar, LEADER()); } } while (0)
#endif
    if (IN(0)) { phase0(lds_raw, wave_s); if (DUP(0)) phase0(lds_raw, wave_s); SEAM(0); }
    if (IN(1)) { phase1(lds_raw, wave_s); if (DUP(1)) phase1(lds_raw, wave_s); SEAM(1); }
    if (IN(3)) { phase3a(lds_raw, wave_s); if (DUP(16)) phase3a(lds_raw, wave_s); phase3b(lds_raw, wave_s); if (DUP(17)) phase3b(lds_raw, wave_s); SEAM(3); }
    if (IN(4)) { phase4(lds_raw, wave_s); if (DUP(4)) phase4(lds_raw, wave_s); SEAM(4); }
    if (IN(5)) { phase5(lds_raw, wave_s); if (DUP(5)) phase5(lds_raw, wave_s); SEAM(5); }
    if (IN(7)) { phase_scores(lds_raw, wave_s); if (DUP(7)) phase_scores(lds_raw, wave_s); SEAM(7); }
    if (IN(11)) { phase11(lds_raw, wave_s); SEAM(11); }
    if (IN(13)) { phase_lnfold(lds_raw, wave_s, WS_PWQ, WS_PQ, WS_ST2, WS_CS + 16384); SEAM(13); }
    if (IN(14)) { phase14(lds_raw, wave_s); if (DUP(14)) phase14(lds_raw, wave_s); SEAM(14); }
    if (IN(15)) { if (DUP(15)) phase15(lds_raw, wave_s, true); phase15(lds_raw, wave_s); }
#undef IN
#undef SEAM
}
#if MK_ONE_LAUNCH
__global__ void __launch_bounds__(NTHREADS, 2) fwd_kernel(Args args) {
    extern __shared__ __attribute__((aligned(16))) unsigned char lds_dyn[];
    fwd_body(args.ph_lo, args.ph_hi, lds_dyn);
}
#endif
#if !MK_ONE_LAUNCH
template <int PH> __global__ void __launch_bounds__(NTHREADS, 2) phase_kernel(Args args) {
    extern __shared__ __attribute__((aligned(16))) unsigned char lds_dyn[];
    fwd_body(PH, PH + 1, lds_dyn);
}

#endif
#if MK_ONE_LAUNCH
#define OCC_FN ((const void*)fwd_kernel)
#else
#define OCC_FN phase_fn(3)
static const void* phase_fn(int ph) {
    switch (ph) {
        case 0: return (const void*)phase_kernel<0>; case 1: return (const void*)phase_kernel<1>; case 2: return (const void*)phase_kernel<2>; case 3: return (const void*)phase_kernel<3>;
        case 4: return (const void*)phase_kernel<4>; case 5: return (const void*)phase_kernel<5>; case 6: return (const void*)phase_kernel<6>; case 7: return (const void*)phase_kernel<7>;
        case 8: return (const void*)phase_kernel<8>; case 9: return (const void*)phase_kernel<9>; case 10: return (const void*)phase_kernel<10>; case 11: return (const void*)phase_kernel<11>;
        case 12: return (const void*)phase_kernel<12>; case 13: return (const void*)phase_kernel<13>; case 14: return (const void*)phase_kernel<14>; default: return (const void*)phase_kernel<15>;
    }
}
#endif
extern "C" void kernel_launch(void* const* d_in, const int* in_sizes, int n_in, void* d_out, int out_size, void* d_ws, size_t ws_size, hipStream_t stream) {
    static int grid = 0;
    if (grid == 0) {
        if (n_in != 23 || in_sizes[0] != NT * DM || out_size != NT * DM || ws_size < WS_END) {
            fprintf(stderr, "kernel_launch: built for 23 inputs, x/out of %d floats, >= %zu bytes of workspace; got n_in %d, in0 %d, out %d, ws %zu\n", NT * DM, (size_t)WS_END, n_in, n_in > 0 ? in_sizes[0] : -1, out_size, ws_size);
            grid = -1; return; }
        int dev = 0, cus = 0, per_cu = 0;
        if (hipGetDevice(&dev) != hipSuccess || hipDeviceGetAttribute(&cus, hipDeviceAttributeMultiprocessorCount, dev) != hipSuccess) { grid = -1; return; }
#if MK_ONE_LAUNCH
        if (hipFuncSetAttribute((const void*)fwd_kernel, hipFuncAttributeMaxDynamicSharedMemorySize, LDS_BYTES) != hipSuccess) { fprintf(stderr, "kernel_launch: hipFuncSetAttribute failed\n"); grid = -1; return; }
#else
        for (int ph = 0; ph < NPH; ++ph) if (hipFuncSetAttribute(phase_fn(ph), hipFuncAttributeMaxDynamicSharedMemorySize, LDS_BYTES) != hipSuccess) { fprintf(stderr, "kernel_launch: hipFuncSetAttribute failed\n"); grid = -1; return; }
#endif
        if (hipOccupancyMaxActiveBlocksPerMultiprocessor(&per_cu, OCC_FN, NTHREADS, LDS_BYTES) != hipSuccess || per_cu < 1) {
            fprintf(stderr, "kernel_launch: occupancy query reports %d workgroups per CU\n", per_cu); (void)hipGetLastError(); }
        grid = cus;
        if (grid != 256) fprintf(stderr, "kernel_launch: %d CUs (tuned for 256)\n", grid);
    }
    if (grid < 0) return;
    (void)hipMemsetAsync((char*)d_ws + WS_CTL, 0, CTL_ZERO_BYTES, stream);
    Args a{};
    for (int i = 0; i < 23; ++i) a.in[i] = (GAS const float*)d_in[i];
    a.out = (GAS float*)d_out; a.ws = (GAS unsigned char*)d_ws;
#if MK_ONE_LAUNCH
    a.ph_lo = 0; a.ph_hi = NPH;
    void* kargs[] = {&a};
    hipError_t e = hipLaunchCooperativeKernel((const void*)fwd_kernel, dim3(grid), dim3(NTHREADS), kargs, LDS_BYTES, stream);
    if (e != hipSuccess) fprintf(stderr, "kernel_launch: cooperative launch failed: %s (grid %d)\n", hipGetErrorString(e), grid);
#else
    for (int ph = 0; ph < NPH; ++ph) {
        a.ph_lo = ph; a.ph_hi = ph + 1;
        void* kargs[] = {&a};
        (void)hipLaunchKernel(phase_fn(ph), dim3(grid), dim3(NTHREADS), kargs, LDS_BYTES, stream);
    }
    const hipError_t le = hipPeekAtLastError();
    if (le != hipSuccess) fprintf(stderr, "kernel_launch: launch failed: %s\n", hipGetErrorName(le));
#endif
}
```

Before: 1.963 ms.

## Stage PEER subkeys in LDS, prefetch row passes, use bf16 residual, nontemporal loads

PEER routing now copies each head's subkey matrices into padded LDS and assigns heads to blocks, so subkey reads come from LDS rather than global memory. The out-projection epilogue reads the residual from the bf16 converted input (new MODE 2) instead of the fp32 input, and the concat buffer moves to a new workspace region to allow this. Row-wise passes (key norm/rope, mLSTM post-norm) software-prefetch the next row, and several streaming loads and stores become nontemporal. PEER weight quantisation is moved earlier in phase 0. The bf16 residual loses precision compared with the fp32 one, and the LDS staging adds a block barrier per head.

```diff
diff --git a/kernel.hip b/kernel.hip
--- a/kernel.hip
+++ b/kernel.hip
@@ -47,7 +47,8 @@
 constexpr size_t WS_MT = 408 * MiB;
 constexpr size_t WS_VWT = 424 * MiB;
 constexpr size_t WS_CS2 = 1 * MiB + 262144;
-constexpr size_t WS_END = 448 * MiB;
+constexpr size_t WS_CC = 448 * MiB;
+constexpr size_t WS_END = 512 * MiB;
 constexpr int CW_BAR = 4096;
 
 constexpr int RING_BYTES = 131072;
@@ -325,14 +326,16 @@
             for (int bj = 0; bj < 2; ++bj)
 #pragma unroll
                 for (int n = 0; n < 2; ++n) { gg[bj][n] = *(const f32x4*)(gain + col0 + bj * HALF + 4 * n); bb[bj][n] = *(const f32x4*)(bias + col0 + bj * HALF + 4 * n); } }
-        u32x4 zin[3][2]; f32x4 xin[3][2][2];
+        constexpr int NS = (MODE == 2) ? 8 : 3;
+        u32x4 zin[NS][2]; f32x4 xin[MODE == 0 ? NS : 1][2][2];
 #define ERS_LOAD(IT, SLOT) do { const int ai_ = (IT) >> 2, m_ = (IT) & 3; const size_t off_ = (size_t)(row0 + ai_ * HALF + m_ * 16) * DM + col0; \
-            _Pragma("unroll") for (int bj = 0; bj < 2; ++bj) { if (MODE == 1) zin[SLOT][bj] = *(const u32x4*)(zb + off_ + bj * HALF); \
+            _Pragma("unroll") for (int bj = 0; bj < 2; ++bj) { if (MODE == 1) zin[SLOT][bj] = *(const u32x4*)(zb + off_ + bj * HALF); else if (MODE == 2) zin[SLOT][bj] = *(const u32x4*)((const bf16_t*)base + off_ + bj * HALF); \
                 else { xin[SLOT][bj][0] = *(const f32x4*)(base + off_ + bj * HALF); xin[SLOT][bj][1] = *(const f32x4*)(base + off_ + bj * HALF + 4); } } } while (0)
-        ERS_LOAD(0, 0); ERS_LOAD(1, 1);
-#pragma unroll
-        for (int it = 0; it < 8; ++it) { const int ai = it >> 2, m = it & 3, sl = it % 3;
-            if (it + 2 < 8) ERS_LOAD(it + 2, (it + 2) % 3);
+#pragma unroll
+        for (int i0_ = 0; i0_ < NS - 1; ++i0_) ERS_LOAD(i0_, i0_);
+#pragma unroll
+        for (int it = 0; it < 8; ++it) { const int ai = it >> 2, m = it & 3, sl = it % NS;
+            if (it + NS - 1 < 8) ERS_LOAD(it + NS - 1, (it + NS - 1) % NS);
             const int row = row0 + ai * HALF + m * 16; const size_t off = (size_t)row * DM + col0;
             f32x2 st = {0.f, 1.f}; if (MODE == 1) st = tab[(u.pm == pm0 ? 0 : 256) + ai * HALF + wr * 64 + m * 16 + fr];
             float s = 0.f, q = 0.f;
@@ -341,6 +344,9 @@
                 if (MODE == 1) { const u32x4 zo = zin[sl][bj];
                     const f32x4 z0 = {bflo(zo[0]), bfhi(zo[0]), bflo(zo[1]), bfhi(zo[1])}, z1 = {bflo(zo[2]), bfhi(zo[2]), bflo(zo[3]), bfhi(zo[3])};
                     o[0] = ((z0 - st[0]) * st[1] * gg[bj][0] + bb[bj][0]) * alpha + acc[ai][bj][m][0]; o[1] = ((z1 - st[0]) * st[1] * gg[bj][1] + bb[bj][1]) * alpha + acc[ai][bj][m][1];
+                } else if (MODE == 2) { const u32x4 zo = zin[sl][bj];
+                    const f32x4 z0 = {bflo(zo[0]), bfhi(zo[0]), bflo(zo[1]), bfhi(zo[1])}, z1 = {bflo(zo[2]), bfhi(zo[2]), bflo(zo[3]), bfhi(zo[3])};
+                    o[0] = z0 * alpha + acc[ai][bj][m][0]; o[1] = z1 * alpha + acc[ai][bj][m][1];
                 } else {
                     o[0] = xin[sl][bj][0] * alpha + acc[ai][bj][m][0]; o[1] = xin[sl][bj][1] * alpha + acc[ai][bj][m][1]; }
 #pragma unroll
@@ -462,7 +468,7 @@
     const int nn = n0 + (lane & 31);
     float pcs = 0.f, pbw = 0.f; float wv[32];
 #pragma unroll
-    for (int i = 0; i < 32; ++i) { const int kk = 2 * i + (lane >> 5); wv[i] = (nn < N) ? W[(size_t)(k0 + kk) * N + nn] : 0.f; }
+    for (int i = 0; i < 32; ++i) { const int kk = 2 * i + (lane >> 5); wv[i] = (nn < N) ? __builtin_nontemporal_load(W + (size_t)(k0 + kk) * N + nn) : 0.f; }
 #pragma unroll
     for (int i = 0; i < 32; ++i) { const int kk = 2 * i + (lane >> 5); float w = wv[i];
         if (gvec) { pbw += w * bvec[k0 + kk]; w *= gvec[k0 + kk]; pcs += w; }
@@ -489,7 +495,7 @@
     for (; i + 3 * NGT < n8; i += 4 * NGT) {
         f32x4 a[4], b[4];
 #pragma unroll
-        for (int u = 0; u < 4; ++u) { a[u] = *(const f32x4*)(src + (i + u * NGT) * 8); b[u] = *(const f32x4*)(src + (i + u * NGT) * 8 + 4); }
+        for (int u = 0; u < 4; ++u) { a[u] = __builtin_nontemporal_load((const f32x4*)(src + (i + u * NGT) * 8)); b[u] = __builtin_nontemporal_load((const f32x4*)(src + (i + u * NGT) * 8 + 4)); }
 #pragma unroll
         for (int u = 0; u < 4; ++u) { u32x4 o; o.x = pk2(a[u][0], a[u][1]); o.y = pk2(a[u][2], a[u][3]); o.z = pk2(b[u][0], b[u][1]); o.w = pk2(b[u][2], b[u][3]); *(u32x4*)(dst + (i + u * NGT) * 8) = o; }
     }
@@ -512,14 +518,18 @@
     const int d1 = isc * 64 + p, d2 = d1 + 32;
     const float invf = exp2f(-(float)p * (13.287712379549449f / 32.0f));
     const float gk1 = kn[d1], gk2 = kn[d2];
-    for (int row = C.gw; row < NT; row += C.NGW) {
+    bf16_t r1[2], r2[2];
+#define KNR_LOAD(row_) do { const bf16_t* hn_ = H + (size_t)(row_) * HP + C_AK; r1[0] = hn_[d1]; r2[0] = hn_[d2]; r1[1] = hn_[128 + d1]; r2[1] = hn_[128 + d2]; } while (0)
+    int row = C.gw; if (row < NT) KNR_LOAD(row);
+    for (; row < NT; row += C.NGW) {
         const int t = row & (SEQ - 1); const float pos = (float)(isc ? (t & 63) : (t >> 6));
         const float ang = pos * invf; const float rev = ang * 0.15915494309189535f; const float fr = rev - floorf(rev);
         const float sn = __builtin_amdgcn_sinf(fr), cs = __builtin_amdgcn_cosf(fr);
         bf16_t* hr = H + (size_t)row * HP + C_AK;
         float z1[2], z2[2], ss[2];
 #pragma unroll
-        for (int hd = 0; hd < 2; ++hd) { z1[hd] = bf2f(hr[hd * 128 + d1]); z2[hd] = bf2f(hr[hd * 128 + d2]); ss[hd] = z1[hd] * z1[hd] + z2[hd] * z2[hd]; }
+        for (int hd = 0; hd < 2; ++hd) { z1[hd] = bf2f(r1[hd]); z2[hd] = bf2f(r2[hd]); ss[hd] = z1[hd] * z1[hd] + z2[hd] * z2[hd]; }
+        if (row + C.NGW < NT) KNR_LOAD(row + C.NGW);
 #pragma unroll
         for (int o = 1; o < 64; o <<= 1) { ss[0] += __shfl_xor(ss[0], o); ss[1] += __shfl_xor(ss[1], o); }
 #pragma unroll
@@ -527,17 +537,21 @@
             const float a = z1[hd] * rstd * gk1, b = z2[hd] * rstd * gk2;
             hr[hd * 128 + d1] = (bf16_t)f2bf(a * cs - b * sn); hr[hd * 128 + d2] = (bf16_t)f2bf(a * sn + b * cs); }
     }
+#undef KNR_LOAD
 }
 
 __device__ __forceinline__ void pass_mlpost(const Ctx& C, const bf16_t* __restrict__ HF, const bf16_t* __restrict__ HBk, const bf16_t* __restrict__ H, const float* __restrict__ mlnorm, bf16_t* __restrict__ CC) {
-    for (int row = C.gw; row < NT; row += C.NGW) {
+    u32x2 ra[4], rb[4], rm[4];
+#define MLP_LOAD(row_) do { _Pragma("unroll") for (int hh = 0; hh < 4; ++hh) { const int col = hh * 256 + C.lane * 4; \
+        ra[hh] = __builtin_nontemporal_load((const u32x2*)(HF + (size_t)(row_) * 1024 + col)); rb[hh] = __builtin_nontemporal_load((const u32x2*)(HBk + (size_t)(row_) * 1024 + col)); rm[hh] = __builtin_nontemporal_load((const u32x2*)(H + (size_t)(row_) * HP + C_MO + col)); } } while (0)
+    int row = C.gw; if (row < NT) MLP_LOAD(row);
+    for (; row < NT; row += C.NGW) {
         f32x4 v[4]; u32x2 mo[4]; float ss[4];
 #pragma unroll
-        for (int hh = 0; hh < 4; ++hh) { const int col = hh * 256 + C.lane * 4;
-            { const u32x2 a = *(const u32x2*)(HF + (size_t)row * 1024 + col), b = *(const u32x2*)(HBk + (size_t)row * 1024 + col);
-              v[hh] = (f32x4){bflo(a.x) + bflo(b.x), bfhi(a.x) + bfhi(b.x), bflo(a.y) + bflo(b.y), bfhi(a.y) + bfhi(b.y)}; }
-            mo[hh] = *(const u32x2*)(H + (size_t)row * HP + C_MO + col);
+        for (int hh = 0; hh < 4; ++hh) { const u32x2 a = ra[hh], b = rb[hh];
+            v[hh] = (f32x4){bflo(a.x) + bflo(b.x), bfhi(a.x) + bfhi(b.x), bflo(a.y) + bflo(b.y), bfhi(a.y) + bfhi(b.y)}; mo[hh] = rm[hh];
             ss[hh] = v[hh][0] * v[hh][0] + v[hh][1] * v[hh][1] + v[hh][2] * v[hh][2] + v[hh][3] * v[hh][3]; }
+        if (row + C.NGW < NT) MLP_LOAD(row + C.NGW);
 #pragma unroll
         for (int o = 1; o < 64; o <<= 1) {
 #pragma unroll
@@ -552,6 +566,7 @@
             u32x2 o; o.x = pk2(o0, o1); o.y = pk2(o2, o3);
             *(u32x2*)(CC + (size_t)row * DM + 1024 + col) = o; }
     }
+#undef MLP_LOAD
 }
 
 __device__ __forceinline__ void pass_softmax(const Ctx& C, const float* __restrict__ SC, bf16_t* __restrict__ P) {
@@ -923,16 +938,19 @@
 __device__ __forceinline__ float ord2f(unsigned o) { const unsigned u = (o & 0x80000000u) ? (o ^ 0x80000000u) : ~o; return __builtin_bit_cast(float, u); }
 __device__ __forceinline__ unsigned pair_max(unsigned v) { auto rr = __builtin_amdgcn_permlane32_swap(v, v, false, false); return rr[0] > rr[1] ? rr[0] : rr[1]; }
 
-template <int C_> __device__ __forceinline__ void route_half(int r32, int hi, int tok0, int h, const bf16_t* __restrict__ PQ, const bf16_t* __restrict__ SK, unsigned (&kt)[16]) {
-    const bf16_t* skb = SK + (size_t)((h * 2 + C_) * 128) * 128;
+constexpr int SKP = 136;
+template <int C_> __device__ __forceinline__ void route_half(int r32, int hi, int tok0, int h, const bf16_t* __restrict__ PQ, const LAS bf16_t* skl, unsigned (&kt)[16]) {
+    const LAS bf16_t* skb = skl + C_ * 128 * SKP;
     f32x16 acc[4] = {};
     const bf16_t* qrow = PQ + (size_t)(tok0 + r32) * DM + (h * 2 + C_) * 128 + 8 * hi;
+    bf16x8 bq[8];
+#pragma unroll
+    for (int t = 0; t < 8; ++t) bq[t] = *(const bf16x8*)(qrow + 16 * t);
 #pragma unroll
     for (int t = 0; t < 8; ++t) {
-        const bf16x8 b = *(const bf16x8*)(qrow + 16 * t);
-#pragma unroll
-        for (int kq = 0; kq < 4; ++kq) { const bf16x8 a = *(const bf16x8*)(skb + (size_t)(32 * kq + r32) * 128 + 16 * t + 8 * hi);
-            acc[kq] = __builtin_amdgcn_mfma_f32_32x32x16_bf16(a, b, acc[kq], 0, 0, 0); }
+#pragma unroll
+        for (int kq = 0; kq < 4; ++kq) { const bf16x8 a = *(const LAS bf16x8*)(skb + (32 * kq + r32) * SKP + 16 * t + 8 * hi);
+            acc[kq] = __builtin_amdgcn_mfma_f32_32x32x16_bf16(a, bq[t], acc[kq], 0, 0, 0); }
     }
     unsigned key[64];
 #pragma unroll
@@ -952,7 +970,7 @@
         kt[i] = t0[i] > pu ? t0[i] : pu; }
     MERGE16(kt);
 }
-__device__ __forceinline__ void route_unit(int lane, int tok0, int h, const bf16_t* __restrict__ PQ, const bf16_t* __restrict__ SK, int* __restrict__ experts, float* __restrict__ pgates, LAS unsigned* rt) {
+__device__ __forceinline__ void route_unit(int lane, int tok0, int h, const bf16_t* __restrict__ PQ, const LAS bf16_t* SK, int* __restrict__ experts, float* __restrict__ pgates, LAS unsigned* rt) {
     const int r32 = lane & 31, hi = lane >> 5;
     unsigned kt0[16], kt1[16];
     route_half<0>(r32, hi, tok0, h, PQ, SK, kt0); SBAR();
@@ -1041,7 +1059,7 @@
 __device__ __forceinline__ void quant_rows2_fp4(int lane, const float* __restrict__ s0, const float* __restrict__ s1, unsigned char* __restrict__ d0, unsigned char* __restrict__ d1, float* __restrict__ sc0, float* __restrict__ sc1) {
     f32x4 v[2][8]; float am[2] = {0.f, 0.f};
 #pragma unroll
-    for (int j = 0; j < 8; ++j) { v[0][j] = *(const f32x4*)(s0 + 256 * j + 4 * lane); v[1][j] = *(const f32x4*)(s1 + 256 * j + 4 * lane); }
+    for (int j = 0; j < 8; ++j) { v[0][j] = __builtin_nontemporal_load((const f32x4*)(s0 + 256 * j + 4 * lane)); v[1][j] = __builtin_nontemporal_load((const f32x4*)(s1 + 256 * j + 4 * lane)); }
 #pragma unroll
     for (int r = 0; r < 2; ++r)
 #pragma unroll
@@ -1099,7 +1117,7 @@
     f32x2 xr[16];
     { const f32x2 pp = lane < 32 ? ST[(size_t)tok * 32 + lane] : (f32x2){0.f, 0.f}; const f32x2 pv = {wave_sum(pp[0]), wave_sum(pp[1])}; const float mean = pv[0] * (1.f / DM); const float rstd = 1.f / sqrtf(fmaxf(pv[1] * (1.f / DM) - mean * mean, 0.f) + LN_EPS);
 #pragma unroll
-      for (int j = 0; j < 8; ++j) { const int c0 = 256 * j + 4 * lane; const u32x2 zw = *(const u32x2*)(ZB + (size_t)tok * DM + c0); const f32x4 gg = *(const f32x4*)(g2 + c0), bb = *(const f32x4*)(b2 + c0);
+      for (int j = 0; j < 8; ++j) { const int c0 = 256 * j + 4 * lane; const u32x2 zw = __builtin_nontemporal_load((const u32x2*)(ZB + (size_t)tok * DM + c0)); const f32x4 gg = *(const f32x4*)(g2 + c0), bb = *(const f32x4*)(b2 + c0);
         xr[2 * j] = (f32x2){(bflo(zw[0]) - mean) * rstd * gg[0] + bb[0], (bfhi(zw[0]) - mean) * rstd * gg[1] + bb[1]};
         xr[2 * j + 1] = (f32x2){(bflo(zw[1]) - mean) * rstd * gg[2] + bb[2], (bfhi(zw[1]) - mean) * rstd * gg[3] + bb[3]}; } }
     const int ev0 = experts[(size_t)tok * 128 + lane], ev1 = experts[(size_t)tok * 128 + 64 + lane];
@@ -1177,7 +1195,7 @@
         const f32x4 ga = *(const f32x4*)(g3 + c0), ba = *(const f32x4*)(b3 + c0); f32x4 oa;
 #pragma unroll
         for (int e = 0; e < 4; ++e) oa[e] = acc[4 * j + e] * rstd * ga[e] + ba[e];
-        *(f32x4*)(orow + c0) = oa; }
+        __builtin_nontemporal_store(oa, (f32x4*)(orow + c0)); }
 }
 #undef DEC32
 #undef LOADROW
@@ -1233,6 +1251,13 @@
     const Ctx C = mk_ctx(lds_raw, wave_s); const ArgsP A = get_args(); unsigned char* ws = (unsigned char*)A->ws;
     LAS float* scr = (LAS float*)(C.lds + C.wave * 16384);
     constexpr int I_W = 32 * 152, I_S = 32 * 64;
+#if PEER_FP4
+    for (int e = C.gw; e < NEXP; e += C.NGW)
+        peer::quant_rows2_fp4(C.lane, AIN(I_PU) + (size_t)e * DM, AIN(I_PV) + (size_t)e * DM, WSP(unsigned char, WS_UB) + (size_t)e * peer::ROWB, WSP(unsigned char, WS_VB) + (size_t)e * peer::ROWB, WSP(float, WS_USC) + e, WSP(float, WS_VSC) + e);
+#else
+    for (int r = C.gw; r < 2 * NEXP; r += C.NGW) { const int isv = r >= NEXP, e = isv ? r - NEXP : r;
+        PEER_QUANT(C.lane, AIN(isv ? I_PV : I_PU) + (size_t)e * DM, WSP(unsigned char, isv ? WS_VB : WS_UB) + (size_t)e * peer::ROWB, WSP(float, isv ? WS_VSC : WS_USC) + e); }
+#endif
     for (int it = C.gw; it < I_W + 6 * I_S; it += C.NGW) {
         int r = it;
         if (r < I_W) { p0_transpose_item(AIN(I_WIN), DM, IN_TOTAL, WSP(bf16_t, WS_WIN), scr, r, 152, C.lane); continue; } r -= I_W;
@@ -1246,13 +1271,6 @@
     p0_convert(C, AIN(I_X), WSP(bf16_t, WS_XN), (long)NT * DM / 8);
     p0_convert(C, AIN(I_MEM), WSP(bf16_t, WS_MEMB), (long)NMEM * DM / 8);
     p0_convert(C, AIN(I_PSK), WSP(bf16_t, WS_SK), 8L * 2 * 128 * 128 / 8);
-#if PEER_FP4
-    for (int e = C.gw; e < NEXP; e += C.NGW)
-        peer::quant_rows2_fp4(C.lane, AIN(I_PU) + (size_t)e * DM, AIN(I_PV) + (size_t)e * DM, WSP(unsigned char, WS_UB) + (size_t)e * peer::ROWB, WSP(unsigned char, WS_VB) + (size_t)e * peer::ROWB, WSP(float, WS_USC) + e, WSP(float, WS_VSC) + e);
-#else
-    for (int r = C.gw; r < 2 * NEXP; r += C.NGW) { const int isv = r >= NEXP, e = isv ? r - NEXP : r;
-        PEER_QUANT(C.lane, AIN(isv ? I_PV : I_PU) + (size_t)e * DM, WSP(unsigned char, isv ? WS_VB : WS_UB) + (size_t)e * peer::ROWB, WSP(float, isv ? WS_VSC : WS_USC) + e); }
-#endif
 }
 __device__ __forceinline__ void phase1(unsigned char* lds_raw, int wave_s) {
     const Ctx C = mk_ctx(lds_raw, wave_s); const ArgsP A = get_args(); unsigned char* ws = (unsigned char*)A->ws;
@@ -1276,7 +1294,7 @@
     const Ctx C = mk_ctx(lds_raw, wave_s); const ArgsP A = get_args(); unsigned char* ws = (unsigned char*)A->ws;
     if (C.tid == 0) { unsigned sp = 0u; while (xb_ld(WSP(unsigned, WS_CTL) + CW_KRDY) < (unsigned)C.G) { __builtin_amdgcn_s_sleep(2); if (++sp > (1u << 22)) break; } __builtin_amdgcn_fence(__ATOMIC_ACQUIRE, "agent"); VM_WAIT(); }
     __syncthreads();
-    bf16_t* Hb = WSP(bf16_t, WS_H); bf16_t* XN = WSP(bf16_t, WS_XN);
+    bf16_t* Hb = WSP(bf16_t, WS_H); bf16_t* XN = WSP(bf16_t, WS_CC);
     for (int k = C.vcu; k < 512; k += C.G) {
         const int g8 = (k & 255) >> 5, idx = (k & 31) + 32 * (k >> 8);
         const int b = g8 >> 1, kvh = g8 & 1, qh = kvh * 4 + (idx >> 4), qb = idx & 15;
@@ -1289,7 +1307,7 @@
 }
 struct OneUnit { pg8::Unit u; __device__ bool next(int i, pg8::Unit& o) const { if (i) return false; o = u; return true; } };
 __device__ __forceinline__ void phase4(unsigned char* lds_raw, int wave_s) { const Ctx C = mk_ctx(lds_raw, wave_s); const ArgsP A = get_args(); unsigned char* ws = (unsigned char*)A->ws;
-    pass_mlpost(C, (const bf16_t*)AOUT, (const bf16_t*)AOUT + (size_t)NT * 1024, WSP(bf16_t, WS_H), AIN(I_MLN), WSP(bf16_t, WS_XN));
+    pass_mlpost(C, (const bf16_t*)AOUT, (const bf16_t*)AOUT + (size_t)NT * 1024, WSP(bf16_t, WS_H), AIN(I_MLN), WSP(bf16_t, WS_CC));
     for (int i = C.vcu * NTHREADS + C.tid; i < 4 * 2048; i += C.G * NTHREADS) { const float* pp = WSP(float, WS_CSP) + (size_t)(i >> 11) * 65536 + (i & 2047); float s = 0.f;
         for (int kb = 0; kb < 32; ++kb) s += pp[kb * 2048];
         WSP(float, WS_CS)[i] = s; }
@@ -1311,8 +1329,8 @@
         float s2 = (k0 * ba[0] + k1 * ba[1]) + (k2 * ba[2] + k3 * ba[3]) + (k4 * bb[0] + k5 * bb[1]) + (k6 * bb[2] + k7 * bb[3]);
         s1 = wave_sum(s1); s2 = wave_sum(s2);
         if (C.lane == 0) { WSP(float, WS_CS2)[o] = s1; WSP(float, WS_CS2)[4096 + o] = s2; } }
-    pg8::PlainOrder S; S.init(WSP(bf16_t, WS_XN), WSP(bf16_t, WS_WOUT), DM, DM, NT, DM, C.G, C.bx);
-    pg8::EpiResStats<0> E{AIN(I_X), WSP(bf16_t, WS_ZB), WSP(f32x2, WS_ST1), nullptr, 0, nullptr, nullptr, ALPHA};
+    pg8::PlainOrder S; S.init(WSP(bf16_t, WS_CC), WSP(bf16_t, WS_WOUT), DM, DM, NT, DM, C.G, C.bx);
+    pg8::EpiResStats<2> E{(const float*)WSP(bf16_t, WS_XN), WSP(bf16_t, WS_ZB), WSP(f32x2, WS_ST1), nullptr, 0, nullptr, nullptr, ALPHA};
     pg8::gemm_phase(C.lds, C.tid, C.wave, pg8::Gemm{DM, DM, DM}, S, E);
 }
 __device__ __forceinline__ void phase_lnfold(unsigned char* lds_raw, int wave_s, size_t offB, size_t offO, size_t offST, size_t offCS) {
@@ -1374,7 +1392,16 @@
 }
 __device__ __forceinline__ void phase14(unsigned char* lds_raw, int wave_s) {
     const Ctx C = mk_ctx(lds_raw, wave_s); const ArgsP A = get_args(); unsigned char* ws = (unsigned char*)A->ws;
-    for (int un = C.gw; un < (NT / 32) * 8; un += C.NGW) peer::route_unit(C.lane, (un >> 3) * 32, un & 7, WSP(bf16_t, WS_PQ), WSP(bf16_t, WS_SK), WSP(int, WS_EXP), WSP(float, WS_PG), (LAS unsigned*)(C.lds + C.wave * 8192));
+    const bool p8 = (C.G % 8) == 0; const int nh = p8 ? 1 : 8, ngrp = p8 ? C.G / 8 : C.G, g = p8 ? C.bx / 8 : C.bx;
+    LAS bf16_t* skl = (LAS bf16_t*)(C.lds + 65536);
+    for (int hq = 0; hq < nh; ++hq) { const int h = p8 ? (C.bx & 7) : hq;
+        __syncthreads();
+#pragma unroll
+        for (int r = 0; r < 8; ++r) { const int q = r * NTHREADS + C.tid, c = q >> 11, key = (q >> 4) & 127, ch = q & 15;
+            *(LAS u32x4*)(skl + (c * 128 + key) * peer::SKP + ch * 8) = *(const u32x4*)(WSP(bf16_t, WS_SK) + ((size_t)((h * 2 + c) * 128 + key)) * 128 + ch * 8); }
+        LDS_WAIT(); __syncthreads();
+        for (int tb = g + ngrp * C.wave; tb < NT / 32; tb += ngrp * NWAVES)
+            peer::route_unit(C.lane, tb * 32, h, WSP(bf16_t, WS_PQ), skl, WSP(int, WS_EXP), WSP(float, WS_PG), (LAS unsigned*)(C.lds + C.wave * 8192)); }
 }
 __device__ __forceinline__ void phase15(unsigned char* lds_raw, int wave_s, bool dummy = false) {
     const Ctx C = mk_ctx(lds_raw, wave_s); const ArgsP A = get_args(); unsigned char* ws = (unsigned char*)A->ws;
```

New measurement: 1.864 ms. 1.05x faster.
